# Optimization experiments

Hardware: AMD Instinct MI355X
Metric: run time of the kernel (lower is better)

Reference implementation:

```python
"""Hybrid decoder residual block (one trunk layer).

Attention sub-layer: pre-RMSNorm, ONE combined input projection whose columns are
partitioned among (a) a native-sparse-attention mixer (8 query heads, 2 KV groups;
compressed / selected / sliding-window branches with their own K/V), (b) an RWKV-7
time-mixing mixer (8 heads of size 64) and (c) two per-channel merge gates. Each mixer
is projected to D_MODEL, the two are merged by sigmoid gates (Griffin-style), then one
output projection and the residual add.
Channel sub-layer: pre-RMSNorm, gated MLP with a causal depthwise conv (width 3) between
the up-projection and the SiLU gate, residual add.

Inputs: x (BATCH, SEQ, D_MODEL) float32; per-layer parameters carry a leading DEPTH axis;
rel_bias (REL_BUCKETS, NSA_HEADS) is one T5 bias table shared by all layers.
Output: (BATCH, SEQ, D_MODEL).
"""
import math
import jax
import jax.numpy as jnp
from jax import lax
import numpy as np

D_MODEL = 1024
BATCH = 8
SEQ = 4096
DEPTH = 1

HEAD_DIM = 64
NSA_HEADS = 8
NSA_KV_GROUPS = 2
NSA_GROUP = NSA_HEADS // NSA_KV_GROUPS
NSA_WIDTH = NSA_HEADS * HEAD_DIM
NSA_KV_WIDTH = NSA_KV_GROUPS * HEAD_DIM
CMP_BLOCK = 32
CMP_STRIDE = 16
CMP_SPAN = CMP_BLOCK // CMP_STRIDE
CMP_HIDDEN = 256
SLC_BLOCK = 64
SLC_RATIO = SLC_BLOCK // CMP_STRIDE
SLC_TOPK = 16
OVERLAP_W = (1, 2, 2, 2, 1)
WINDOW = 512
WIN_QBLOCK = 128
REL_BUCKETS = 32
REL_MAX_DIST = 128
RWKV_HEADS = 8
RWKV_WIDTH = RWKV_HEADS * HEAD_DIM
LORA_W = 64
LORA_A = 64
LORA_G = 128
GN_EPS = 64e-5
D_FF = 2816
CONV_WIDTH = 3
RMS_EPS = 1e-6
NEG_INF = -1e30
FORCE = 1e9

RWKV_SIZES = (RWKV_WIDTH, RWKV_WIDTH, RWKV_WIDTH, LORA_W, LORA_A, LORA_G)
RWKV_IN_WIDTH = sum(RWKV_SIZES)
RWKV_SPLITS = tuple(np.cumsum(RWKV_SIZES)[:-1].tolist())
IN_SIZES = (NSA_WIDTH, NSA_KV_WIDTH, NSA_KV_WIDTH, NSA_KV_WIDTH, NSA_KV_WIDTH, NSA_KV_WIDTH, NSA_KV_WIDTH,
            NSA_HEADS * 3, RWKV_IN_WIDTH, D_MODEL, D_MODEL)
IN_WIDTH = sum(IN_SIZES)
IN_SPLITS = tuple(np.cumsum(IN_SIZES)[:-1].tolist())


def rmsnorm(x, g):
    xf = x.astype(jnp.float32)
    y = xf * lax.rsqrt(jnp.mean(xf * xf, axis=-1, keepdims=True) + RMS_EPS)
    return (y * g.astype(jnp.float32)).astype(x.dtype)


def t5_bucket(dist):
    '''Causal T5 bucket of distance t - s: 16 exact buckets, 16 log-spaced up to REL_MAX_DIST.'''
    n = jnp.maximum(dist, 0)
    max_exact = REL_BUCKETS // 2
    ratio = jnp.log(jnp.maximum(n, 1).astype(jnp.float32) / max_exact) / math.log(REL_MAX_DIST / max_exact)
    large = jnp.minimum(max_exact + (ratio * (REL_BUCKETS - max_exact)).astype(jnp.int32), REL_BUCKETS - 1)
    return jnp.where(n < max_exact, n, large)


def masked_softmax(s, mask, axis):
    s = jnp.where(mask, s.astype(jnp.float32), NEG_INF)
    e = jnp.exp(s - jnp.max(s, axis=axis, keepdims=True)) * mask
    return e / jnp.maximum(jnp.sum(e, axis=axis, keepdims=True), 1e-30)


def compress_blocks(kv, pe, w1, w2):
    '''NSA compression phi: blocks of CMP_BLOCK tokens with stride CMP_STRIDE, plus intra-block
    position embedding, flattened and mapped by a 2-layer MLP. kv (B,S,G,dh) -> (B,n_cmp,G,dh).'''
    b, s, g, dh = kv.shape
    chunks = kv.reshape(b, s // CMP_STRIDE, CMP_STRIDE, g, dh)
    n_cmp = s // CMP_STRIDE - CMP_SPAN + 1
    blocks = jnp.concatenate([chunks[:, i:i + n_cmp] for i in range(CMP_SPAN)], axis=2)
    blocks = blocks + pe[None, None, :, None, :]
    flat = blocks.transpose(0, 1, 3, 2, 4).reshape(b, n_cmp, g, CMP_BLOCK * dh)
    return jax.nn.gelu(flat @ w1) @ w2


def nsa_mixer(q, k_c, v_c, k_s, v_s, k_w, v_w, gate, rel_bias, q_norm_g, k_norm_g,
              cmp_pe_k, cmp_w1_k, cmp_w2_k, cmp_pe_v, cmp_w1_v, cmp_w2_v):
    b, s, _ = q.shape
    G, R, dh = NSA_KV_GROUPS, NSA_GROUP, HEAD_DIM
    q = rmsnorm(q.reshape(b, s, G, R, dh), q_norm_g) * (dh ** -0.5)
    k_c, v_c, k_s, v_s, k_w, v_w = [t.reshape(b, s, G, dh) for t in (k_c, v_c, k_s, v_s, k_w, v_w)]
    t_pos = jnp.arange(s)
    bias_tab = rel_bias.reshape(REL_BUCKETS, G, R)

    kc = rmsnorm(compress_blocks(k_c, cmp_pe_k, cmp_w1_k, cmp_w2_k), k_norm_g)
    vc = compress_blocks(v_c, cmp_pe_v, cmp_w1_v, cmp_w2_v)
    n_cmp = kc.shape[1]
    blk_end = jnp.arange(n_cmp) * CMP_STRIDE + CMP_BLOCK - 1
    dist_c = t_pos[:, None] - blk_end[None, :]
    bias_c = bias_tab[t5_bucket(dist_c)].transpose(2, 3, 0, 1)
    s_c = jnp.einsum('bsgrd,bcgd->bgrsc', q, kc).astype(jnp.float32) + bias_c
    p_c = masked_softmax(s_c, dist_c >= 0, axis=-1)
    o_cmp = jnp.einsum('bgrsc,bcgd->bsgrd', p_c, vc)

    n_slc = s // SLC_BLOCK
    imp_c = jnp.sum(p_c, axis=2)
    imp_pad = jnp.pad(imp_c, ((0, 0), (0, 0), (0, 0), (CMP_SPAN - 1, CMP_SPAN)))
    imp = OVERLAP_W[0] * imp_pad[..., 0:SLC_RATIO * n_slc:SLC_RATIO]
    for o in range(1, SLC_RATIO + CMP_SPAN - 1):
        imp = imp + OVERLAP_W[o] * imp_pad[..., o:o + SLC_RATIO * n_slc:SLC_RATIO]
    blk = jnp.arange(n_slc)[None, :]
    cur = (t_pos // SLC_BLOCK)[:, None]
    forced = (blk == 0) | (blk == cur) | (blk == cur - 1)
    score = jnp.where(forced, FORCE, jnp.where(blk <= cur, imp, -FORCE))
    n_sel = min(SLC_TOPK, n_slc)
    _, idx = lax.top_k(score, n_sel)
    sel_valid = idx <= cur

    nq = s // SLC_BLOCK
    k_blocks = rmsnorm(k_s, k_norm_g).reshape(b, n_slc, SLC_BLOCK, G, dh).transpose(0, 3, 1, 2, 4)
    v_blocks = v_s.reshape(b, n_slc, SLC_BLOCK, G, dh).transpose(0, 3, 1, 2, 4)
    gather = jax.vmap(jax.vmap(lambda blocks, ix: blocks[ix]))
    gi = jnp.arange(G).reshape(1, G, 1, 1, 1, 1)
    ri = jnp.arange(R).reshape(1, 1, R, 1, 1, 1)

    def slc_block(args):
        q_b, idx_b, val_b, t_b = args
        k_sel = gather(k_blocks, idx_b)
        v_sel = gather(v_blocks, idx_b)
        kpos = idx_b[..., None] * SLC_BLOCK + jnp.arange(SLC_BLOCK)
        dist = t_b[:, None, None] - kpos
        mask = (val_b[..., None] & (dist >= 0))[:, :, None]
        bias = bias_tab[t5_bucket(dist)[:, :, None], gi, ri]
        sc = jnp.einsum('bcgrd,bgcnld->bgrcnl', q_b, k_sel).astype(jnp.float32) + bias
        p = masked_softmax(sc, mask, axis=(-2, -1))
        return jnp.einsum('bgrcnl,bgcnld->bcgrd', p, v_sel)

    q_ch = jnp.moveaxis(q.reshape(b, nq, SLC_BLOCK, G, R, dh), 1, 0)
    idx_ch = jnp.moveaxis(idx.reshape(b, G, nq, SLC_BLOCK, n_sel), 2, 0)
    val_ch = jnp.moveaxis(sel_valid.reshape(b, G, nq, SLC_BLOCK, n_sel), 2, 0)
    t_ch = t_pos.reshape(nq, SLC_BLOCK)
    o_slc = jnp.moveaxis(lax.map(slc_block, (q_ch, idx_ch, val_ch, t_ch)), 0, 1).reshape(b, s, G, R, dh)

    nw = s // WIN_QBLOCK
    k_pad = jnp.pad(rmsnorm(k_w, k_norm_g), ((0, 0), (WINDOW, 0), (0, 0), (0, 0)))
    v_pad = jnp.pad(v_w, ((0, 0), (WINDOW, 0), (0, 0), (0, 0)))

    def win_block(args):
        q_b, i = args
        start = i * WIN_QBLOCK
        kw = lax.dynamic_slice_in_dim(k_pad, start, WIN_QBLOCK + WINDOW, axis=1)
        vw = lax.dynamic_slice_in_dim(v_pad, start, WIN_QBLOCK + WINDOW, axis=1)
        t_b = start + jnp.arange(WIN_QBLOCK)
        s_b = start - WINDOW + jnp.arange(WIN_QBLOCK + WINDOW)
        dist = t_b[:, None] - s_b[None, :]
        mask = (dist >= 0) & (dist < WINDOW) & (s_b[None, :] >= 0)
        bias = bias_tab[t5_bucket(dist)].transpose(2, 3, 0, 1)
        sc = jnp.einsum('bqgrd,bkgd->bgrqk', q_b, kw).astype(jnp.float32) + bias
        p = masked_softmax(sc, mask, axis=-1)
        return jnp.einsum('bgrqk,bkgd->bqgrd', p, vw)

    q_wch = jnp.moveaxis(q.reshape(b, nw, WIN_QBLOCK, G, R, dh), 1, 0)
    o_win = jnp.moveaxis(lax.map(win_block, (q_wch, jnp.arange(nw))), 0, 1).reshape(b, s, G, R, dh)

    gt = jax.nn.sigmoid(gate.reshape(b, s, G, R, 3).astype(jnp.float32))
    o = gt[..., 0:1] * o_cmp + gt[..., 1:2] * o_slc + gt[..., 2:3] * o_win
    return o.reshape(b, s, NSA_WIDTH)


def rwkv7_mixer(p_in, mu, w0, w2, a0, a2, g2, k_k, k_a, r_k, ln_g, ln_b):
    '''RWKV-7 time mixing on its block of projected columns p_in (B,S,RWKV_IN_WIDTH).'''
    b, s, _ = p_in.shape
    H, N = RWKV_HEADS, HEAD_DIM
    shifted = jnp.pad(p_in, ((0, 0), (1, 0), (0, 0)))[:, :-1]
    xl = p_in + (shifted - p_in) * mu
    r, k, v, xw, xa, xg = jnp.split(xl, RWKV_SPLITS, axis=-1)
    w = -jax.nn.softplus(-(w0 + jnp.tanh(xw) @ w2)) - 0.5
    decay = jnp.exp(-jnp.exp(w.astype(jnp.float32)))
    a = jax.nn.sigmoid(a0 + xa @ a2)
    g = jax.nn.sigmoid(xg) @ g2
    heads = lambda t: t.reshape(b, s, H, N).astype(jnp.float32)
    r, k, v, a, decay = heads(r), heads(k), heads(v), heads(a), heads(decay)
    kk = k * k_k.reshape(H, N).astype(jnp.float32)
    kk = kk / jnp.maximum(jnp.sqrt(jnp.sum(kk * kk, axis=-1, keepdims=True)), 1e-12)
    k = k * (1.0 + (a - 1.0) * k_a.reshape(H, N).astype(jnp.float32))
    xs = tuple(jnp.moveaxis(t, 1, 0) for t in (r, decay, k, v, -kk, kk * a))

    def step(state, inp):
        r_t, w_t, k_t, v_t, a_t, b_t = inp
        sa = jnp.einsum('bhij,bhj->bhi', state, a_t)
        state = state * w_t[:, :, None, :] + sa[..., None] * b_t[:, :, None, :] + v_t[..., None] * k_t[:, :, None, :]
        return state, jnp.einsum('bhij,bhj->bhi', state, r_t)

    state0 = jnp.zeros((b, H, N, N), jnp.float32)
    _, y = lax.scan(step, state0, xs)
    y = jnp.moveaxis(y, 0, 1)
    mean = jnp.mean(y, axis=-1, keepdims=True)
    var = jnp.mean(jnp.square(y - mean), axis=-1, keepdims=True)
    y = (y - mean) * lax.rsqrt(var + GN_EPS) * ln_g.reshape(H, N) + ln_b.reshape(H, N)
    y = y + jnp.sum(r * k * r_k, axis=-1, keepdims=True) * v
    return y.reshape(b, s, RWKV_WIDTH) * g


def conv_ffn(h, w_up, conv_w, conv_b, w_down):
    u = h @ w_up
    s = u.shape[1]
    up = jnp.pad(u, ((0, 0), (CONV_WIDTH - 1, 0), (0, 0)))
    c = conv_b + conv_w[0] * up[:, 0:s]
    for j in range(1, CONV_WIDTH):
        c = c + conv_w[j] * up[:, j:j + s]
    val, gate = jnp.split(c, 2, axis=-1)
    return (jax.nn.silu(gate) * val) @ w_down


def setup_inputs(seed: int = 0) -> dict:
    key = jax.random.key(seed)
    ks = iter(jax.random.split(key, 40))
    L, D = DEPTH, D_MODEL

    def nrm(shape, scale):
        return scale * jax.random.normal(next(ks), shape, jnp.float32)

    def unif(shape, lo, hi):
        return jax.random.uniform(next(ks), shape, jnp.float32, lo, hi)

    return {
        'x': nrm((BATCH, SEQ, D), 1.0),
        'attn_norm_g': 1.0 + nrm((L, D), 0.1),
        'w_in': nrm((L, D, IN_WIDTH), D ** -0.5),
        'rel_bias': nrm((REL_BUCKETS, NSA_HEADS), 0.5),
        'q_norm_g': 1.0 + nrm((L, HEAD_DIM), 0.1),
        'k_norm_g': 1.0 + nrm((L, HEAD_DIM), 0.1),
        'cmp_pe_k': nrm((L, CMP_BLOCK, HEAD_DIM), 0.1),
        'cmp_w1_k': nrm((L, CMP_BLOCK * HEAD_DIM, CMP_HIDDEN), (CMP_BLOCK * HEAD_DIM) ** -0.5),
        'cmp_w2_k': nrm((L, CMP_HIDDEN, HEAD_DIM), CMP_HIDDEN ** -0.5),
        'cmp_pe_v': nrm((L, CMP_BLOCK, HEAD_DIM), 0.1),
        'cmp_w1_v': nrm((L, CMP_BLOCK * HEAD_DIM, CMP_HIDDEN), (CMP_BLOCK * HEAD_DIM) ** -0.5),
        'cmp_w2_v': nrm((L, CMP_HIDDEN, HEAD_DIM), CMP_HIDDEN ** -0.5),
        'rwkv_mu': unif((L, RWKV_IN_WIDTH), 0.0, 1.0),
        'rwkv_w0': unif((L, RWKV_WIDTH), -6.0, -1.0),
        'rwkv_w2': nrm((L, LORA_W, RWKV_WIDTH), 0.5 * LORA_W ** -0.5),
        'rwkv_a0': nrm((L, RWKV_WIDTH), 0.1),
        'rwkv_a2': nrm((L, LORA_A, RWKV_WIDTH), 0.5 * LORA_A ** -0.5),
        'rwkv_g2': nrm((L, LORA_G, RWKV_WIDTH), LORA_G ** -0.5),
        'rwkv_k_k': 0.85 + nrm((L, RWKV_WIDTH), 0.05),
        'rwkv_k_a': 1.0 + nrm((L, RWKV_WIDTH), 0.05),
        'rwkv_r_k': nrm((L, RWKV_HEADS, HEAD_DIM), 0.1),
        'rwkv_ln_g': 1.0 + nrm((L, RWKV_WIDTH), 0.1),
        'rwkv_ln_b': nrm((L, RWKV_WIDTH), 0.01),
        'w_proj_a': nrm((L, NSA_WIDTH, D), NSA_WIDTH ** -0.5),
        'w_proj_b': nrm((L, RWKV_WIDTH, D), RWKV_WIDTH ** -0.5),
        'w_out': nrm((L, D, D), D ** -0.5),
        'ffn_norm_g': 1.0 + nrm((L, D), 0.1),
        'w_up': nrm((L, D, 2 * D_FF), D ** -0.5),
        'conv_w': nrm((L, CONV_WIDTH, 2 * D_FF), CONV_WIDTH ** -0.5),
        'conv_b': nrm((L, 2 * D_FF), 0.01),
        'w_down': nrm((L, D_FF, D), D_FF ** -0.5),
    }


def reference(x, attn_norm_g, w_in, rel_bias, q_norm_g, k_norm_g, cmp_pe_k, cmp_w1_k, cmp_w2_k,
              cmp_pe_v, cmp_w1_v, cmp_w2_v, rwkv_mu, rwkv_w0, rwkv_w2, rwkv_a0, rwkv_a2, rwkv_g2,
              rwkv_k_k, rwkv_k_a, rwkv_r_k, rwkv_ln_g, rwkv_ln_b, w_proj_a, w_proj_b, w_out,
              ffn_norm_g, w_up, conv_w, conv_b, w_down):
    for l in range(DEPTH):
        h = rmsnorm(x, attn_norm_g[l])
        proj = h @ w_in[l]
        q, k_c, v_c, k_s, v_s, k_w, v_w, nsa_gate, rwkv_in, gate_a, gate_b = jnp.split(proj, IN_SPLITS, axis=-1)
        o_a = nsa_mixer(q, k_c, v_c, k_s, v_s, k_w, v_w, nsa_gate, rel_bias, q_norm_g[l], k_norm_g[l],
                        cmp_pe_k[l], cmp_w1_k[l], cmp_w2_k[l], cmp_pe_v[l], cmp_w1_v[l], cmp_w2_v[l])
        o_b = rwkv7_mixer(rwkv_in, rwkv_mu[l], rwkv_w0[l], rwkv_w2[l], rwkv_a0[l], rwkv_a2[l], rwkv_g2[l],
                          rwkv_k_k[l], rwkv_k_a[l], rwkv_r_k[l], rwkv_ln_g[l], rwkv_ln_b[l])
        merged = jax.nn.sigmoid(gate_a) * (o_a @ w_proj_a[l]) + jax.nn.sigmoid(gate_b) * (o_b @ w_proj_b[l])
        x = x + (merged @ w_out[l]).astype(x.dtype)
        h2 = rmsnorm(x, ffn_norm_g[l])
        x = x + conv_ffn(h2, w_up[l], conv_w[l], conv_b[l], w_down[l]).astype(x.dtype)
    return x
```

## Files before the change

### kernel.hip

```cpp
#include <hip/hip_runtime.h>
#include <cstdio>
#include <cstdint>

#define LAS __attribute__((address_space(3)))
#define GAS __attribute__((address_space(1)))
typedef unsigned short bf16_t;
typedef short bf16x8 __attribute__((ext_vector_type(8)));
typedef short s16x4 __attribute__((ext_vector_type(4)));
typedef float f32x2 __attribute__((ext_vector_type(2)));
typedef float f32x4 __attribute__((ext_vector_type(4)));
typedef float f32x16 __attribute__((ext_vector_type(16)));
typedef unsigned u32x2 __attribute__((ext_vector_type(2)));
typedef unsigned u32x4 __attribute__((ext_vector_type(4)));

constexpr int NB = 8, SEQ = 4096, DM = 1024, NT = NB * SEQ;
constexpr int NPROJ = 5120;
constexpr int QW = 512, KVW = 768, RWW = 1792, GTW = 24;
constexpr int DFF = 2816, DFF2 = 5632;
constexpr int NCMP = 255, CMPROWS = 4096;
constexpr float RMS_EPS = 1e-6f, GN_EPS = 64e-5f;
constexpr float LOG2E = 1.4426950408889634f;

constexpr size_t MiB = 1u << 20;
constexpr size_t WS_CTL = 0;
constexpr size_t WS_WIN = 1 * MiB;
constexpr size_t WS_WPA = 12 * MiB;
constexpr size_t WS_WPB = 13 * MiB;
constexpr size_t WS_WOUT = 14 * MiB;
constexpr size_t WS_WUP = 16 * MiB;
constexpr size_t WS_WDN = 27 * MiB;
constexpr size_t WS_WC1K = 33 * MiB;
constexpr size_t WS_WC1V = 34 * MiB;
constexpr size_t WS_MISC = 35 * MiB;
constexpr size_t WS_KC = WS_MISC, WS_VC = WS_MISC + 1 * MiB, WS_SEL = WS_MISC + 2 * MiB;
constexpr size_t WS_PS = WS_MISC;
constexpr size_t WS_WC2T = 38 * MiB + 262144;
constexpr size_t WS_KCB = 38 * MiB + 524288, WS_VCB = 39 * MiB;
constexpr size_t WS_H = 40 * MiB;
constexpr size_t WS_FK = 136 * MiB, WS_FV = 152 * MiB, WS_HK = 168 * MiB, WS_HV = 170 * MiB;
constexpr size_t WS_Q = 104 * MiB;
constexpr size_t WS_KV = 136 * MiB;
constexpr size_t WS_RW = 184 * MiB;
constexpr size_t WS_ACT = WS_Q;
constexpr size_t WS_MRG = WS_RW + 48 * MiB;
constexpr size_t WS_GA = 296 * MiB;
constexpr size_t WS_GB = 360 * MiB;
constexpr size_t WS_U4 = WS_GA;
constexpr size_t WS_GT = 424 * MiB;
constexpr size_t WS_KSN = 428 * MiB;
constexpr size_t WS_KWN = 436 * MiB;
constexpr size_t WS_OA = 444 * MiB;
constexpr size_t WS_OB = 476 * MiB;
constexpr size_t WS_VSN = WS_OB, WS_VWN = WS_OB + 8 * MiB;
constexpr size_t WS_OCMP = WS_OB;
constexpr size_t WS_END = 508 * MiB;

constexpr int LDS_BYTES = 147456 + 256;

__device__ __forceinline__ float bf2f(bf16_t v) { return __uint_as_float((unsigned)v << 16); }
__device__ __forceinline__ unsigned f2bf(float f) { unsigned u = __float_as_uint(f); return (u + 0x7fffu + ((u >> 16) & 1u)) >> 16; }
__device__ __forceinline__ unsigned pk2(float lo, float hi) { return f2bf(lo) | (f2bf(hi) << 16); }
__device__ __forceinline__ float bflo(unsigned w) { return __uint_as_float(w << 16); }
__device__ __forceinline__ float bfhi(unsigned w) { return __uint_as_float(w & 0xffff0000u); }
__device__ __forceinline__ float wave_sum(float v) {
#pragma unroll
    for (int o = 1; o < 64; o <<= 1) v += __shfl_xor(v, o);
    return v;
}
__device__ __forceinline__ float wave_max(float v) {
#pragma unroll
    for (int o = 1; o < 64; o <<= 1) v = fmaxf(v, __shfl_xor(v, o));
    return v;
}
__device__ __forceinline__ float sigmoidf_(float x) { return __builtin_amdgcn_rcpf(1.0f + __builtin_amdgcn_exp2f(-1.4426950408889634f * x)); }
__device__ __forceinline__ float gelu_tanh(float x) { const float z = 0.7978845608028654f * (x + 0.044715f * x * x * x); const float e = __builtin_amdgcn_exp2f(2.8853900817779268f * z); return x * (1.0f - __builtin_amdgcn_rcpf(e + 1.0f)); }
__device__ __forceinline__ int t5_bucket(int n) {
    if (n < 16) return n < 0 ? 0 : n;
    return 16 + (n >= 19) + (n >= 21) + (n >= 24) + (n >= 27) + (n >= 31) + (n >= 35) + (n >= 40) + (n >= 46) + (n >= 52) + (n >= 59) + (n >= 67) + (n >= 77) + (n >= 87) + (n >= 99) + (n >= 113);
}
namespace pg8 {
#define PG8_LAS __attribute__((address_space(3)))
typedef unsigned short bf16_t;
typedef short bf16x8 __attribute__((ext_vector_type(8)));
typedef float f32x4 __attribute__((ext_vector_type(4)));
typedef unsigned u32x4 __attribute__((ext_vector_type(4)));
constexpr int BM = 256, BK = 64, HALF = 128, HTB = HALF * BK * 2  , STAGE_BYTES = 8 * HTB, NXCD = 8, WGM = 8;

__host__ __device__ __forceinline__ int lds_byte(int r, int c) { const int st = (r >> 4) * 2 + (c >> 5), rr = r & 15, cc = c & 31, ob = rr * 64 + cc * 2; return st * 1024 + (ob ^ (((ob >> 9) & 1) << 5)); }
__host__ __device__ __forceinline__ void stage_rc(int b, int& R, int& C) { const int st = b / 1024, sb = b % 1024, swz = sb ^ (((sb >> 9) & 1) << 5); R = (st >> 1) * 16 + swz / 64; C = (st & 1) * 32 + (swz % 64) / 2; }
__host__ __device__ __forceinline__ int perm32(int rho) { const int n = rho >> 4, i = rho & 15; return 8 * (i >> 2) + 4 * n + (i & 3); }

struct Unit { int pm, pn; };
struct Gemm { const bf16_t* A; const bf16_t* Bt; int M, N, K; int ld; int ablk; };

struct StaticOrder {
    int nM, nN, nwg, G, c;
    __host__ __device__ __forceinline__ void init(int M, int N, int G_, int c_) { nM = M / BM; nN = N / BM; nwg = nM * nN; G = G_; c = c_; }
    __host__ __device__ __forceinline__ bool next(int i, Unit& u) const {
        const long L = (long)i * G + c; if (L >= nwg) return false;
        int wgid = (int)L; { const int q = nwg / NXCD, r = nwg % NXCD, xcd = wgid % NXCD, off = wgid / NXCD; wgid = (xcd < r ? xcd * (q + 1) : r * (q + 1) + (xcd - r) * q) + off; }
        const int nig = WGM * nN, gid = wgid / nig, fm = gid * WGM, gsz = (nM - fm) < WGM ? (nM - fm) : WGM;
        u.pm = fm + ((wgid % nig) % gsz); u.pn = (wgid % nig) / gsz; return true;
    }
    __device__ __forceinline__ void a_ready(const Unit&) const {}
    __device__ __forceinline__ void done(const Unit&) const {}
};

struct NormOrder : StaticOrder {
    const float* PS; PG8_LAS float* tab; mutable int last, tag0, tag1;
    __device__ __forceinline__ void a_ready(const Unit& u) const {
        if ((last ? tag1 : tag0) == u.pm) return;
        last ^= 1; if (last) tag1 = u.pm; else tag0 = u.pm;
        const int tid = threadIdx.x;
        if (tid < 256) { const float* pp = PS + (size_t)(u.pm * BM + tid) * 16; const f32x4 a0 = *(const f32x4*)pp, a1 = *(const f32x4*)(pp + 4), a2 = *(const f32x4*)(pp + 8), a3 = *(const f32x4*)(pp + 12);
            tab[last * 256 + tid] = rsqrtf((((a0[0] + a0[1]) + (a0[2] + a0[3])) + ((a1[0] + a1[1]) + (a1[2] + a1[3])) + ((a2[0] + a2[1]) + (a2[2] + a2[3])) + ((a3[0] + a3[1]) + (a3[2] + a3[3]))) * (1.f / 1024.f) + 1e-6f); }
        if (tid == 0) ((PG8_LAS int*)(tab + 512))[last] = u.pm;
    }
};

__device__ __forceinline__ unsigned cvt_pk_bf16(float lo, float hi) { typedef float f2_ __attribute__((ext_vector_type(2))); typedef __bf16 b2_ __attribute__((ext_vector_type(2))); const f2_ v = {lo, hi}; const b2_ b = __builtin_convertvector(v, b2_); return __builtin_bit_cast(unsigned, b); }
typedef float f32x2 __attribute__((ext_vector_type(2)));
__device__ __forceinline__ float sigm(float x) { return __builtin_amdgcn_rcpf(1.0f + __builtin_amdgcn_exp2f(-1.4426950408889634f * x)); }
__device__ __forceinline__ f32x4 sigm4(f32x4 v) { return (f32x4){sigm(v[0]), sigm(v[1]), sigm(v[2]), sigm(v[3])}; }
__device__ __forceinline__ u32x4 pack8(f32x4 v0, f32x4 v1) { u32x4 w; w.x = cvt_pk_bf16(v0[0], v0[1]); w.y = cvt_pk_bf16(v0[2], v0[3]); w.z = cvt_pk_bf16(v1[0], v1[1]); w.w = cvt_pk_bf16(v1[2], v1[3]); return w; }
__device__ __forceinline__ float blo(unsigned w) { return __uint_as_float(w << 16); }
__device__ __forceinline__ float bhi(unsigned w) { return __uint_as_float(w & 0xffff0000u); }

struct EpiProj {
    static constexpr bool PERM = true, AFTER_DRAIN = false;
    unsigned char* ws; const float *qg, *kg; const PG8_LAS float* pel;
    __device__ __forceinline__ void operator()(const f32x4 (&acc)[2][2][4][2], const Unit& u, int wr, int wc, int fr, int fq) const {
        const int pn = u.pn; const int row0 = u.pm * BM + wr * 128 + fr;
        bf16_t* const Q = (bf16_t*)(ws + WS_Q); bf16_t* const FK = (bf16_t*)(ws + WS_FK); bf16_t* const FV = (bf16_t*)(ws + WS_FV); bf16_t* const KSN = (bf16_t*)(ws + WS_KSN); bf16_t* const KWN = (bf16_t*)(ws + WS_KWN);
        bf16_t* const VSN = (bf16_t*)(ws + WS_VSN); bf16_t* const VWN = (bf16_t*)(ws + WS_VWN); bf16_t* const RW = (bf16_t*)(ws + WS_RW); bf16_t* const GA = (bf16_t*)(ws + WS_GA); bf16_t* const GB = (bf16_t*)(ws + WS_GB); float* const GT = (float*)(ws + WS_GT);
        if (pn < 5) {
            const int d0 = 8 * fq;
            if (pn < 2 || (pn >= 3 && wc < 2)) {
                const float* gp = pn < 2 ? qg : kg; const float sc = pn < 2 ? 0.125f * 1.4426950408889634f : 1.0f;
                f32x4 gv[2][2];
#pragma unroll
                for (int bj = 0; bj < 2; ++bj)
#pragma unroll
                    for (int n = 0; n < 2; ++n) gv[bj][n] = *(const f32x4*)(gp + 32 * bj + d0 + 4 * n) * sc;
                bf16_t* base = pn < 2 ? Q + (4 * pn + wc) * 64 : (pn == 3 ? KSN : KWN) + wc * 64; const int ldc = pn < 2 ? 512 : 128;
#pragma unroll
                for (int ai = 0; ai < 2; ++ai)
#pragma unroll
                    for (int m = 0; m < 4; ++m) {
                        float ss = 0.f;
#pragma unroll
                        for (int bj = 0; bj < 2; ++bj)
#pragma unroll
                            for (int n = 0; n < 2; ++n) { const f32x4 v = acc[ai][bj][m][n]; ss += (v[0] * v[0] + v[1] * v[1]) + (v[2] * v[2] + v[3] * v[3]); }
                        ss += __shfl_xor(ss, 16); ss += __shfl_xor(ss, 32);
                        const float rs = rsqrtf(ss * (1.f / 64.f) + 1e-6f);
                        bf16_t* rowp = base + (size_t)(row0 + ai * 64 + m * 16) * ldc + d0;
#pragma unroll
                        for (int bj = 0; bj < 2; ++bj) *(u32x4*)(rowp + 32 * bj) = pack8(acc[ai][bj][m][0] * rs * gv[bj][0], acc[ai][bj][m][1] * rs * gv[bj][1]);
                    }
            } else if (pn >= 3) {
                bf16_t* base = (pn == 3 ? VSN : VWN) + (wc - 2) * 64;
#pragma unroll
                for (int ai = 0; ai < 2; ++ai)
#pragma unroll
                    for (int m = 0; m < 4; ++m) { bf16_t* rowp = base + (size_t)(row0 + ai * 64 + m * 16) * 128 + d0;
#pragma unroll
                        for (int bj = 0; bj < 2; ++bj) *(u32x4*)(rowp + 32 * bj) = pack8(acc[ai][bj][m][0], acc[ai][bj][m][1]); }
            } else {
                bf16_t* F = wc < 2 ? FK : FV; const PG8_LAS float* pe = pel + (wc < 2 ? 0 : 2048); const int g = wc & 1;
#pragma unroll
                for (int ai = 0; ai < 2; ++ai)
#pragma unroll
                    for (int m = 0; m < 4; ++m) { const int row = row0 + ai * 64 + m * 16; const int b = row >> 12, t = row & 4095, cb = t >> 4, l0 = t & 15;
#pragma unroll
                        for (int w = 0; w < 2; ++w) { const int cc = cb - w, l = l0 + 16 * w;
                            if (cc >= 0 && cc < 255) { bf16_t* rowp = F + ((size_t)((b * 255 + cc) * 2 + g)) * 2048 + l * 64 + d0; const PG8_LAS float* pp = pe + l * 64 + d0;
#pragma unroll
                                for (int bj = 0; bj < 2; ++bj) *(u32x4*)(rowp + 32 * bj) = pack8(acc[ai][bj][m][0] + *(const PG8_LAS f32x4*)(pp + 32 * bj), acc[ai][bj][m][1] + *(const PG8_LAS f32x4*)(pp + 32 * bj + 4)); } } }
            }
        } else if (pn < 20) {
            bf16_t* base; int ldc, colt; bool sg = false;
            if (pn < 12) { base = RW; ldc = 1792; colt = (pn - 5) * 256; }
            else if (pn < 16) { base = GA; ldc = 1024; colt = (pn - 12) * 256; sg = true; }
            else { base = GB; ldc = 1024; colt = (pn - 16) * 256; sg = true; }
            const int col0 = colt + wc * 32 + 8 * fq;
#pragma unroll
            for (int ai = 0; ai < 2; ++ai)
#pragma unroll
                for (int m = 0; m < 4; ++m) { bf16_t* rowp = base + (size_t)(row0 + ai * 64 + m * 16) * ldc + col0;
#pragma unroll
                    for (int bj = 0; bj < 2; ++bj) { f32x4 v0 = acc[ai][bj][m][0], v1 = acc[ai][bj][m][1];
                        if (sg) { v0 = sigm4(v0); v1 = sigm4(v1); }
                        *(u32x4*)(rowp + bj * HALF) = pack8(v0, v1); } }
        } else {
            if (wc == 0 && fq < 3) {
#pragma unroll
                for (int ai = 0; ai < 2; ++ai)
#pragma unroll
                    for (int m = 0; m < 4; ++m) { float* rowp = GT + (size_t)(row0 + ai * 64 + m * 16) * 24 + 8 * fq;
#pragma unroll
                        for (int n = 0; n < 2; ++n) *(f32x4*)(rowp + 4 * n) = sigm4(acc[ai][0][m][n]); }
            }
        }
    }
};
template <int ACT> struct EpiBf16 {
    static constexpr bool PERM = true, AFTER_DRAIN = false;
    bf16_t* O; int ldc;
    __device__ __forceinline__ void operator()(const f32x4 (&acc)[2][2][4][2], const Unit& u, int wr, int wc, int fr, int fq) const {
        const int row0 = u.pm * BM + wr * 128 + fr, col0 = u.pn * BM + wc * 32 + 8 * fq;
#pragma unroll
        for (int ai = 0; ai < 2; ++ai)
#pragma unroll
            for (int m = 0; m < 4; ++m) { bf16_t* rowp = O + (size_t)(row0 + ai * 64 + m * 16) * ldc + col0;
#pragma unroll
                for (int bj = 0; bj < 2; ++bj) { f32x4 v0 = acc[ai][bj][m][0], v1 = acc[ai][bj][m][1];
                    if (ACT == 1) { v0 = (f32x4){gelu_tanh(v0[0]), gelu_tanh(v0[1]), gelu_tanh(v0[2]), gelu_tanh(v0[3])}; v1 = (f32x4){gelu_tanh(v1[0]), gelu_tanh(v1[1]), gelu_tanh(v1[2]), gelu_tanh(v1[3])}; }
                    *(u32x4*)(rowp + bj * HALF) = pack8(v0, v1); } }
    }
};
struct EpiPartial {
    static constexpr bool PERM = true, AFTER_DRAIN = false;
    unsigned char* wsb; int isv;
    __device__ __forceinline__ void operator()(const f32x4 (&acc)[2][2][4][2], const Unit& u, int, int, int, int) const {
        const int tile = isv * 16 + u.pm; float* part = (float*)(wsb + 172 * MiB) + (size_t)tile * 65536; unsigned* flag = (unsigned*)(wsb + 49152) + 64 * tile;
        f32x4* p = (f32x4*)part + threadIdx.x;
#pragma unroll
        for (int ai = 0; ai < 2; ++ai)
#pragma unroll
            for (int bj = 0; bj < 2; ++bj)
#pragma unroll
                for (int m = 0; m < 4; ++m)
#pragma unroll
                    for (int n = 0; n < 2; ++n) p[(size_t)(((ai * 2 + bj) * 4 + m) * 2 + n) * 512] = acc[ai][bj][m][n];
        asm volatile("s_waitcnt vmcnt(0)" ::: "memory");
        __syncthreads();
        if (threadIdx.x == 0) { __builtin_amdgcn_fence(__ATOMIC_RELEASE, "agent"); asm volatile("s_waitcnt vmcnt(0)" ::: "memory");
            __hip_atomic_store(flag, 1u, __ATOMIC_RELAXED, __HIP_MEMORY_SCOPE_AGENT); }
    }
};
struct EpiCompress {
    static constexpr bool PERM = true, AFTER_DRAIN = true;
    const bf16_t* W2T;
    bf16_t* OUT;
    const float* kg;
    unsigned char* wsb;
    __device__ __forceinline__ void fused(f32x4 (&acc)[2][2][4][2], const Unit& u, int wr, int wc, int fr, int fq, PG8_LAS unsigned char* lds, int wid, int lane) const {
        constexpr int HP = 528;
        {
            const int tile = (kg ? 0 : 16) + u.pm; const float* part = (const float*)(wsb + 172 * MiB) + (size_t)tile * 65536; unsigned* flag = (unsigned*)(wsb + 49152) + 64 * tile;
            if (threadIdx.x == 0) { while (__hip_atomic_load(flag, __ATOMIC_RELAXED, __HIP_MEMORY_SCOPE_AGENT) == 0u) __builtin_amdgcn_s_sleep(1);
                __builtin_amdgcn_fence(__ATOMIC_ACQUIRE, "agent"); asm volatile("s_waitcnt vmcnt(0)" ::: "memory"); }
            __syncthreads();
            const f32x4* p = (const f32x4*)part + threadIdx.x;
#pragma unroll
            for (int ai = 0; ai < 2; ++ai)
#pragma unroll
                for (int bj = 0; bj < 2; ++bj) {
                    f32x4 t[4][2];
#pragma unroll
                    for (int m = 0; m < 4; ++m)
#pragma unroll
                        for (int n = 0; n < 2; ++n) t[m][n] = p[(size_t)(((ai * 2 + bj) * 4 + m) * 2 + n) * 512];
#pragma unroll
                    for (int m = 0; m < 4; ++m)
#pragma unroll
                        for (int n = 0; n < 2; ++n) acc[ai][bj][m][n] = acc[ai][bj][m][n] + t[m][n];
                    asm volatile("" ::: "memory"); }
        }
#pragma unroll
        for (int ai = 0; ai < 2; ++ai)
#pragma unroll
            for (int m = 0; m < 4; ++m) { const int r = wr * 128 + ai * 64 + m * 16 + fr;
#pragma unroll
                for (int bj = 0; bj < 2; ++bj) { const f32x4 v0 = acc[ai][bj][m][0], v1 = acc[ai][bj][m][1];
                    *(PG8_LAS u32x4*)(lds + r * HP + (bj * 128 + wc * 32 + 8 * fq) * 2) = pack8((f32x4){gelu_tanh(v0[0]), gelu_tanh(v0[1]), gelu_tanh(v0[2]), gelu_tanh(v0[3])}, (f32x4){gelu_tanh(v1[0]), gelu_tanh(v1[1]), gelu_tanh(v1[2]), gelu_tanh(v1[3])}); } }
        asm volatile("s_waitcnt lgkmcnt(0)" ::: "memory"); __builtin_amdgcn_s_barrier(); asm volatile("" ::: "memory");
        typedef float f32x16_ __attribute__((ext_vector_type(16)));
        const int r32 = lane & 31, hi = lane >> 5;
        f32x16_ o0 = (f32x16_){0.f, 0.f, 0.f, 0.f, 0.f, 0.f, 0.f, 0.f, 0.f, 0.f, 0.f, 0.f, 0.f, 0.f, 0.f, 0.f}, o1 = o0;
        const PG8_LAS unsigned char* hb = lds + (32 * wid + r32) * HP + 16 * hi;
        const bf16_t* wa = W2T + (size_t)r32 * 256 + 8 * hi;
#pragma unroll 4
        for (int ks = 0; ks < 16; ++ks) { const bf16x8 hf = *(const PG8_LAS bf16x8*)(hb + 32 * ks);
            o0 = __builtin_amdgcn_mfma_f32_32x32x16_bf16(*(const bf16x8*)(wa + 16 * ks), hf, o0, 0, 0, 0);
            o1 = __builtin_amdgcn_mfma_f32_32x32x16_bf16(*(const bf16x8*)(wa + 32 * 256 + 16 * ks), hf, o1, 0, 0, 0); }
        float rs = 1.0f;
        if (kg) { float ss = 0.f;
#pragma unroll
            for (int r = 0; r < 16; ++r) ss += o0[r] * o0[r] + o1[r] * o1[r];
            ss += __shfl_xor(ss, 32); rs = rsqrtf(ss * (1.f / 64.f) + 1e-6f); }
        const int R = u.pm * BM + 32 * wid + r32;
        if (R < 4080) { const int g = R & 1, bc = R >> 1, b = bc / 255, c = bc - b * 255; bf16_t* op = OUT + ((size_t)(b * 2 + g) * 256 + c) * 64 + 4 * hi;
#pragma unroll
            for (int q = 0; q < 4; ++q) { f32x4 a0 = (f32x4){o0[4 * q], o0[4 * q + 1], o0[4 * q + 2], o0[4 * q + 3]} * rs, a1 = (f32x4){o1[4 * q], o1[4 * q + 1], o1[4 * q + 2], o1[4 * q + 3]} * rs;
                if (kg) { a0 = a0 * *(const f32x4*)(kg + 8 * q + 4 * hi); a1 = a1 * *(const f32x4*)(kg + 32 + 8 * q + 4 * hi); }
                typedef unsigned u32x2_ __attribute__((ext_vector_type(2)));
                u32x2_ w0; w0.x = cvt_pk_bf16(a0[0], a0[1]); w0.y = cvt_pk_bf16(a0[2], a0[3]); u32x2_ w1; w1.x = cvt_pk_bf16(a1[0], a1[1]); w1.y = cvt_pk_bf16(a1[2], a1[3]);
                *(u32x2_*)(op + 8 * q) = w0; *(u32x2_*)(op + 32 + 8 * q) = w1; } }
    }
};
template <int MODE> struct EpiMerge {
    static constexpr bool PERM = true, AFTER_DRAIN = false;
    const bf16_t* G; bf16_t* O;
    __device__ __forceinline__ void operator()(const f32x4 (&acc)[2][2][4][2], const Unit& u, int wr, int wc, int fr, int fq) const {
        const int row0 = u.pm * BM + wr * 128 + fr, col0 = u.pn * BM + wc * 32 + 8 * fq;
#pragma unroll
        for (int ai = 0; ai < 2; ++ai) {
            u32x4 gq[4][2], oq[4][2];
#pragma unroll
            for (int m = 0; m < 4; ++m) { const size_t off = (size_t)(row0 + ai * 64 + m * 16) * 1024 + col0;
#pragma unroll
                for (int bj = 0; bj < 2; ++bj) { gq[m][bj] = *(const u32x4*)(G + off + bj * HALF); if (MODE == 1) oq[m][bj] = *(const u32x4*)(O + off + bj * HALF); } }
#pragma unroll
            for (int m = 0; m < 4; ++m) { const size_t off = (size_t)(row0 + ai * 64 + m * 16) * 1024 + col0;
#pragma unroll
                for (int bj = 0; bj < 2; ++bj) { const u32x4 g = gq[m][bj];
                    f32x4 v0 = acc[ai][bj][m][0], v1 = acc[ai][bj][m][1];
                    v0 = v0 * (f32x4){blo(g.x), bhi(g.x), blo(g.y), bhi(g.y)}; v1 = v1 * (f32x4){blo(g.z), bhi(g.z), blo(g.w), bhi(g.w)};
                    if (MODE == 1) { const u32x4 o = oq[m][bj];
                        v0 = v0 + (f32x4){blo(o.x), bhi(o.x), blo(o.y), bhi(o.y)}; v1 = v1 + (f32x4){blo(o.z), bhi(o.z), blo(o.w), bhi(o.w)}; }
                    *(u32x4*)(O + off + bj * HALF) = pack8(v0, v1); } } }
    }
};
struct EpiResid {
    static constexpr bool PERM = false, AFTER_DRAIN = false;
    const float* base; float* out;
    __device__ __forceinline__ void operator()(const f32x4 (&acc)[2][2][4][2], const Unit& u, int wr, int wc, int fr, int fq) const {
        const int row0 = u.pm * BM + wr * 128 + fr, col0 = u.pn * BM + wc * 32 + 4 * fq;
#pragma unroll
        for (int ai = 0; ai < 2; ++ai)
#pragma unroll
            for (int m = 0; m < 4; ++m) { const size_t off = (size_t)(row0 + ai * 64 + m * 16) * 1024 + col0;
#pragma unroll
                for (int bj = 0; bj < 2; ++bj)
#pragma unroll
                    for (int n = 0; n < 2; ++n) { const f32x4 b = *(const f32x4*)(base + off + bj * HALF + n * 16); *(f32x4*)(out + off + bj * HALF + n * 16) = b + acc[ai][bj][m][n]; } }
    }
};
#define XBLK_BASE(u, wr, wc, fr, fq) ((((size_t)(u).pm * 16 + (u).pn * 4 + ((wc) >> 1)) * 256 + ((wr) * 128 + (fr))) * 64 + ((wc) & 1) * 32 + 4 * (fq))
#define XBLK_PIECE(ai, m, bj, n) ((bj) * 32768 + (ai) * 4096 + (m) * 1024 + (n) * 16)
struct EpiResidB {
    static constexpr bool PERM = false, AFTER_DRAIN = false;
    const bf16_t* base; float* out;
    __device__ __forceinline__ void operator()(const f32x4 (&acc)[2][2][4][2], const Unit& u, int wr, int wc, int fr, int fq) const {
        const int row0 = u.pm * BM + wr * 128 + fr, col0 = u.pn * BM + wc * 32 + 4 * fq;
        typedef unsigned u32x2_ __attribute__((ext_vector_type(2)));
        const bf16_t* const xb0 = base + XBLK_BASE(u, wr, wc, fr, fq);
        u32x2_ rb[2][4][2][2];
#pragma unroll
        for (int ai = 0; ai < 2; ++ai)
#pragma unroll
            for (int m = 0; m < 4; ++m) { const size_t off = (size_t)(row0 + ai * 64 + m * 16) * 1024 + col0;
#pragma unroll
                for (int bj = 0; bj < 2; ++bj)
#pragma unroll
                    for (int n = 0; n < 2; ++n) rb[ai][m][bj][n] = *(const u32x2_*)(xb0 + XBLK_PIECE(ai, m, bj, n)); }
#pragma unroll
        for (int ai = 0; ai < 2; ++ai)
#pragma unroll
            for (int m = 0; m < 4; ++m) { const size_t off = (size_t)(row0 + ai * 64 + m * 16) * 1024 + col0;
#pragma unroll
                for (int bj = 0; bj < 2; ++bj)
#pragma unroll
                    for (int n = 0; n < 2; ++n) { const u32x2_ b = rb[ai][m][bj][n]; *(f32x4*)(out + off + bj * HALF + n * 16) = (f32x4){blo(b.x), bhi(b.x), blo(b.y), bhi(b.y)} + acc[ai][bj][m][n]; } }
    }
};
struct EpiResidNorm {
    static constexpr bool PERM = false, AFTER_DRAIN = false;
    const float* base; float* out; bf16_t* XB; float* PS;
    __device__ __forceinline__ void operator()(const f32x4 (&acc)[2][2][4][2], const Unit& u, int wr, int wc, int fr, int fq) const {
        const int row0 = u.pm * BM + wr * 128 + fr, col0 = u.pn * BM + wc * 32 + 4 * fq;
        typedef unsigned u32x2_ __attribute__((ext_vector_type(2)));
        bf16_t* const xb0 = XB + XBLK_BASE(u, wr, wc, fr, fq);
#pragma unroll
        for (int ai = 0; ai < 2; ++ai) {
            f32x4 xr[4][2][2];
#pragma unroll
            for (int m = 0; m < 4; ++m) { const size_t off = (size_t)(row0 + ai * 64 + m * 16) * 1024 + col0;
#pragma unroll
                for (int bj = 0; bj < 2; ++bj)
#pragma unroll
                    for (int n = 0; n < 2; ++n) xr[m][bj][n] = *(const f32x4*)(base + off + bj * HALF + n * 16); }
#pragma unroll
            for (int m = 0; m < 4; ++m) { const int row = row0 + ai * 64 + m * 16; const size_t off = (size_t)row * 1024 + col0; float ss = 0.f;
#pragma unroll
                for (int bj = 0; bj < 2; ++bj)
#pragma unroll
                    for (int n = 0; n < 2; ++n) { const f32x4 v = xr[m][bj][n] + acc[ai][bj][m][n];
                        u32x2_ w; w.x = cvt_pk_bf16(v[0], v[1]); w.y = cvt_pk_bf16(v[2], v[3]); *(u32x2_*)(xb0 + XBLK_PIECE(ai, m, bj, n)) = w;
                        ss += (v[0] * v[0] + v[1] * v[1]) + (v[2] * v[2] + v[3] * v[3]); }
                ss += __shfl_xor(ss, 16); ss += __shfl_xor(ss, 32);
                if (fq == 0) PS[(size_t)row * 16 + u.pn * 4 + wc] = ss; } }
    }
};
#ifndef USE_DPP
#define USE_DPP 1
#endif
__device__ __forceinline__ float dpp_prev1(float cur, float prv) {
#if USE_DPP
    const int t = __builtin_amdgcn_update_dpp(0, __float_as_int(prv), 0x10F  , 0xF, 0xF, true);
    return __int_as_float(__builtin_amdgcn_update_dpp(t, __float_as_int(cur), 0x111  , 0xF, 0xF, false));
#else
    const int lane = threadIdx.x & 63; const float a = __shfl(cur, lane - 1), b = __shfl(prv, lane + 15); return (lane & 15) >= 1 ? a : b;
#endif
}
__device__ __forceinline__ float dpp_prev2(float cur, float prv) {
#if USE_DPP
    const int t = __builtin_amdgcn_update_dpp(0, __float_as_int(prv), 0x10E  , 0xF, 0xF, true);
    return __int_as_float(__builtin_amdgcn_update_dpp(t, __float_as_int(cur), 0x112  , 0xF, 0xF, false));
#else
    const int lane = threadIdx.x & 63; const float a = __shfl(cur, lane - 2), b = __shfl(prv, lane + 14); return (lane & 15) >= 2 ? a : b;
#endif
}
struct EpiUpConv {
    static constexpr bool PERM = true, AFTER_DRAIN = false;
    bf16_t* ACT; float* U4; const float* cw; const float* cb; const float* PS; PG8_LAS unsigned char* rstd_lds;
    __device__ __forceinline__ void operator()(const f32x4 (&acc)[2][2][4][2], const Unit& u, int wr, int wc, int fr, int fq) const {
        const int row0 = u.pm * BM + wr * 128 + fr;
        const int cv0 = u.pn * 128 + wc * 32 + 8 * fq;
        const int blk = u.pm * 2 + wr;
        bf16_t* const actb = ACT + (((size_t)u.pm * 44 + 2 * u.pn + (wc >> 1)) * 256 + wr * 128 + fr) * 64 + (wc & 1) * 32 + 8 * fq;
        f32x4 (&A)[2][2][4][2] = const_cast<f32x4 (&)[2][2][4][2]>(acc);
        {   const PG8_LAS int* tg = (const PG8_LAS int*)((PG8_LAS float*)rstd_lds + 512); const PG8_LAS float* rt = (const PG8_LAS float*)rstd_lds + (tg[0] == u.pm ? 0 : 256);
#pragma unroll
            for (int mm = 0; mm < 8; ++mm) { const float rs = rt[wr * 128 + mm * 16 + fr];
#pragma unroll
                for (int bj = 0; bj < 2; ++bj)
#pragma unroll
                    for (int n = 0; n < 2; ++n) A[mm >> 2][bj][mm & 3][n] = A[mm >> 2][bj][mm & 3][n] * rs; }
        }
#pragma unroll
        for (int n = 0; n < 2; ++n) {
            f32x4 w0[2], w1[2], w2[2], bb[2];
#pragma unroll
            for (int bj = 0; bj < 2; ++bj) { const int c = bj * 2816 + cv0 + 4 * n;
                w0[bj] = *(const f32x4*)(cw + c); w1[bj] = *(const f32x4*)(cw + 5632 + c); w2[bj] = *(const f32x4*)(cw + 2 * 5632 + c); bb[bj] = *(const f32x4*)(cb + c); }
            {   const int tc = u.pn * 256 + wc * 32 + 8 * fq + 4 * n;
                if (fr < 2) {
#pragma unroll
                    for (int bj = 0; bj < 2; ++bj) *(f32x4*)(U4 + ((size_t)blk * 4 + fr) * 5632 + tc + bj * 128) = acc[0][bj][0][n]; }
                if (fr >= 14) {
#pragma unroll
                    for (int bj = 0; bj < 2; ++bj) *(f32x4*)(U4 + ((size_t)blk * 4 + 2 + (fr - 14)) * 5632 + tc + bj * 128) = acc[1][bj][3][n]; }
            }
#pragma unroll
            for (int mm = 0; mm < 8; ++mm) { const int ai = mm >> 2, m = mm & 3;
                f32x4 c[2];
#pragma unroll
                for (int bj = 0; bj < 2; ++bj) {
                    const f32x4 cur = acc[ai][bj][m][n]; const f32x4 prv = (mm == 0) ? (f32x4){0.f, 0.f, 0.f, 0.f} : acc[(mm - 1) >> 2][bj][(mm - 1) & 3][n];
#pragma unroll
                    for (int e = 0; e < 4; ++e) c[bj][e] = fmaf(w2[bj][e], cur[e], bb[bj][e]);
                    {   float c0 = c[bj][0], c1 = c[bj][1], c2 = c[bj][2], c3 = c[bj][3];
                        asm volatile("s_nop 1\n\t"
                                     "v_fmac_f32_dpp %0, %4, %8 row_shr:1 row_mask:0xf bank_mask:0xf bound_ctrl:1\n\tv_fmac_f32_dpp %1, %5, %9 row_shr:1 row_mask:0xf bank_mask:0xf bound_ctrl:1\n\t"
                                     "v_fmac_f32_dpp %2, %6, %10 row_shr:1 row_mask:0xf bank_mask:0xf bound_ctrl:1\n\tv_fmac_f32_dpp %3, %7, %11 row_shr:1 row_mask:0xf bank_mask:0xf bound_ctrl:1\n\t"
                                     "v_fmac_f32_dpp %0, %4, %12 row_shr:2 row_mask:0xf bank_mask:0xf bound_ctrl:1\n\tv_fmac_f32_dpp %1, %5, %13 row_shr:2 row_mask:0xf bank_mask:0xf bound_ctrl:1\n\t"
                                     "v_fmac_f32_dpp %2, %6, %14 row_shr:2 row_mask:0xf bank_mask:0xf bound_ctrl:1\n\tv_fmac_f32_dpp %3, %7, %15 row_shr:2 row_mask:0xf bank_mask:0xf bound_ctrl:1"
                                     : "+v"(c0), "+v"(c1), "+v"(c2), "+v"(c3)
                                     : "v"(cur[0]), "v"(cur[1]), "v"(cur[2]), "v"(cur[3]), "v"(w1[bj][0]), "v"(w1[bj][1]), "v"(w1[bj][2]), "v"(w1[bj][3]), "v"(w0[bj][0]), "v"(w0[bj][1]), "v"(w0[bj][2]), "v"(w0[bj][3]));
                        if (mm > 0)
                            asm volatile("s_nop 1\n\t"
                                     "v_fmac_f32_dpp %0, %4, %8 row_shl:15 row_mask:0xf bank_mask:0xf bound_ctrl:1\n\tv_fmac_f32_dpp %1, %5, %9 row_shl:15 row_mask:0xf bank_mask:0xf bound_ctrl:1\n\t"
                                     "v_fmac_f32_dpp %2, %6, %10 row_shl:15 row_mask:0xf bank_mask:0xf bound_ctrl:1\n\tv_fmac_f32_dpp %3, %7, %11 row_shl:15 row_mask:0xf bank_mask:0xf bound_ctrl:1\n\t"
                                     "v_fmac_f32_dpp %0, %4, %12 row_shl:14 row_mask:0xf bank_mask:0xf bound_ctrl:1\n\tv_fmac_f32_dpp %1, %5, %13 row_shl:14 row_mask:0xf bank_mask:0xf bound_ctrl:1\n\t"
                                     "v_fmac_f32_dpp %2, %6, %14 row_shl:14 row_mask:0xf bank_mask:0xf bound_ctrl:1\n\tv_fmac_f32_dpp %3, %7, %15 row_shl:14 row_mask:0xf bank_mask:0xf bound_ctrl:1"
                                     : "+v"(c0), "+v"(c1), "+v"(c2), "+v"(c3)
                                     : "v"(prv[0]), "v"(prv[1]), "v"(prv[2]), "v"(prv[3]), "v"(w1[bj][0]), "v"(w1[bj][1]), "v"(w1[bj][2]), "v"(w1[bj][3]), "v"(w0[bj][0]), "v"(w0[bj][1]), "v"(w0[bj][2]), "v"(w0[bj][3]));
                        c[bj][0] = c0; c[bj][1] = c1; c[bj][2] = c2; c[bj][3] = c3; } }
                f32x4 a;
#pragma unroll
                for (int e = 0; e < 4; ++e) a[e] = c[1][e] * sigm(c[1][e]) * c[0][e];
                u32x2 w; w.x = cvt_pk_bf16(a[0], a[1]); w.y = cvt_pk_bf16(a[2], a[3]);
                if (mm > 0 || fr >= 2) *(u32x2*)(actb + mm * 1024 + 4 * n) = w;
            }
        }
    }
};
template <class Epi, class Sched, bool ALIGN_EPI = false, bool SP2 = false>
__device__ __forceinline__ void gemm_phase(PG8_LAS unsigned char* lds, const Gemm g, const Sched& S, const Epi& E) {
    const int tid = threadIdx.x, wid = __builtin_amdgcn_readfirstlane(tid >> 6), lane = tid & 63, wr = wid >> 2, wc = wid & 3, fr = lane & 15, fq = lane >> 4;
    const int nt = g.K / BK, K = g.ld ? g.ld : g.K;
    unsigned voffA[2], voffB[2];
#pragma unroll
    for (int i = 0; i < 2; ++i) { int R, C; stage_rc(tid * 16 + i * 8192, R, C); const int Rb = Epi::PERM ? ((R & ~31) + perm32(R & 31)) : R;
        voffA[i] = (unsigned)((128 * (R >> 6) + (R & 63)) * (g.ablk ? BK : K) + C) * 2u; voffB[i] = (unsigned)(Rb * K + C) * 2u; }
    const size_t kstep = (size_t)(BK * 2);
    const size_t hstep = (size_t)HALF * K * 2;
    const size_t hstepA = (size_t)64 * (g.ablk ? BK : K) * 2;
    const size_t kstepA = g.ablk ? (size_t)256 * BK * 2 : kstep;
    const size_t tstep = 2 * hstep;
    const unsigned ldsw = (unsigned)wid * 1024u;
    const int aoff = lds_byte(wr * 64 + fr, fq * 8), boff = lds_byte(wc * 32 + fr, fq * 8);
#define PG8_SA(b, h) (((b) * 2 + (h)) * HTB)
#define PG8_SB(b, h) ((4 + (b) * 2 + (h)) * HTB)
#define PG8_STAGE(bufoff, gbase, voff) do { _Pragma("unroll") for (int _i = 0; _i < 2; ++_i) \
        __builtin_amdgcn_global_load_lds((const unsigned*)((const char*)(gbase) + (voff)[_i]), (PG8_LAS unsigned*)(lds + (bufoff) + ldsw + _i * 8192), 16, 0, 0); } while (0)
#define PG8_LDA(dst, b, h) do { _Pragma("unroll") for (int m = 0; m < 4; ++m) _Pragma("unroll") for (int k = 0; k < 2; ++k) dst[m][k] = *(const PG8_LAS bf16x8*)(lds + PG8_SA(b, h) + aoff + m * 2048 + k * 1024); } while (0)
#define PG8_LDB(dst, b, h) do { _Pragma("unroll") for (int n = 0; n < 2; ++n) _Pragma("unroll") for (int k = 0; k < 2; ++k) dst[n][k] = *(const PG8_LAS bf16x8*)(lds + PG8_SB(b, h) + boff + n * 2048 + k * 1024); } while (0)
#define PG8_MMA(ai, bj, At, Bt) do { __builtin_amdgcn_s_setprio(1); _Pragma("unroll") for (int m = 0; m < 4; ++m) _Pragma("unroll") for (int n = 0; n < 2; ++n) _Pragma("unroll") for (int k = 0; k < 2; ++k) \
        acc[ai][bj][m][n] = __builtin_amdgcn_mfma_f32_16x16x32_bf16(Bt[n][k], At[m][k], acc[ai][bj][m][n], 0, 0, 0); __builtin_amdgcn_s_setprio(0); } while (0)
#define PG8_WAIT_V(n) asm volatile("s_waitcnt vmcnt(" #n ")" ::: "memory")
#define PG8_WAIT_L(n) asm volatile("s_waitcnt lgkmcnt(" #n ")" ::: "memory")
#define PG8_BAR __builtin_amdgcn_s_barrier()
#define PG8_SCHED __builtin_amdgcn_sched_barrier(0)
    Unit cur, nxt; int ui = 0;
    if (!S.next(0, cur)) return;
    f32x4 acc[2][2][4][2];
#pragma unroll
    for (int a = 0; a < 2; ++a)
#pragma unroll
        for (int b = 0; b < 2; ++b)
#pragma unroll
            for (int m = 0; m < 4; ++m)
#pragma unroll
                for (int n = 0; n < 2; ++n) acc[a][b][m][n] = (f32x4){0.f, 0.f, 0.f, 0.f};
    bf16x8 At[4][2], B0[2][2], B1[2][2];
    const char* cA = (const char*)g.A + (size_t)cur.pm * tstep; const char* cB = (const char*)g.Bt + (size_t)cur.pn * tstep;
    S.a_ready(cur);
    if constexpr (SP2) {
        PG8_STAGE(PG8_SB(0, 0), cB, voffB); PG8_STAGE(PG8_SB(0, 1), cB + hstep, voffB); PG8_STAGE(PG8_SA(0, 0), cA, voffA); PG8_STAGE(PG8_SA(0, 1), cA + hstepA, voffA);
        if (wr == 1) PG8_BAR;
        PG8_WAIT_V(2); PG8_BAR;
        PG8_STAGE(PG8_SB(1, 0), cB + kstep, voffB); PG8_STAGE(PG8_SA(1, 0), cA + kstepA, voffA); PG8_STAGE(PG8_SB(1, 1), cB + hstep + kstep, voffB);
        PG8_WAIT_V(6); PG8_BAR;
    } else {
        PG8_STAGE(PG8_SB(0, 0), cB, voffB); PG8_STAGE(PG8_SA(0, 0), cA, voffA); PG8_STAGE(PG8_SB(0, 1), cB + hstep, voffB); PG8_STAGE(PG8_SA(0, 1), cA + hstepA, voffA);
        if (wr == 1) PG8_BAR;
        PG8_WAIT_V(4); PG8_BAR;
        PG8_STAGE(PG8_SB(1, 0), cB + kstep, voffB); PG8_STAGE(PG8_SA(1, 0), cA + kstepA, voffA); PG8_STAGE(PG8_SB(1, 1), cB + hstep + kstep, voffB);
        PG8_WAIT_V(6); PG8_BAR;
    }
    for (;;) {
        const bool has_next = S.next(ui + 1, nxt);
        const char* nA = has_next ? (const char*)g.A + (size_t)nxt.pm * tstep : cA; const char* nB = has_next ? (const char*)g.Bt + (size_t)nxt.pn * tstep : cB;
        for (int t = 0; t < nt; t += 2) {
            const bool last = (t == nt - 2);
            const char* a1 = cA + (size_t)(t + 1) * kstepA;
            const char* a2 = last ? nA : cA + (size_t)(t + 2) * kstepA; const char* b2 = last ? nB : cB + (size_t)(t + 2) * kstep;
            const char* a3 = a2 + kstepA; const char* b3 = b2 + kstep;
            if (last && has_next) S.a_ready(nxt);
            if constexpr (SP2) {
            PG8_LDB(B0, 0, 0); PG8_LDB(B1, 0, 1); PG8_SCHED; PG8_LDA(At, 0, 0); PG8_STAGE(PG8_SA(1, 1), a1 + hstepA, voffA);
            PG8_WAIT_V(8); PG8_WAIT_L(0); PG8_BAR; PG8_MMA(0, 0, At, B0); PG8_MMA(0, 1, At, B1); PG8_BAR; PG8_SCHED;
            PG8_LDA(At, 0, 1); PG8_STAGE(PG8_SB(0, 0), b2, voffB); PG8_STAGE(PG8_SB(0, 1), b2 + hstep, voffB); PG8_STAGE(PG8_SA(0, 0), a2, voffA);
            PG8_WAIT_V(8); PG8_WAIT_L(0); PG8_BAR; PG8_MMA(1, 0, At, B0); PG8_MMA(1, 1, At, B1); PG8_BAR; PG8_SCHED;
            PG8_LDB(B0, 1, 0); PG8_LDB(B1, 1, 1); PG8_SCHED; PG8_LDA(At, 1, 0); PG8_STAGE(PG8_SA(0, 1), a2 + hstepA, voffA);
            PG8_WAIT_V(8); PG8_WAIT_L(0); PG8_BAR; PG8_MMA(0, 0, At, B0); PG8_MMA(0, 1, At, B1); PG8_BAR; PG8_SCHED;
            PG8_LDA(At, 1, 1); PG8_STAGE(PG8_SB(1, 0), b3, voffB); PG8_STAGE(PG8_SB(1, 1), b3 + hstep, voffB); PG8_STAGE(PG8_SA(1, 0), a3, voffA);
            PG8_WAIT_V(8); PG8_WAIT_L(0); PG8_BAR; PG8_MMA(1, 0, At, B0); PG8_MMA(1, 1, At, B1); PG8_BAR; PG8_SCHED;
            } else {
            PG8_LDB(B0, 0, 0); PG8_SCHED; PG8_LDA(At, 0, 0); PG8_STAGE(PG8_SA(1, 1), a1 + hstepA, voffA);
            PG8_WAIT_L(8); PG8_BAR; PG8_WAIT_L(0); PG8_MMA(0, 0, At, B0); PG8_BAR; PG8_SCHED;
            PG8_LDB(B1, 0, 1); PG8_STAGE(PG8_SB(0, 0), b2, voffB);
            PG8_BAR; PG8_WAIT_L(0); PG8_MMA(0, 1, At, B1); PG8_BAR;
            PG8_LDA(At, 0, 1); PG8_STAGE(PG8_SA(0, 0), a2, voffA);
            PG8_BAR; PG8_WAIT_L(0); PG8_MMA(1, 0, At, B0); PG8_BAR; PG8_SCHED;
            PG8_STAGE(PG8_SB(0, 1), b2 + hstep, voffB);
            PG8_WAIT_V(6); PG8_BAR; PG8_MMA(1, 1, At, B1); PG8_BAR;
            PG8_LDB(B0, 1, 0); PG8_SCHED; PG8_LDA(At, 1, 0); PG8_STAGE(PG8_SA(0, 1), a2 + hstepA, voffA);
            PG8_WAIT_L(8); PG8_BAR; PG8_WAIT_L(0); PG8_MMA(0, 0, At, B0); PG8_BAR; PG8_SCHED;
            PG8_LDB(B1, 1, 1); PG8_STAGE(PG8_SB(1, 0), b3, voffB);
            PG8_BAR; PG8_WAIT_L(0); PG8_MMA(0, 1, At, B1); PG8_BAR;
            PG8_LDA(At, 1, 1); PG8_STAGE(PG8_SA(1, 0), a3, voffA);
            PG8_BAR; PG8_WAIT_L(0); PG8_MMA(1, 0, At, B0); PG8_BAR; PG8_SCHED;
            PG8_STAGE(PG8_SB(1, 1), b3 + hstep, voffB);
            PG8_WAIT_V(6); PG8_BAR; PG8_MMA(1, 1, At, B1); PG8_BAR;
            }
        }
        if constexpr (ALIGN_EPI) { if (wr == 0) PG8_BAR; }
        if constexpr (!Epi::AFTER_DRAIN) { E(acc, cur, wr, wc, fr, fq); S.done(cur); }
        if (!has_next) break;
#pragma unroll
        for (int a = 0; a < 2; ++a)
#pragma unroll
            for (int b = 0; b < 2; ++b)
#pragma unroll
                for (int m = 0; m < 4; ++m)
#pragma unroll
                    for (int n = 0; n < 2; ++n) acc[a][b][m][n] = (f32x4){0.f, 0.f, 0.f, 0.f};
        cur = nxt; cA = nA; cB = nB; ++ui;
        if constexpr (ALIGN_EPI) { if (wr == 1) PG8_BAR; }
    }
    PG8_WAIT_V(0);
    if constexpr (!ALIGN_EPI) { if (wr == 0) PG8_BAR; }
    PG8_BAR;
    if constexpr (Epi::AFTER_DRAIN) { E.fused(acc, cur, wr, wc, fr, fq, lds, wid, lane); S.done(cur); }
#undef PG8_SA
#undef PG8_SB
#undef PG8_STAGE
#undef PG8_LDA
#undef PG8_LDB
#undef PG8_MMA
#undef PG8_WAIT_V
#undef PG8_WAIT_L
#undef PG8_BAR
#undef PG8_SCHED
}
}
#ifndef PG8_SP2
#define PG8_SP2 true
#endif
#ifndef PG8_ALIGN
#define PG8_ALIGN true
#endif

struct Args {
    const float* in[31]; float* out; unsigned char* ws;
    int ph_lo, ph_hi;
};
enum InIdx { I_X = 0, I_ANG, I_WIN, I_RELB, I_QNG, I_KNG, I_PEK, I_W1K, I_W2K, I_PEV, I_W1V, I_W2V, I_MU, I_W0, I_W2, I_A0, I_A2, I_G2, I_KK, I_KA, I_RK, I_LNG, I_LNB,
             I_WPA, I_WPB, I_WOUT, I_FNG, I_WUP, I_CW, I_CB, I_WDN };

#define LDS_WAIT() asm volatile("s_waitcnt lgkmcnt(0)" ::: "memory")
#define VM_WAIT() asm volatile("s_waitcnt vmcnt(0)" ::: "memory")

__device__ __forceinline__ int srccol(int mode, int nd) {
    if (mode == 1) {
        if (nd < 1280) { const int t = nd >> 8, p = nd & 255; return 256 * t + 64 * ((p >> 5) & 3) + 32 * (p >> 7) + (p & 31); }
        if (nd < 5120) return nd + 24; if (nd < 5144) return 1280 + (nd - 5120); return -1; }
    if (mode == 2) {
        const int pn = nd >> 8, r = nd & 255; return (r >> 7) * 2816 + pn * 128 + (r & 127); }
    return nd;
}
__device__ __forceinline__ void tr_item(const float* W, int Nsrc, bf16_t* WT, int K, LAS float* scr, int kb, int nb, int lane, int mode, const float* rscale = nullptr) {
    const int k0 = 64 * kb, n0 = 32 * nb; const int sc = srccol(mode, n0 + (lane & 31));
    const int scc = sc >= 0 ? sc : 0; const float* wp = W + (size_t)(k0 + (lane >> 5)) * Nsrc + scc; float v[32];
#pragma unroll
    for (int i = 0; i < 32; ++i) v[i] = wp[(size_t)(2 * i) * Nsrc];
    if (rscale) { const float* rp = rscale + k0 + (lane >> 5); float rs[32];
#pragma unroll
        for (int i = 0; i < 32; ++i) rs[i] = rp[2 * i];
#pragma unroll
        for (int i = 0; i < 32; ++i) v[i] *= rs[i]; }
#pragma unroll
    for (int i = 0; i < 32; ++i) scr[(2 * i + (lane >> 5)) * 33 + (lane & 31)] = sc >= 0 ? v[i] : 0.f;
    LDS_WAIT(); asm volatile("" ::: "memory");
    const int c = lane & 7;
#pragma unroll
    for (int j = 0; j < 4; ++j) { const int n = (lane >> 3) + 8 * j; const LAS float* s = scr + (8 * c) * 33 + n;
        u32x4 o; o.x = pk2(s[0 * 33], s[1 * 33]); o.y = pk2(s[2 * 33], s[3 * 33]); o.z = pk2(s[4 * 33], s[5 * 33]); o.w = pk2(s[6 * 33], s[7 * 33]);
        *(u32x4*)(WT + (size_t)(n0 + n) * K + k0 + 8 * c) = o; }
    LDS_WAIT(); asm volatile("" ::: "memory");
}
__device__ __forceinline__ void rms_rows2_to_bf16(const float* x0, const float* x1, const float* g, bf16_t* o0, bf16_t* o1, int lane) {
    const f32x4* xa = (const f32x4*)x0 + lane; const f32x4* xb = (const f32x4*)x1 + lane; const f32x4* gr = (const f32x4*)g + lane;
    f32x4 va[4], vb[4]; float sa = 0.f, sb = 0.f;
#pragma unroll
    for (int j = 0; j < 4; ++j) { va[j] = xa[64 * j]; vb[j] = xb[64 * j]; }
#pragma unroll
    for (int j = 0; j < 4; ++j) { sa += (va[j].x * va[j].x + va[j].y * va[j].y) + (va[j].z * va[j].z + va[j].w * va[j].w); sb += (vb[j].x * vb[j].x + vb[j].y * vb[j].y) + (vb[j].z * vb[j].z + vb[j].w * vb[j].w); }
    const float ra = rsqrtf(wave_sum(sa) * (1.f / 1024.f) + RMS_EPS), rb = rsqrtf(wave_sum(sb) * (1.f / 1024.f) + RMS_EPS);
    unsigned long long* oa = (unsigned long long*)o0 + lane; unsigned long long* ob = (unsigned long long*)o1 + lane;
#pragma unroll
    for (int j = 0; j < 4; ++j) { const f32x4 gg = gr[64 * j];
        oa[64 * j] = (unsigned long long)pk2(va[j].x * ra * gg.x, va[j].y * ra * gg.y) | ((unsigned long long)pk2(va[j].z * ra * gg.z, va[j].w * ra * gg.w) << 32);
        ob[64 * j] = (unsigned long long)pk2(vb[j].x * rb * gg.x, vb[j].y * rb * gg.y) | ((unsigned long long)pk2(vb[j].z * rb * gg.z, vb[j].w * rb * gg.w) << 32); }
}
__device__ __forceinline__ void prologue_early_items(const Args& a, LAS float* scr, int gw, int NGW, int lane) {
    constexpr int I0 = 16 * 168, I6 = 32 * 8, I7 = 32 * 8; constexpr int NITEMS = I0 + I6 + I7 + 64 + 16;
    unsigned char* ws = a.ws;
    for (int it = gw; it < NITEMS; it += NGW) {
        int r = it;
        if (r < I0) { tr_item(a.in[I_WIN], 5144, (bf16_t*)(ws + WS_WIN), 1024, scr, r / 168, r % 168, lane, 1); continue; } r -= I0;
        if (r < I6) { tr_item(a.in[I_W1K], 256, (bf16_t*)(ws + WS_WC1K), 2048, scr, r / 8, r % 8, lane, 0); continue; } r -= I6;
        if (r < I7) { tr_item(a.in[I_W1V], 256, (bf16_t*)(ws + WS_WC1V), 2048, scr, r / 8, r % 8, lane, 0); continue; } r -= I7;
        if (r >= 64) { const int q = r - 64;
            tr_item(a.in[q < 8 ? I_W2K : I_W2V], 64, (bf16_t*)(ws + WS_WC2T + (q < 8 ? 0 : 32768)), 256, scr, (q & 7) >> 1, q & 1, lane, 0); continue; }
        if (r < 16) tr_item(a.in[I_W2], 512, (bf16_t*)(ws + 38 * MiB), 64, scr, 0, r, lane, 0);
        else if (r < 32) tr_item(a.in[I_A2], 512, (bf16_t*)(ws + 38 * MiB + 65536), 64, scr, 0, r - 16, lane, 0);
        else tr_item(a.in[I_G2], 512, (bf16_t*)(ws + 38 * MiB + 131072), 128, scr, (r - 32) / 16, (r - 32) % 16, lane, 0);
    }
}
__device__ __forceinline__ void prologue_late_items(const Args& a, LAS float* scr, int gw, int NGW, int lane) {
    constexpr int I1 = 8 * 32, I2 = 8 * 32, I3 = 16 * 32, I4 = 16 * 176, I5 = 44 * 32; constexpr int NITEMS = I1 + I2 + I3 + I4 + I5;
    unsigned char* ws = a.ws;
    for (int it = gw; it < NITEMS; it += NGW) {
        int r = it;
        if (r < I1) { tr_item(a.in[I_WPA], 1024, (bf16_t*)(ws + WS_WPA), 512, scr, r / 32, r % 32, lane, 0); continue; } r -= I1;
        if (r < I2) { tr_item(a.in[I_WPB], 1024, (bf16_t*)(ws + WS_WPB), 512, scr, r / 32, r % 32, lane, 0); continue; } r -= I2;
        if (r < I3) { tr_item(a.in[I_WOUT], 1024, (bf16_t*)(ws + WS_WOUT), 1024, scr, r / 32, r % 32, lane, 0); continue; } r -= I3;
        if (r < I4) { tr_item(a.in[I_WUP], 5632, (bf16_t*)(ws + WS_WUP), 1024, scr, r / 176, r % 176, lane, 2, a.in[I_FNG]); continue; } r -= I4;
        tr_item(a.in[I_WDN], 1024, (bf16_t*)(ws + WS_WDN), 2816, scr, r / 32, r % 32, lane, 0);
    }
}
__device__ __forceinline__ void phase_prologue(const Args& a, LAS unsigned char* lds, int bid, int nb) {
    const int tid = threadIdx.x, lane = tid & 63, wave = tid >> 6;
    LAS float* scr = (LAS float*)(lds + wave * 16384);
    const int gw = bid * 8 + wave, NGW = nb * 8;
    prologue_early_items(a, scr, gw, NGW, lane);
    bf16_t* H = (bf16_t*)(a.ws + WS_H);
    for (int m = 4 * gw; m < NT; m += 4 * NGW) {
        rms_rows2_to_bf16(a.in[I_X] + (size_t)m * 1024, a.in[I_X] + (size_t)(m + 1) * 1024, a.in[I_ANG], H + (size_t)m * 1024, H + (size_t)(m + 1) * 1024, lane);
        rms_rows2_to_bf16(a.in[I_X] + (size_t)(m + 2) * 1024, a.in[I_X] + (size_t)(m + 3) * 1024, a.in[I_ANG], H + (size_t)(m + 2) * 1024, H + (size_t)(m + 3) * 1024, lane); }
}
__device__ __forceinline__ void gates_items(const Args& a, int gw, int NGW, int lane) {
    const int r32 = lane & 31, hi = lane >> 5;
    const bf16_t* H = (const bf16_t*)(a.ws + WS_H); const bf16_t* WG = (const bf16_t*)(a.ws + WS_WIN) + (size_t)(5120 + r32) * 1024 + 8 * hi; float* GT = (float*)(a.ws + WS_GT);
    for (int grp = gw; grp < NT / 32; grp += NGW) {
        const size_t m = (size_t)grp * 32 + r32; const bf16_t* hp = H + m * 1024 + 8 * hi;
        f32x16 acc = (f32x16){0.f, 0.f, 0.f, 0.f, 0.f, 0.f, 0.f, 0.f, 0.f, 0.f, 0.f, 0.f, 0.f, 0.f, 0.f, 0.f};
#pragma unroll 1
        for (int k8 = 0; k8 < 64; k8 += 8) {
            bf16x8 wa[8], hb[8];
#pragma unroll
            for (int q = 0; q < 8; ++q) { wa[q] = *(const bf16x8*)(WG + 16 * (k8 + q)); hb[q] = *(const bf16x8*)(hp + 16 * (k8 + q)); }
#pragma unroll
            for (int q = 0; q < 8; ++q) acc = __builtin_amdgcn_mfma_f32_32x32x16_bf16(wa[q], hb[q], acc, 0, 0, 0); }
#pragma unroll
        for (int q = 0; q < 3; ++q) *(f32x4*)(GT + m * 24 + 8 * q + 4 * hi) = (f32x4){sigmoidf_(acc[4 * q]), sigmoidf_(acc[4 * q + 1]), sigmoidf_(acc[4 * q + 2]), sigmoidf_(acc[4 * q + 3])};
    }
}
namespace att {
constexpr int SLOTB = 8192;
constexpr int L_BT = 0  , L_WS = 4096  , L_SEL = 6144  , L_FLG = 6656  , L_K = 8192, NSTG = 4  , L_V = L_K + NSTG * SLOTB, L_END = L_V + NSTG * SLOTB;
constexpr int C_K = 8192  , C_V = C_K + 4 * SLOTB, C_IMP = C_V + 4 * SLOTB  , IMPP = 260, C_END = C_IMP + 64 * IMPP * 4, C_BT = C_END  , C_GT = C_BT + 2048  , C_END2 = C_GT + 3072;
static_assert(C_END2 <= LDS_BYTES - 256, "cmp LDS");
__device__ __forceinline__ int crow(int r, int hi) { return (r & 3) + 8 * (r >> 2) + 4 * hi; }
__device__ __forceinline__ unsigned cvtpk(float lo, float hi) { typedef float f2_ __attribute__((ext_vector_type(2))); typedef __bf16 b2_ __attribute__((ext_vector_type(2))); const f2_ v = {lo, hi}; const b2_ b = __builtin_convertvector(v, b2_); return __builtin_bit_cast(unsigned, b); }
__device__ __forceinline__ void glds16(const void* gsrc, LAS unsigned char* dst) {
    __builtin_amdgcn_global_load_lds((const unsigned*)gsrc, (LAS unsigned*)dst, 16, 0, 0);
}
__device__ __forceinline__ void qkt(f32x16& p0, f32x16& p1, const LAS unsigned char* Kslot, const bf16x8* qr, int r32, int hi) {
    const LAS unsigned char* kb = Kslot + hi * 1024 + r32 * 16;
    p0 = (f32x16){0.f, 0.f, 0.f, 0.f, 0.f, 0.f, 0.f, 0.f, 0.f, 0.f, 0.f, 0.f, 0.f, 0.f, 0.f, 0.f}; p1 = p0;
    bf16x8 kf[4][2];
#pragma unroll
    for (int d0 = 0; d0 < 4; ++d0) { kf[d0][0] = *(const LAS bf16x8*)(kb + d0 * 2048); kf[d0][1] = *(const LAS bf16x8*)(kb + d0 * 2048 + 512); }
    __builtin_amdgcn_sched_barrier(0);
#pragma unroll
    for (int d0 = 0; d0 < 4; ++d0) {
        p0 = __builtin_amdgcn_mfma_f32_32x32x16_bf16(kf[d0][0], qr[d0], p0, 0, 0, 0);
        p1 = __builtin_amdgcn_mfma_f32_32x32x16_bf16(kf[d0][1], qr[d0], p1, 0, 0, 0);
    }
}
typedef short v4i16_t __attribute__((ext_vector_type(4)));
__device__ __forceinline__ s16x4 vtr(const LAS unsigned char* p) { return __builtin_bit_cast(s16x4, __builtin_amdgcn_ds_read_tr16_b64_v4i16((LAS v4i16_t*)p)); }
__device__ __forceinline__ void pv(f32x16* o, const LAS unsigned char* vp, bf16x8 pa0, bf16x8 pa1, bf16x8 pa2, bf16x8 pa3) {
    s16x4 lo[2][4], hi[2][4];
#pragma unroll
    for (int d0 = 0; d0 < 2; ++d0)
#pragma unroll
        for (int ks = 0; ks < 4; ++ks) { lo[d0][ks] = vtr(vp + d0 * 4096 + ks * 1024); hi[d0][ks] = vtr(vp + d0 * 4096 + ks * 1024 + 512); }
    __builtin_amdgcn_sched_barrier(0);
#define PK(d, k) (bf16x8){lo[d][k][0], lo[d][k][1], lo[d][k][2], lo[d][k][3], hi[d][k][0], hi[d][k][1], hi[d][k][2], hi[d][k][3]}
    o[0] = __builtin_amdgcn_mfma_f32_32x32x16_bf16(pa0, PK(0, 0), o[0], 0, 0, 0); o[1] = __builtin_amdgcn_mfma_f32_32x32x16_bf16(pa0, PK(1, 0), o[1], 0, 0, 0);
    o[0] = __builtin_amdgcn_mfma_f32_32x32x16_bf16(pa1, PK(0, 1), o[0], 0, 0, 0); o[1] = __builtin_amdgcn_mfma_f32_32x32x16_bf16(pa1, PK(1, 1), o[1], 0, 0, 0);
    o[0] = __builtin_amdgcn_mfma_f32_32x32x16_bf16(pa2, PK(0, 2), o[0], 0, 0, 0); o[1] = __builtin_amdgcn_mfma_f32_32x32x16_bf16(pa2, PK(1, 2), o[1], 0, 0, 0);
    o[0] = __builtin_amdgcn_mfma_f32_32x32x16_bf16(pa3, PK(0, 3), o[0], 0, 0, 0); o[1] = __builtin_amdgcn_mfma_f32_32x32x16_bf16(pa3, PK(1, 3), o[1], 0, 0, 0);
#undef PK
}
__device__ __forceinline__ void qkt_c(f32x16& p0, f32x16& p1, const LAS unsigned char* Kslot, const bf16x8* qr, const f32x16& cin, int r32, int hi) {
    const LAS unsigned char* kb = Kslot + hi * 1024 + r32 * 16;
#pragma unroll
    for (int d0 = 0; d0 < 4; ++d0) {
        const bf16x8 b0 = *(const LAS bf16x8*)(kb + d0 * 2048);
        const bf16x8 b1 = *(const LAS bf16x8*)(kb + d0 * 2048 + 512);
        if (d0 == 0) { p0 = __builtin_amdgcn_mfma_f32_32x32x16_bf16(b0, qr[0], cin, 0, 0, 0); p1 = __builtin_amdgcn_mfma_f32_32x32x16_bf16(b1, qr[0], cin, 0, 0, 0); }
        else { p0 = __builtin_amdgcn_mfma_f32_32x32x16_bf16(b0, qr[d0], p0, 0, 0, 0); p1 = __builtin_amdgcn_mfma_f32_32x32x16_bf16(b1, qr[d0], p1, 0, 0, 0); }
    }
}
__device__ __forceinline__ void qkt_acc(f32x16& p0, f32x16& p1, const LAS unsigned char* Kslot, const bf16x8* qr, int r32, int hi) {
    const LAS unsigned char* kb = Kslot + hi * 1024 + r32 * 16;
    bf16x8 kf[4][2];
#pragma unroll
    for (int d0 = 0; d0 < 4; ++d0) { kf[d0][0] = *(const LAS bf16x8*)(kb + d0 * 2048); kf[d0][1] = *(const LAS bf16x8*)(kb + d0 * 2048 + 512); }
    __builtin_amdgcn_sched_barrier(0);
#pragma unroll
    for (int d0 = 0; d0 < 4; ++d0) {
        p0 = __builtin_amdgcn_mfma_f32_32x32x16_bf16(kf[d0][0], qr[d0], p0, 0, 0, 0);
        p1 = __builtin_amdgcn_mfma_f32_32x32x16_bf16(kf[d0][1], qr[d0], p1, 0, 0, 0);
    }
}
template <int MODE>
__device__ __forceinline__ void branch(f32x16 (&o)[2], LAS unsigned char* shm, const bf16x8 (&qr)[4], const bf16_t* Kg  , const bf16_t* Vg  ,
                                       int qb, unsigned long long sel, float bfar  , int wid, int lane) {
    const int r32 = lane & 31, hi = lane >> 5, th = wid & 1, hr = wid >> 1;
    const int tq = 32 * th + r32;
    const int j0 = MODE == 0 ? 0 : (qb >= 8 ? qb - 8 : 0), nt = qb - j0 + 1;
    LAS float* wsf = (LAS float*)(shm + L_WS) + wid * 64;
    const LAS float* bt = (const LAS float*)(shm + L_BT) + hr * 256;
    const bf16_t* ksrc = Kg + (size_t)lane * 128 + wid * 8;
    const bf16_t* vsrc = Vg + (size_t)(16 * (wid & 3) + (lane >> 2)) * 128 + (wid >> 2) * 32 + (lane & 3) * 8;
    const LAS unsigned char* vp0 = shm + L_V + ((lane >> 4) & 1) * 32 + (lane & 3) * 8 + (4 * hi + ((lane & 15) >> 2)) * 64;
    o[0] = (f32x16){0.f, 0.f, 0.f, 0.f, 0.f, 0.f, 0.f, 0.f, 0.f, 0.f, 0.f, 0.f, 0.f, 0.f, 0.f, 0.f}; o[1] = o[0];
    float M = 0.f, lsum = 0.f;
    bool scaled = false;
#define DMA_TILE(ii) do { const int s_ = ((ii) & (NSTG - 1)) * SLOTB; glds16(ksrc + (size_t)(64 * (j0 + (ii))) * 128, shm + L_K + s_ + wid * 1024); glds16(vsrc + (size_t)(64 * (j0 + (ii))) * 128, shm + L_V + s_ + wid * 1024); } while (0)
#define SCORE(P0, P1, ii) qkt(P0, P1, shm + L_K + ((ii) & (NSTG - 1)) * SLOTB, qr, r32, hi)
#define FINISH(P0, P1, ii) do { const int j = j0 + (ii), dq = qb - j; const bool far = dq >= 3; \
        bool rowsel = true; if (MODE == 0) rowsel = (sel >> j) & 1ull; \
        if (!far) { \
            if (!scaled) { const float fb = __builtin_amdgcn_exp2f(bfar); lsum *= fb; _Pragma("unroll") for (int r = 0; r < 16; ++r) { o[0][r] *= fb; o[1][r] *= fb; } scaled = true; } \
        } else if (MODE == 1 && dq == 8) {                             \
            _Pragma("unroll") for (int r = 0; r < 16; ++r) { const int d0 = 512 + tq - crow(r, hi), d1 = d0 - 32; P0[r] = d0 < 512 ? P0[r] : -INFINITY; P1[r] = d1 < 512 ? P1[r] : -INFINITY; } } \
        if (__any(M != 0.f)) { _Pragma("unroll") for (int r = 0; r < 16; ++r) { P0[r] -= M; P1[r] -= M; } }     \
        float sm = 0.f; \
        _Pragma("unroll") for (int r = 0; r < 16; ++r) { P0[r] = __builtin_amdgcn_exp2f(P0[r]); P1[r] = __builtin_amdgcn_exp2f(P1[r]); sm += P0[r] + P1[r]; } \
        u32x4 pw0, pw1, pw2, pw3; \
        pw0 = (u32x4){cvtpk(P0[0], P0[1]), cvtpk(P0[2], P0[3]), cvtpk(P0[4], P0[5]), cvtpk(P0[6], P0[7])}; \
        pw1 = (u32x4){cvtpk(P0[8], P0[9]), cvtpk(P0[10], P0[11]), cvtpk(P0[12], P0[13]), cvtpk(P0[14], P0[15])}; \
        pw2 = (u32x4){cvtpk(P1[0], P1[1]), cvtpk(P1[2], P1[3]), cvtpk(P1[4], P1[5]), cvtpk(P1[6], P1[7])}; \
        pw3 = (u32x4){cvtpk(P1[8], P1[9]), cvtpk(P1[10], P1[11]), cvtpk(P1[12], P1[13]), cvtpk(P1[14], P1[15])}; \
        if (MODE == 0 && !__all(rowsel)) { const unsigned mk = rowsel ? 0xffffffffu : 0u; pw0 &= mk; pw1 &= mk; pw2 &= mk; pw3 &= mk; sm = rowsel ? sm : 0.f; } \
        lsum += sm; \
        pv(o, vp0 + ((ii) & (NSTG - 1)) * SLOTB, __builtin_bit_cast(bf16x8, pw0), __builtin_bit_cast(bf16x8, pw1), __builtin_bit_cast(bf16x8, pw2), __builtin_bit_cast(bf16x8, pw3)); \
        if (__any(sm > 1.0e12f)) {                                     \
            float big = fmaxf(sm, __shfl_xor(sm, 32)); const float dl = big > 1.0f ? floorf(__builtin_amdgcn_logf(big)) : 0.f; const float f = __builtin_amdgcn_exp2f(-dl); M += dl; \
            lsum *= f; if (hi == 0) wsf[r32] = f; LDS_WAIT(); asm volatile("" ::: "memory"); \
            _Pragma("unroll") for (int r = 0; r < 16; ++r) { const float fr = wsf[crow(r, hi)]; o[0][r] *= fr; o[1][r] *= fr; } \
            LDS_WAIT(); asm volatile("" ::: "memory"); } } while (0)
    DMA_TILE(0); if (nt > 1) DMA_TILE(1); if (nt > 2) DMA_TILE(2);
    for (int i = 0; i < nt; ++i) {
        { const int rem = nt - 1 - i; if (rem >= 2) asm volatile("s_waitcnt vmcnt(4)" ::: "memory"); else if (rem == 1) asm volatile("s_waitcnt vmcnt(2)" ::: "memory"); else asm volatile("s_waitcnt vmcnt(0)" ::: "memory"); }
        __builtin_amdgcn_s_barrier(); asm volatile("" ::: "memory");
        if (i + 3 < nt) DMA_TILE(i + 3);
        f32x16 p0, p1;
        if (qb - (j0 + i) < 3) {
            const LAS float* bl = bt + (191 - 64 * (qb - (j0 + i)) - tq + 4 * hi);
#pragma unroll
            for (int r = 0; r < 16; ++r) { p0[r] = bl[(r & 3) + 8 * (r >> 2)]; p1[r] = bl[32 + (r & 3) + 8 * (r >> 2)]; }
            qkt_acc(p0, p1, shm + L_K + (i & (NSTG - 1)) * SLOTB, qr, r32, hi);
        } else SCORE(p0, p1, i);
        FINISH(p0, p1, i);
    }
#undef STEP
#undef FINISH
#undef SCORE
#undef DMA_TILE
    lsum += __shfl_xor(lsum, 32);
    if (hi == 0) wsf[32 + r32] = lsum;
    LDS_WAIT(); asm volatile("" ::: "memory");
#pragma unroll
    for (int r = 0; r < 16; ++r) { const float li = __builtin_amdgcn_rcpf(fmaxf(wsf[32 + crow(r, hi)], 1e-30f)); o[0][r] *= li; o[1][r] *= li; }
    LDS_WAIT(); asm volatile("" ::: "memory");
    __syncthreads();
}
__device__ __forceinline__ void cmp_branch(f32x16 (&o)[2], LAS unsigned char* shm, const bf16x8 (&qr)[4], const bf16_t* Kg, const bf16_t* Vg, int qb, float bfar, int wid, int lane) {
    const int r32 = lane & 31, hi = lane >> 5, th = wid & 1, hr = wid >> 1, tid = threadIdx.x;
    const int tq = 32 * th + r32;
    const int nkt = (4 * qb + 3 + 63) >> 6;
    LAS float* wsf = (LAS float*)(shm + L_WS) + wid * 64;
    const LAS float* bt = (const LAS float*)(shm + L_BT) + hr * 256;
    LAS unsigned* imp = (LAS unsigned*)(shm + C_IMP);
    const LAS float* btc = (const LAS float*)(shm + C_BT) + hr * 128 + 1;
    const bf16_t* ksrc = Kg + (size_t)lane * 64 + wid * 8;
    const bf16_t* vsrc = Vg + (size_t)(16 * (wid & 3) + (lane >> 2)) * 64 + (wid >> 2) * 32 + (lane & 3) * 8;
    const LAS unsigned char* vp0 = shm + C_V + ((lane >> 4) & 1) * 32 + (lane & 3) * 8 + (4 * hi + ((lane & 15) >> 2)) * 64;
    for (int kt = 0; kt < nkt; ++kt) { glds16(ksrc + (size_t)(64 * kt) * 64, shm + C_K + kt * SLOTB + wid * 1024); glds16(vsrc + (size_t)(64 * kt) * 64, shm + C_V + kt * SLOTB + wid * 1024); }
    for (int e = tid; e < 64 * IMPP; e += 512) imp[e] = 0u;
    o[0] = (f32x16){0.f, 0.f, 0.f, 0.f, 0.f, 0.f, 0.f, 0.f, 0.f, 0.f, 0.f, 0.f, 0.f, 0.f, 0.f, 0.f}; o[1] = o[0];
    VM_WAIT(); __syncthreads();
    float mrun = -1e30f, lrun = 0.f;
#define CMP_SCORES(kt) \
        f32x16 p0, p1; \
        if (64 * qb - 31 - 1024 * (kt) - 1008 >= 113) qkt(p0, p1, shm + C_K + (kt) * SLOTB, qr, r32, hi);     \
        else { const int dl = 64 * qb + tq - 31 - 1024 * (kt) - 64 * hi; \
            _Pragma("unroll") for (int r = 0; r < 16; ++r) { const int d0 = dl - 16 * ((r & 3) + 8 * (r >> 2)), d1 = d0 - 512; \
                p0[r] = btc[min(max(d0, -1), 113)]; p1[r] = btc[min(max(d1, -1), 113)]; } \
            qkt_acc(p0, p1, shm + C_K + (kt) * SLOTB, qr, r32, hi); }
    for (int kt = 0; kt < nkt; ++kt) {
        CMP_SCORES(kt)
        float sm = 0.f;
#pragma unroll
        for (int r = 0; r < 16; ++r) sm += __builtin_amdgcn_exp2f(p0[r]) + __builtin_amdgcn_exp2f(p1[r]);
        lrun += sm;
    }
    lrun += __shfl_xor(lrun, 32); mrun = 0.f;
    if (__any(!(lrun < 1.0e30f) || (lrun < 1.0e-30f && 64 * qb + tq >= 31))) {
    mrun = -1e30f; lrun = 0.f;
    for (int kt = 0; kt < nkt; ++kt) {
        CMP_SCORES(kt)
        float mx = mrun;
#pragma unroll
        for (int r = 0; r < 16; ++r) mx = fmaxf(mx, fmaxf(p0[r], p1[r]));
        mx = fmaxf(mx, __shfl_xor(mx, 32));
        float sm = 0.f;
#pragma unroll
        for (int r = 0; r < 16; ++r) sm += __builtin_amdgcn_exp2f(p0[r] - mx) + __builtin_amdgcn_exp2f(p1[r] - mx);
        sm += __shfl_xor(sm, 32);
        lrun = lrun * __builtin_amdgcn_exp2f(mrun - mx) + sm; mrun = mx;
    }
    }
    const float invl = 1.0f / fmaxf(lrun, 1e-30f), invf = invl * 67108864.0f;
    const bool shifted = __any(mrun != 0.f);
    for (int kt = 0; kt < nkt; ++kt) {
        CMP_SCORES(kt)
#pragma unroll
        for (int r = 0; r < 16; ++r) { p0[r] = __builtin_amdgcn_exp2f(shifted ? p0[r] - mrun : p0[r]); p1[r] = __builtin_amdgcn_exp2f(shifted ? p1[r] - mrun : p1[r]); }
        LAS unsigned* ir = imp + tq * IMPP + 64 * kt;
#pragma unroll
        for (int r = 0; r < 16; ++r) { __hip_atomic_fetch_add(ir + crow(r, hi), (unsigned)(p0[r] * invf + 0.5f), __ATOMIC_RELAXED, __HIP_MEMORY_SCOPE_WORKGROUP); __hip_atomic_fetch_add(ir + 32 + crow(r, hi), (unsigned)(p1[r] * invf + 0.5f), __ATOMIC_RELAXED, __HIP_MEMORY_SCOPE_WORKGROUP); }
        u32x4 pw0, pw1, pw2, pw3;
        pw0 = (u32x4){cvtpk(p0[0], p0[1]), cvtpk(p0[2], p0[3]), cvtpk(p0[4], p0[5]), cvtpk(p0[6], p0[7])};
        pw1 = (u32x4){cvtpk(p0[8], p0[9]), cvtpk(p0[10], p0[11]), cvtpk(p0[12], p0[13]), cvtpk(p0[14], p0[15])};
        pw2 = (u32x4){cvtpk(p1[0], p1[1]), cvtpk(p1[2], p1[3]), cvtpk(p1[4], p1[5]), cvtpk(p1[6], p1[7])};
        pw3 = (u32x4){cvtpk(p1[8], p1[9]), cvtpk(p1[10], p1[11]), cvtpk(p1[12], p1[13]), cvtpk(p1[14], p1[15])};
        pv(o, vp0 + kt * SLOTB, __builtin_bit_cast(bf16x8, pw0), __builtin_bit_cast(bf16x8, pw1), __builtin_bit_cast(bf16x8, pw2), __builtin_bit_cast(bf16x8, pw3));
    }
#undef CMP_SCORES
    if (hi == 0) wsf[r32] = invl;
    LDS_WAIT(); asm volatile("" ::: "memory");
#pragma unroll
    for (int r = 0; r < 16; ++r) { const float li = wsf[crow(r, hi)]; o[0][r] *= li; o[1][r] *= li; }
    LDS_WAIT(); asm volatile("" ::: "memory");
    __syncthreads();
    {   const int j = lane, cur = qb;
        const bool forced = (j == 0) || (j == cur) || (j == cur - 1), valid = j <= cur;
#pragma unroll 1
        for (int u = 0; u < 8; u += 4) {
            unsigned key[4], T[4];
#pragma unroll
            for (int v = 0; v < 4; ++v) { const LAS unsigned* ip = imp + (8 * wid + u + v) * IMPP + 4 * j;
                const unsigned sc0 = (j > 0 ? ip[-1] : 0u) + 2u * ip[0] + 2u * ip[1] + 2u * ip[2] + ip[3];
                key[v] = valid ? (forced ? 0xffffffffu : sc0 + 1u) : 0u; T[v] = 0u; }
#define BIS_STEP(BM) do { unsigned c0, c1, c2, c3, n0, n1, n2, n3; unsigned long long m0, m1, m2, m3; \
                asm volatile("s_or_b32 %[c0], %[t0], %[bm]\n\ts_or_b32 %[c1], %[t1], %[bm]\n\ts_or_b32 %[c2], %[t2], %[bm]\n\ts_or_b32 %[c3], %[t3], %[bm]\n\t" \
                             "v_cmp_le_u32_e64 %[m0], %[c0], %[k0]\n\tv_cmp_le_u32_e64 %[m1], %[c1], %[k1]\n\tv_cmp_le_u32_e64 %[m2], %[c2], %[k2]\n\tv_cmp_le_u32_e64 %[m3], %[c3], %[k3]\n\t" \
                             "s_bcnt1_i32_b64 %[n0], %[m0]\n\ts_bcnt1_i32_b64 %[n1], %[m1]\n\ts_bcnt1_i32_b64 %[n2], %[m2]\n\ts_bcnt1_i32_b64 %[n3], %[m3]\n\t" \
                             "s_cmp_ge_u32 %[n0], 16\n\ts_cselect_b32 %[t0], %[c0], %[t0]\n\ts_cmp_ge_u32 %[n1], 16\n\ts_cselect_b32 %[t1], %[c1], %[t1]\n\t" \
                             "s_cmp_ge_u32 %[n2], 16\n\ts_cselect_b32 %[t2], %[c2], %[t2]\n\ts_cmp_ge_u32 %[n3], 16\n\ts_cselect_b32 %[t3], %[c3], %[t3]" \
                             : [t0] "+s"(T[0]), [t1] "+s"(T[1]), [t2] "+s"(T[2]), [t3] "+s"(T[3]), [c0] "=&s"(c0), [c1] "=&s"(c1), [c2] "=&s"(c2), [c3] "=&s"(c3), \
                               [m0] "=&s"(m0), [m1] "=&s"(m1), [m2] "=&s"(m2), [m3] "=&s"(m3), [n0] "=&s"(n0), [n1] "=&s"(n1), [n2] "=&s"(n2), [n3] "=&s"(n3) \
                             : [k0] "v"(key[0]), [k1] "v"(key[1]), [k2] "v"(key[2]), [k3] "v"(key[3]), [bm] "n"(BM) : "scc"); } while (0)
#define BIS_4(B3) do { BIS_STEP(1u << (B3)); BIS_STEP(1u << ((B3) - 1)); BIS_STEP(1u << ((B3) - 2)); BIS_STEP(1u << ((B3) - 3)); } while (0)
#define BIS_FIN() (__builtin_popcountll(__ballot(key[0] >= T[0])) == 16 && __builtin_popcountll(__ballot(key[1] >= T[1])) == 16 && __builtin_popcountll(__ballot(key[2] >= T[2])) == 16 && __builtin_popcountll(__ballot(key[3] >= T[3])) == 16)
            do { BIS_4(31); if (BIS_FIN()) break; BIS_4(27); if (BIS_FIN()) break; BIS_4(23); if (BIS_FIN()) break; BIS_4(19); if (BIS_FIN()) break;
                 BIS_4(15); if (BIS_FIN()) break; BIS_4(11); if (BIS_FIN()) break; BIS_4(7); if (BIS_FIN()) break; BIS_4(3); } while (0);
#undef BIS_FIN
#undef BIS_4
#undef BIS_STEP
#pragma unroll
            for (int v = 0; v < 4; ++v) {
                const unsigned long long gtm = __ballot(key[v] > T[v]), eqm = __ballot(key[v] == T[v]);
                const int need = 16 - (int)__builtin_popcountll(gtm);
                const int eqrank = (int)__builtin_amdgcn_mbcnt_hi((unsigned)(eqm >> 32), __builtin_amdgcn_mbcnt_lo((unsigned)eqm, 0u));
                const unsigned long long msk = __ballot(valid && (key[v] > T[v] || (key[v] == T[v] && eqrank < need)));
                if (lane == 0) ((LAS unsigned long long*)(shm + L_SEL))[8 * wid + u + v] = msk; } }
    }
    LDS_WAIT(); asm volatile("" ::: "memory");
    __syncthreads();
}
}

__device__ __forceinline__ void phase_attn(const Args& a, LAS unsigned char* lds, int bid, int nb) {
    using namespace att;
    const int tid = threadIdx.x, lane = tid & 63, wid = __builtin_amdgcn_readfirstlane(tid >> 6);
    const int r32 = lane & 31, hi = lane >> 5, th = wid & 1, hr = wid >> 1;
    const bf16_t* Q = (const bf16_t*)(a.ws + WS_Q); const bf16_t* VSN = (const bf16_t*)(a.ws + WS_VSN); const bf16_t* VWN = (const bf16_t*)(a.ws + WS_VWN);
    const bf16_t* KSN = (const bf16_t*)(a.ws + WS_KSN); const bf16_t* KWN = (const bf16_t*)(a.ws + WS_KWN);
    const bf16_t* KCB = (const bf16_t*)(a.ws + WS_KCB); const bf16_t* VCB = (const bf16_t*)(a.ws + WS_VCB); bf16_t* OA = (bf16_t*)(a.ws + WS_OA);
    const float* GT = (const float*)(a.ws + WS_GT);
    const float* relb = a.in[I_RELB];
    LAS unsigned char* shm = lds;
    for (int it = bid; it < 1024; it += nb) {
        const int c = it & 255, k = it >> 8, x = c >> 4, bg = c & 15;
        const int qb = (k == 0) ? 63 - x : (k == 1) ? 32 + x : (k == 2) ? 31 - x : x;
        const int b = bg >> 1, g = bg & 1, h = g * 4 + hr;
        for (int e = tid; e < 1024; e += 512) { const int hh = e >> 8, d = 191 - (e & 255); ((LAS float*)(shm + L_BT))[e] = d < 0 ? -INFINITY : relb[t5_bucket(d) * 8 + g * 4 + hh] * LOG2E; }
        const float bfar = relb[31 * 8 + h] * LOG2E;
        __syncthreads();
        for (int e = tid; e < 768; e += 512) { const int tk = e / 12, c12 = e % 12; ((LAS float*)(shm + C_GT))[e] = GT[((size_t)b * SEQ + 64 * qb + tk) * 24 + g * 12 + c12]; }
        { const int hh = tid >> 7, e = tid & 127, d = e - 1; ((LAS float*)(shm + C_BT))[tid] = d < 0 ? -INFINITY : (relb[t5_bucket(min(d, 113)) * 8 + g * 4 + hh] - relb[31 * 8 + g * 4 + hh]) * LOG2E; }
        const int t = 64 * qb + 32 * th + r32; const size_t m = (size_t)b * SEQ + t;
        bf16x8 qr[4];
#pragma unroll
        for (int d0 = 0; d0 < 4; ++d0) qr[d0] = *(const bf16x8*)(Q + m * 512 + h * 64 + hi * 8 + d0 * 16);
        __syncthreads();
        f32x16 acc[2];
#define GATE_ACC(O, K, FIRST) do { const LAS float* gp_ = (const LAS float*)(shm + C_GT) + (32 * th + 4 * hi) * 12 + hr * 3 + (K); \
            _Pragma("unroll") for (int r = 0; r < 16; ++r) { const float gk = gp_[((r & 3) + 8 * (r >> 2)) * 12]; \
            if (FIRST) { acc[0][r] = gk * O[0][r]; acc[1][r] = gk * O[1][r]; } else { acc[0][r] += gk * O[0][r]; acc[1][r] += gk * O[1][r]; } } } while (0)
        LAS float* park = (LAS float*)(shm + C_IMP) + wid * 2048 + lane;
        { f32x16 oc[2]; cmp_branch(oc, shm, qr, KCB + (size_t)bg * 256 * 64, VCB + (size_t)bg * 256 * 64, qb, bfar, wid, lane); GATE_ACC(oc, 0, true);
#pragma unroll
          for (int r = 0; r < 16; ++r) { park[r * 64] = acc[0][r]; park[(16 + r) * 64] = acc[1][r]; } }
        const unsigned long long sel = ((const LAS unsigned long long*)(shm + L_SEL))[32 * th + r32];
        { f32x16 os[2]; branch<0>(os, shm, qr, KSN + (size_t)b * SEQ * 128 + g * 64, VSN + (size_t)b * SEQ * 128 + g * 64, qb, sel, bfar, wid, lane);
#pragma unroll
          for (int r = 0; r < 16; ++r) { acc[0][r] = park[r * 64]; acc[1][r] = park[(16 + r) * 64]; }
          GATE_ACC(os, 1, false);
#pragma unroll
          for (int r = 0; r < 16; ++r) { park[r * 64] = acc[0][r]; park[(16 + r) * 64] = acc[1][r]; } }
        { f32x16 ow[2]; branch<1>(ow, shm, qr, KWN + (size_t)b * SEQ * 128 + g * 64, VWN + (size_t)b * SEQ * 128 + g * 64, qb, sel, bfar, wid, lane);
#pragma unroll
          for (int r = 0; r < 16; ++r) { acc[0][r] = park[r * 64]; acc[1][r] = park[(16 + r) * 64]; }
          GATE_ACC(ow, 2, false); }
#undef GATE_ACC
#pragma unroll
        for (int r = 0; r < 16; ++r) { const size_t mm = (size_t)b * SEQ + 64 * qb + 32 * th + crow(r, hi);
#pragma unroll
            for (int d0 = 0; d0 < 2; ++d0) OA[mm * 512 + h * 64 + 32 * d0 + r32] = (bf16_t)(cvtpk(acc[d0][r], 0.f) & 0xffffu); }
    }
}
namespace rk {
constexpr int PITCH = 144;
constexpr int SLOT = 64 * PITCH;
constexpr size_t RS_MP = 40 * MiB, RS_NN = 72 * MiB, RS_RH = 104 * MiB, RS_Y0 = 136 * MiB, RS_GCB = 168 * MiB;
constexpr size_t WS_W2T = 38 * MiB, WS_A2T = WS_W2T + 65536, WS_G2T = WS_A2T + 65536;
__device__ __forceinline__ int crow(int r, int hi) { return (r & 3) + 8 * (r >> 2) + 4 * hi; }
__device__ __forceinline__ unsigned cvtpk(float lo, float hi) { typedef float f2_ __attribute__((ext_vector_type(2))); typedef __bf16 b2_ __attribute__((ext_vector_type(2))); const f2_ v = {lo, hi}; const b2_ b = __builtin_convertvector(v, b2_); return __builtin_bit_cast(unsigned, b); }
__device__ __forceinline__ float fexp(float x) { return __builtin_amdgcn_exp2f(x * 1.4426950408889634f); }
__device__ __forceinline__ float ftanh(float x) { const float e = __builtin_amdgcn_exp2f(x * 2.8853900817779268f); return 1.0f - 2.0f * __builtin_amdgcn_rcpf(e + 1.0f); }
__device__ __forceinline__ float fsoftplus(float x) { return x > 20.f ? x : 0.6931471805599453f * __builtin_amdgcn_logf(1.0f + __builtin_amdgcn_exp2f(x * 1.4426950408889634f)); }
__device__ __forceinline__ float fsigm(float x) { return __builtin_amdgcn_rcpf(1.0f + __builtin_amdgcn_exp2f(-x * 1.4426950408889634f)); }
__device__ __forceinline__ unsigned cvt1(float x) { return cvtpk(x, 0.f) & 0xffffu; }
__device__ __forceinline__ f32x16 zero16() { return (f32x16){0.f, 0.f, 0.f, 0.f, 0.f, 0.f, 0.f, 0.f, 0.f, 0.f, 0.f, 0.f, 0.f, 0.f, 0.f, 0.f}; }
__device__ __forceinline__ void tile_nt(f32x16& acc, const LAS unsigned char* XA, int ta, const LAS unsigned char* YB, int tb, int r32, int hi) {
    const LAS unsigned char* pa = XA + (32 * ta + r32) * PITCH + 16 * hi; const LAS unsigned char* pb = YB + (32 * tb + r32) * PITCH + 16 * hi;
    bf16x8 fa[4], fb[4];
#pragma unroll
    for (int ks = 0; ks < 4; ++ks) { fa[ks] = *(const LAS bf16x8*)(pa + 32 * ks); fb[ks] = *(const LAS bf16x8*)(pb + 32 * ks); }
    __builtin_amdgcn_sched_barrier(0);
#pragma unroll
    for (int ks = 0; ks < 4; ++ks) acc = __builtin_amdgcn_mfma_f32_32x32x16_bf16(fa[ks], fb[ks], acc, 0, 0, 0);
}
__device__ __forceinline__ void wr_t(LAS unsigned char* D, const f32x16& acc, int ta, int tb, int r32, int hi) {
#pragma unroll
    for (int q = 0; q < 4; ++q) { u32x2 w; w.x = cvtpk(acc[4 * q], acc[4 * q + 1]); w.y = cvtpk(acc[4 * q + 2], acc[4 * q + 3]);
        *(LAS u32x2*)(D + (32 * tb + r32) * PITCH + (32 * ta + 8 * q + 4 * hi) * 2) = w; }
}
__device__ __forceinline__ void wr_d(LAS unsigned char* D, const f32x16& acc, int ta, int tb, int r32, int hi) {
#pragma unroll
    for (int r = 0; r < 16; ++r) *(LAS bf16_t*)(D + (32 * ta + crow(r, hi)) * PITCH + (32 * tb + r32) * 2) = (bf16_t)cvt1(acc[r]);
}
}

__device__ __forceinline__ void rwkv_pass1(const Args& a, LAS unsigned char* lds, int bid, int nb) {
    using namespace rk;
    const int tid = threadIdx.x, lane = tid & 63, wid = __builtin_amdgcn_readfirstlane(tid >> 6), r32 = lane & 31, hi = lane >> 5;
    const bf16_t* RW = (const bf16_t*)(a.ws + WS_RW); const float* mu = a.in[I_MU];
    const bf16_t* W2T = (const bf16_t*)(a.ws + WS_W2T); const bf16_t* A2T = (const bf16_t*)(a.ws + WS_A2T);
#define SL(k) (lds + (k) * SLOT)
    LAS float* WP = (LAS float*)(lds + 8 * SLOT);
    LAS float* AP = (LAS float*)(lds + 8 * SLOT + 17408);
    LAS float* CL = (LAS float*)(lds + 8 * SLOT + 2 * 17408);
    LAS float* SEG = CL + 64 * 68; LAS float* CLAST = SEG + 8 * 68;
    const int tj = tid >> 3, jb = (tid & 7) * 8;
    const int tile = wid & 3, ta = tile >> 1, tb = tile & 1, grp = wid >> 2;
#define LBAR() do { asm volatile("s_waitcnt lgkmcnt(0)" ::: "memory"); __builtin_amdgcn_s_barrier(); asm volatile("" ::: "memory"); } while (0)
    u32x4 fa0, fa1, fb0, fb1, fr0, fr1, fk0, fk1, fv0, fv1;
#define LOAD_RAW(itx) do { const int c_ = (itx) & 63, h_ = ((itx) >> 6) & 7, b_ = (itx) >> 9; const size_t mr_ = (size_t)b_ * SEQ + 64 * c_ + (tid >> 3); const bool hp_ = (64 * c_ + (tid >> 3)) > 0; \
        const bf16_t* r1_ = RW + mr_ * 1792 + 1536 + (tid & 7) * 16; const bf16_t* r3_ = RW + mr_ * 1792 + h_ * 64 + (tid & 7) * 8; const u32x4 z_ = (u32x4){0u, 0u, 0u, 0u}; \
        fa0 = *(const u32x4*)r1_; fa1 = *(const u32x4*)(r1_ + 8); fb0 = hp_ ? *(const u32x4*)(r1_ - 1792) : z_; fb1 = hp_ ? *(const u32x4*)(r1_ - 1792 + 8) : z_; \
        fr0 = *(const u32x4*)r3_; fk0 = *(const u32x4*)(r3_ + 512); fv0 = *(const u32x4*)(r3_ + 1024); \
        fr1 = hp_ ? *(const u32x4*)(r3_ - 1792) : z_; fk1 = hp_ ? *(const u32x4*)(r3_ - 1792 + 512) : z_; fv1 = hp_ ? *(const u32x4*)(r3_ - 1792 + 1024) : z_; } while (0)
    const f32x4 m0_ = *(const f32x4*)(mu + 1536 + (tid & 7) * 16), m1_ = *(const f32x4*)(mu + 1536 + (tid & 7) * 16 + 4), m2_ = *(const f32x4*)(mu + 1536 + (tid & 7) * 16 + 8), m3_ = *(const f32x4*)(mu + 1536 + (tid & 7) * 16 + 12);
    if (bid < 4096) LOAD_RAW(bid);
    for (int it = bid; it < 4096; it += nb) {
        const int c = it & 63, h = (it >> 6) & 7, b = it >> 9; const int t0 = 64 * c; const size_t m0 = (size_t)b * SEQ + t0;
        {   const int t = tid >> 3, c0 = (tid & 7) * 16; const int col = 1536 + c0; const size_t m = m0 + t;
            const u32x4 p0 = fa0, p1 = fa1, s0 = fb0, s1 = fb1; (void)m;
            float x[16]; const unsigned pw[8] = {p0.x, p0.y, p0.z, p0.w, p1.x, p1.y, p1.z, p1.w}, sw[8] = {s0.x, s0.y, s0.z, s0.w, s1.x, s1.y, s1.z, s1.w};
            const float mv[16] = {m0_.x, m0_.y, m0_.z, m0_.w, m1_.x, m1_.y, m1_.z, m1_.w, m2_.x, m2_.y, m2_.z, m2_.w, m3_.x, m3_.y, m3_.z, m3_.w};
#pragma unroll
            for (int e = 0; e < 8; ++e) { const float pl_ = bflo(pw[e]), ph_ = bfhi(pw[e]); x[2 * e] = pl_ + (bflo(sw[e]) - pl_) * mv[2 * e]; x[2 * e + 1] = ph_ + (bfhi(sw[e]) - ph_) * mv[2 * e + 1]; }
            if (c0 < 64) {
#pragma unroll
                for (int e = 0; e < 16; ++e) x[e] = ftanh(x[e]); }
            LAS unsigned char* dst = (c0 < 64 ? SL(14) : SL(15)) + t * PITCH + (c0 & 63) * 2;
            *(LAS u32x4*)dst = (u32x4){cvtpk(x[0], x[1]), cvtpk(x[2], x[3]), cvtpk(x[4], x[5]), cvtpk(x[6], x[7])};
            *(LAS u32x4*)(dst + 16) = (u32x4){cvtpk(x[8], x[9]), cvtpk(x[10], x[11]), cvtpk(x[12], x[13]), cvtpk(x[14], x[15])};
        }
        bf16x8 wf[4];
        {   const bf16_t* WT = (grp == 0 ? W2T : A2T) + (size_t)(h * 64 + 32 * ta + r32) * 64 + 8 * hi;
#pragma unroll
            for (int ks = 0; ks < 4; ++ks) wf[ks] = *(const bf16x8*)(WT + 16 * ks); }
        LBAR();
        {   const LAS unsigned char* pb = (grp == 0 ? SL(14) : SL(15)) + (32 * tb + r32) * PITCH + 16 * hi;
            f32x16 acc = zero16(); bf16x8 xf_[4];
#pragma unroll
            for (int ks = 0; ks < 4; ++ks) xf_[ks] = *(const LAS bf16x8*)(pb + 32 * ks);
            __builtin_amdgcn_sched_barrier(0);
#pragma unroll
            for (int ks = 0; ks < 4; ++ks) acc = __builtin_amdgcn_mfma_f32_32x32x16_bf16(wf[ks], xf_[ks], acc, 0, 0, 0);
            LAS float* D = grp == 0 ? WP : AP;
#pragma unroll
            for (int q = 0; q < 4; ++q) *(LAS f32x4*)(D + (32 * tb + r32) * 68 + 32 * ta + 8 * q + 4 * hi) = (f32x4){acc[4 * q], acc[4 * q + 1], acc[4 * q + 2], acc[4 * q + 3]};
        }
        f32x4 pq[16];
        {   const int hj = h * 64 + jb;
#pragma unroll
            for (int q = 0; q < 3; ++q) { pq[2 * q] = *(const f32x4*)(mu + q * 512 + hj); pq[2 * q + 1] = *(const f32x4*)(mu + q * 512 + hj + 4); }
            pq[6] = *(const f32x4*)(a.in[I_W0] + hj); pq[7] = *(const f32x4*)(a.in[I_W0] + hj + 4); pq[8] = *(const f32x4*)(a.in[I_A0] + hj); pq[9] = *(const f32x4*)(a.in[I_A0] + hj + 4);
            pq[10] = *(const f32x4*)(a.in[I_KK] + hj); pq[11] = *(const f32x4*)(a.in[I_KK] + hj + 4); pq[12] = *(const f32x4*)(a.in[I_KA] + hj); pq[13] = *(const f32x4*)(a.in[I_KA] + hj + 4);
            pq[14] = *(const f32x4*)(a.in[I_RK] + hj); pq[15] = *(const f32x4*)(a.in[I_RK] + hj + 4); }
        LBAR();
        float rr[8], kp[8], av[8], bv[8], lw[8];
        {   const size_t m = m0 + tj; const int hj = h * 64 + jb; const bool hasp = (t0 + tj) > 0;
            float x3[3][8];
#pragma unroll
            for (int q = 0; q < 3; ++q) { const int col = q * 512 + hj; const u32x4 p = q == 0 ? fr0 : q == 1 ? fk0 : fv0; const u32x4 s = q == 0 ? fr1 : q == 1 ? fk1 : fv1; (void)m; (void)hasp;
                const unsigned pw[4] = {p.x, p.y, p.z, p.w}, sw[4] = {s.x, s.y, s.z, s.w}; const f32x4 ma_ = pq[2 * q], mb_ = pq[2 * q + 1]; (void)col; const float mv[8] = {ma_.x, ma_.y, ma_.z, ma_.w, mb_.x, mb_.y, mb_.z, mb_.w};
#pragma unroll
                for (int e = 0; e < 4; ++e) { const float pl_ = bflo(pw[e]), ph_ = bfhi(pw[e]); x3[q][2 * e] = pl_ + (bflo(sw[e]) - pl_) * mv[2 * e]; x3[q][2 * e + 1] = ph_ + (bfhi(sw[e]) - ph_) * mv[2 * e + 1]; } }
            const f32x4 wp0 = *(const LAS f32x4*)(WP + tj * 68 + jb), wp1 = *(const LAS f32x4*)(WP + tj * 68 + jb + 4), ap0 = *(const LAS f32x4*)(AP + tj * 68 + jb), ap1 = *(const LAS f32x4*)(AP + tj * 68 + jb + 4);
            const float wpre[8] = {wp0.x, wp0.y, wp0.z, wp0.w, wp1.x, wp1.y, wp1.z, wp1.w}, apre[8] = {ap0.x, ap0.y, ap0.z, ap0.w, ap1.x, ap1.y, ap1.z, ap1.w};
            float ssq = 0.f, bon = 0.f, kkr[8];
#define LD8(arr, name) const f32x4 name##a_ = pq[arr], name##b_ = pq[arr + 1]; const float name[8] = {name##a_.x, name##a_.y, name##a_.z, name##a_.w, name##b_.x, name##b_.y, name##b_.z, name##b_.w}
            LD8(6, pw0); LD8(8, pa0); LD8(10, pkk); LD8(12, pka); LD8(14, prk);
#undef LD8
#pragma unroll
            for (int e = 0; e < 8; ++e) {
                const float wl = -fsoftplus(-(pw0[e] + wpre[e])) - 0.5f; lw[e] = -fexp(wl);
                const float aa = fsigm(pa0[e] + apre[e]);
                const float r = x3[0][e], k = x3[1][e]; *(LAS bf16_t*)(SL(7) + (jb + e) * PITCH + tj * 2) = (bf16_t)cvt1(x3[2][e]); rr[e] = r;
                kkr[e] = k * pkk[e]; ssq += kkr[e] * kkr[e];
                kp[e] = k * (1.0f + (aa - 1.0f) * pka[e]); bon += r * kp[e] * prk[e]; av[e] = aa;
            }
            ssq += __shfl_xor(ssq, 1); ssq += __shfl_xor(ssq, 2); ssq += __shfl_xor(ssq, 4);
            bon += __shfl_xor(bon, 1); bon += __shfl_xor(bon, 2); bon += __shfl_xor(bon, 4);
            const float inv = 1.0f / fmaxf(sqrtf(ssq), 1e-12f);
#pragma unroll
            for (int e = 0; e < 8; ++e) { const float kk = kkr[e] * inv; bv[e] = kk * av[e]; av[e] = -kk; }
            if ((tid & 7) == 0) ((float*)(a.ws + RS_GCB))[(size_t)it * 128 + 64 + tj] = bon;
            *(LAS f32x4*)(WP + tj * 68 + jb) = (f32x4){lw[0], lw[1], lw[2], lw[3]}; *(LAS f32x4*)(WP + tj * 68 + jb + 4) = (f32x4){lw[4], lw[5], lw[6], lw[7]};
        }
        LBAR();
        {   const int j = tid & 63, sg = tid >> 6; float run = 0.f;
#pragma unroll
            for (int u = 0; u < 8; ++u) { run += WP[(8 * sg + u) * 68 + j]; CL[(8 * sg + u) * 68 + j] = run; }
            SEG[sg * 68 + j] = run;
        }
        LBAR();
        {   const int j = tid & 63, sg = tid >> 6; float off = 0.f;
            for (int s = 0; s < sg; ++s) off += SEG[s * 68 + j];
#pragma unroll
            for (int u = 0; u < 8; ++u) CL[(8 * sg + u) * 68 + j] += off;
            if (sg == 7) CLAST[j] = off + SEG[7 * 68 + j];
        }
        LBAR();
        {   const f32x4 c0 = *(const LAS f32x4*)(CL + tj * 68 + jb), c1 = *(const LAS f32x4*)(CL + tj * 68 + jb + 4), e0 = *(const LAS f32x4*)(CLAST + jb), e1 = *(const LAS f32x4*)(CLAST + jb + 4);
            const float cl[8] = {c0.x, c0.y, c0.z, c0.w, c1.x, c1.y, c1.z, c1.w}, ce[8] = {e0.x, e0.y, e0.z, e0.w, e1.x, e1.y, e1.z, e1.w};
            float At[8], Rt[8], Bt[8], Kt[8], Bc[8], Kc[8];
#pragma unroll
            for (int e = 0; e < 8; ++e) { const float G = fexp(cl[e]), Gm1 = fexp(cl[e] - lw[e]), iG = fexp(-cl[e]), Gr = fexp(ce[e] - cl[e]);
                At[e] = av[e] * Gm1; Rt[e] = rr[e] * G; Bt[e] = bv[e] * iG; Kt[e] = kp[e] * iG; Bc[e] = bv[e] * Gr; Kc[e] = kp[e] * Gr; }
#define PK8(v) (u32x4){cvtpk(v[0], v[1]), cvtpk(v[2], v[3]), cvtpk(v[4], v[5]), cvtpk(v[6], v[7])}
            *(LAS u32x4*)(SL(0) + tj * PITCH + jb * 2) = PK8(At); *(LAS u32x4*)(SL(4) + tj * PITCH + jb * 2) = PK8(Rt);
            *(LAS u32x4*)(SL(1) + tj * PITCH + jb * 2) = PK8(Bt); *(LAS u32x4*)(SL(2) + tj * PITCH + jb * 2) = PK8(Kt);
#undef PK8
#pragma unroll
            for (int e = 0; e < 8; ++e) { *(LAS bf16_t*)(SL(3) + (jb + e) * PITCH + tj * 2) = (bf16_t)cvt1(At[e]); *(LAS bf16_t*)(SL(5) + (jb + e) * PITCH + tj * 2) = (bf16_t)cvt1(Bc[e]);
                *(LAS bf16_t*)(SL(6) + (jb + e) * PITCH + tj * 2) = (bf16_t)cvt1(Kc[e]); }
            if (tj == 0) { float* gc = (float*)(a.ws + RS_GCB) + (size_t)it * 128 + jb;
#pragma unroll
                for (int e = 0; e < 8; ++e) gc[e] = fexp(ce[e]); }
        }
        LBAR();
        if (it + nb < 4096) LOAD_RAW(it + nb);
        {   f32x16 acc = zero16(), acc2 = zero16();
            tile_nt(acc, grp == 0 ? SL(1) : SL(2), ta, SL(0), tb, r32, hi);
            tile_nt(acc2, grp == 0 ? SL(1) : SL(2), ta, SL(4), tb, r32, hi);
            const int tt = 32 * tb + r32;
#pragma unroll
            for (int r = 0; r < 16; ++r) { const int s = 32 * ta + crow(r, hi); acc[r] = s < tt ? acc[r] : 0.f; acc2[r] = s <= tt ? acc2[r] : 0.f; }
            if (grp == 0) { wr_t(SL(8), acc, ta, tb, r32, hi); wr_d(SL(9), acc, ta, tb, r32, hi);
#pragma unroll
                for (int r = 0; r < 16; ++r) acc[r] += (32 * ta + crow(r, hi) == tt) ? 1.0f : 0.f;
                wr_t(SL(13), acc, ta, tb, r32, hi); wr_t(SL(11), acc2, ta, tb, r32, hi); }
            else { wr_t(SL(10), acc, ta, tb, r32, hi); wr_t(SL(12), acc2, ta, tb, r32, hi); }
        }
        LBAR();
        {   f32x16 acc = zero16();
            if (grp == 0) { tile_nt(acc, SL(9), ta, SL(8), tb, r32, hi); wr_t(SL(0), acc, ta, tb, r32, hi); wr_d(SL(1), acc, ta, tb, r32, hi); }
            else { tile_nt(acc, SL(10), ta, SL(7), tb, r32, hi); wr_t(SL(14), acc, ta, tb, r32, hi); }
        }
        LBAR();
#pragma unroll
        for (int k = 1; k <= 3; ++k) {
            const int qr = (k & 1) ? 0 : 8, qt = qr + 1, qr2 = (k & 1) ? 8 : 0, qt2 = qr2 + 1, tr_ = (k & 1) ? 13 : 2, tr2 = (k & 1) ? 2 : 13;
            f32x16 acc = zero16();
            if (grp == 0) { if (k < 3) { tile_nt(acc, SL(qt), ta, SL(qr), tb, r32, hi); wr_t(SL(qr2), acc, ta, tb, r32, hi); wr_d(SL(qt2), acc, ta, tb, r32, hi); } }
            else { tile_nt(acc, SL(qt), ta, SL(tr_), tb, r32, hi);
#pragma unroll
                for (int q = 0; q < 4; ++q) { const u32x2 o = *(const LAS u32x2*)(SL(tr_) + (32 * tb + r32) * PITCH + (32 * ta + 8 * q + 4 * hi) * 2);
                    acc[4 * q] += bflo(o.x); acc[4 * q + 1] += bfhi(o.x); acc[4 * q + 2] += bflo(o.y); acc[4 * q + 3] += bfhi(o.y); }
                wr_t(SL(tr2), acc, ta, tb, r32, hi); }
            LBAR();
        }
        {   f32x16 acc = zero16();
            if (grp == 0) { tile_nt(acc, SL(2), ta, SL(3), tb, r32, hi); wr_t(SL(10), acc, ta, tb, r32, hi); }
            else { tile_nt(acc, SL(2), ta, SL(14), tb, r32, hi); wr_t(SL(15), acc, ta, tb, r32, hi); }
        }
        LBAR();
        {   unsigned char* ws = a.ws;
            if (grp == 0) {
                f32x16 acc = zero16(); tile_nt(acc, SL(10), ta, SL(11), tb, r32, hi);
                bf16_t* RH = (bf16_t*)(ws + RS_RH) + (size_t)it * 4096;
#pragma unroll
                for (int q = 0; q < 4; ++q) { const int t = 32 * tb + r32, j = 32 * ta + 8 * q + 4 * hi; const u32x2 o = *(const LAS u32x2*)(SL(4) + t * PITCH + j * 2);
                    u32x2 w; w.x = cvtpk(acc[4 * q] + bflo(o.x), acc[4 * q + 1] + bfhi(o.x)); w.y = cvtpk(acc[4 * q + 2] + bflo(o.y), acc[4 * q + 3] + bfhi(o.y)); *(u32x2*)(RH + t * 64 + j) = w; }
                f32x16 y = zero16(); tile_nt(y, SL(15), ta, SL(11), tb, r32, hi); tile_nt(y, SL(7), ta, SL(12), tb, r32, hi);
                bf16_t* Y0 = (bf16_t*)(ws + RS_Y0) + (size_t)it * 4096 + (tile * 64 + lane) * 16;
                *(u32x4*)Y0 = (u32x4){cvtpk(y[0], y[1]), cvtpk(y[2], y[3]), cvtpk(y[4], y[5]), cvtpk(y[6], y[7])}; *(u32x4*)(Y0 + 8) = (u32x4){cvtpk(y[8], y[9]), cvtpk(y[10], y[11]), cvtpk(y[12], y[13]), cvtpk(y[14], y[15])};
            } else {
                f32x16 acc = zero16(); tile_nt(acc, SL(10), ta, SL(5), tb, r32, hi);
                bf16_t* MP = (bf16_t*)(ws + RS_MP) + (size_t)it * 4096;
#pragma unroll
                for (int q = 0; q < 4; ++q) { const int j = 32 * tb + r32, j2 = 32 * ta + 8 * q + 4 * hi; u32x2 w; w.x = cvtpk(acc[4 * q], acc[4 * q + 1]); w.y = cvtpk(acc[4 * q + 2], acc[4 * q + 3]); *(u32x2*)(MP + j * 64 + j2) = w; }
                f32x16 n = zero16(); tile_nt(n, SL(5), ta, SL(15), tb, r32, hi); tile_nt(n, SL(6), ta, SL(7), tb, r32, hi);
                bf16_t* NN = (bf16_t*)(ws + RS_NN) + (size_t)it * 4096 + (tile * 64 + lane) * 16;
                *(u32x4*)NN = (u32x4){cvtpk(n[0], n[1]), cvtpk(n[2], n[3]), cvtpk(n[4], n[5]), cvtpk(n[6], n[7])}; *(u32x4*)(NN + 8) = (u32x4){cvtpk(n[8], n[9]), cvtpk(n[10], n[11]), cvtpk(n[12], n[13]), cvtpk(n[14], n[15])};
            }
        }
        LBAR();
    }
#undef SL
#undef LOAD_RAW
#undef LBAR
}

__device__ __forceinline__ void rwkv_pass2(const Args& a, LAS unsigned char* lds, int bid, int nb) {
    using namespace rk;
    const int tid = threadIdx.x, lane = tid & 63, wid = __builtin_amdgcn_readfirstlane(tid >> 6), r32 = lane & 31, hi = lane >> 5;
    const int ta = (wid & 3) >> 1, tb = wid & 1;
    for (int bh = bid; bh < 64; bh += nb) {
        __syncthreads();
        for (int e = tid; e < 2 * SLOT / 4; e += 512) ((LAS unsigned*)lds)[e] = 0u;
        __syncthreads();
        f32x16 st = zero16();
        if (wid < 4) {
            const bf16_t* MPb = (const bf16_t*)(a.ws + RS_MP) + (size_t)bh * 64 * 4096 + (32 * ta + r32) * 64 + 8 * hi;
            const float* gcb = (const float*)(a.ws + RS_GCB) + (size_t)bh * 64 * 128 + 32 * ta + 4 * hi;
            const bf16_t* NNb = (const bf16_t*)(a.ws + RS_NN) + (size_t)bh * 64 * 4096 + ((ta * 2 + tb) * 64 + lane) * 16;
            bf16x8 mfA[4], mfB[4], mfC[4]; f32x4 gA[4], gB[4], gC[4]; u32x4 nA0, nA1, nB0, nB1, nC0, nC1;
#define P2_LD(mf, g, n0, n1, cc) { const int c_ = (cc) < 62 ? (cc) : 62; \
                _Pragma("unroll") for (int ks = 0; ks < 4; ++ks) mf[ks] = *(const bf16x8*)(MPb + (size_t)c_ * 4096 + 16 * ks); \
                _Pragma("unroll") for (int q = 0; q < 4; ++q) g[q] = *(const f32x4*)(gcb + (size_t)c_ * 128 + 8 * q); \
                n0 = *(const u32x4*)(NNb + (size_t)c_ * 4096); n1 = *(const u32x4*)(NNb + (size_t)c_ * 4096 + 8); }
#define P2_STEP(mf, g, n0, n1, cc) { const int c_ = (cc); \
                const unsigned nw[8] = {n0.x, n0.y, n0.z, n0.w, n1.x, n1.y, n1.z, n1.w}; \
                _Pragma("unroll") for (int q = 0; q < 4; ++q) { \
                    st[4 * q] = st[4 * q] * g[q].x + bflo(nw[2 * q]); st[4 * q + 1] = st[4 * q + 1] * g[q].y + bfhi(nw[2 * q]); st[4 * q + 2] = st[4 * q + 2] * g[q].z + bflo(nw[2 * q + 1]); st[4 * q + 3] = st[4 * q + 3] * g[q].w + bfhi(nw[2 * q + 1]); } \
                const LAS unsigned char* pb = lds + (c_ & 1) * SLOT + (32 * tb + r32) * PITCH + 16 * hi;          \
                { const bf16x8 sf0_ = *(const LAS bf16x8*)(pb), sf1_ = *(const LAS bf16x8*)(pb + 32), sf2_ = *(const LAS bf16x8*)(pb + 64), sf3_ = *(const LAS bf16x8*)(pb + 96);     \
                  __builtin_amdgcn_sched_barrier(0); \
                  f32x16 s2_ = __builtin_amdgcn_mfma_f32_32x32x16_bf16(mf[2], sf2_, zero16(), 0, 0, 0);     \
                  st = __builtin_amdgcn_mfma_f32_32x32x16_bf16(mf[0], sf0_, st, 0, 0, 0); s2_ = __builtin_amdgcn_mfma_f32_32x32x16_bf16(mf[3], sf3_, s2_, 0, 0, 0); \
                  st = __builtin_amdgcn_mfma_f32_32x32x16_bf16(mf[1], sf1_, st, 0, 0, 0); _Pragma("unroll") for (int r_ = 0; r_ < 16; ++r_) st[r_] += s2_[r_]; } \
                  \
                LAS unsigned char* Sn = lds + ((c_ + 1) & 1) * SLOT; bf16_t* SG = (bf16_t*)(a.ws + RS_MP) + ((size_t)bh * 64 + c_) * 4096; \
                asm volatile("s_waitcnt lgkmcnt(0)" ::: "memory"); \
                __builtin_amdgcn_s_barrier(); asm volatile("" ::: "memory");    \
                _Pragma("unroll") for (int q = 0; q < 4; ++q) { u32x2 w; w.x = cvtpk(st[4 * q], st[4 * q + 1]); w.y = cvtpk(st[4 * q + 2], st[4 * q + 3]); \
                    const int i = 32 * tb + r32, j = 32 * ta + 8 * q + 4 * hi; \
                    *(LAS u32x2*)(Sn + i * PITCH + j * 2) = w; *(u32x2*)(SG + i * 64 + j) = w; } \
                asm volatile("s_waitcnt lgkmcnt(0)" ::: "memory"); \
                __builtin_amdgcn_s_barrier(); asm volatile("" ::: "memory"); }
            P2_LD(mfA, gA, nA0, nA1, 0) P2_LD(mfB, gB, nB0, nB1, 1)
#pragma unroll 1
            for (int c = 0; c < 63; c += 3) {
                P2_LD(mfC, gC, nC0, nC1, c + 2) P2_STEP(mfA, gA, nA0, nA1, c)
                P2_LD(mfA, gA, nA0, nA1, c + 3) P2_STEP(mfB, gB, nB0, nB1, c + 1)
                P2_LD(mfB, gB, nB0, nB1, c + 4) P2_STEP(mfC, gC, nC0, nC1, c + 2)
            }
#undef P2_LD
#undef P2_STEP
        } else {
            for (int c = 0; c < 63; ++c) { asm volatile("" ::: "memory"); __builtin_amdgcn_s_barrier(); asm volatile("" ::: "memory"); __builtin_amdgcn_s_barrier(); asm volatile("" ::: "memory"); }
        }
    }
}

__device__ __forceinline__ void rwkv_pass3(const Args& a, LAS unsigned char* lds, int bid, int nb) {
    using namespace rk;
    const int tid = threadIdx.x, lane = tid & 63, wid = tid >> 6, r32 = lane & 31, hi = lane >> 5;
    LAS unsigned char* vb = lds + wid * (72 * PITCH);
    const bf16_t* RW = (const bf16_t*)(a.ws + WS_RW); const float* mu = a.in[I_MU]; bf16_t* OB = (bf16_t*)(a.ws + WS_OB);
    const bf16_t* G2T = (const bf16_t*)(a.ws + WS_G2T);
    for (int it = bid * 8 + wid; it < 4096; it += nb * 8) {
        const int c = it & 63, h = (it >> 6) & 7, b = it >> 9;
        {
            const bf16_t* vsrc = RW + ((size_t)b * SEQ + 64 * c - 1 + (lane >> 3)) * 1792 + 1024 + h * 64 + (lane & 7) * 8;
#pragma unroll
            for (int k = 0; k < 9; ++k) { u32x4 w = (u32x4){0u, 0u, 0u, 0u}; if (c > 0 || k > 0 || (lane >> 3) > 0) w = *(const u32x4*)(vsrc + (size_t)(8 * k) * 1792);
                *(LAS u32x4*)(vb + (8 * k + (lane >> 3)) * PITCH + (lane & 7) * 16) = w; }
        }
        asm volatile("s_waitcnt lgkmcnt(0)" ::: "memory");
#pragma unroll 1
        for (int tbr = 0; tbr < 2; ++tbr) { const int tb = 1 - tbr;
            f32x16 y[2], g[2];
#pragma unroll
            for (int ia = 0; ia < 2; ++ia) { const bf16_t* Y0 = (const bf16_t*)(a.ws + RS_Y0) + (size_t)it * 4096 + ((ia * 2 + tb) * 64 + lane) * 16;
                const u32x4 v0 = *(const u32x4*)Y0, v1 = *(const u32x4*)(Y0 + 8); const unsigned w[8] = {v0.x, v0.y, v0.z, v0.w, v1.x, v1.y, v1.z, v1.w};
#pragma unroll
                for (int e = 0; e < 8; ++e) { y[ia][2 * e] = bflo(w[e]); y[ia][2 * e + 1] = bfhi(w[e]); }
                g[ia] = zero16(); }
            if (c > 0) {
                const bf16_t* S0 = (const bf16_t*)(a.ws + RS_MP) + (size_t)(it - 1) * 4096; const bf16_t* RH = (const bf16_t*)(a.ws + RS_RH) + (size_t)it * 4096 + (32 * tb + r32) * 64 + 8 * hi;
                bf16x8 rf[4], sf[2][4];
#pragma unroll
                for (int ks = 0; ks < 4; ++ks) { rf[ks] = *(const bf16x8*)(RH + 16 * ks);
#pragma unroll
                    for (int ia = 0; ia < 2; ++ia) sf[ia][ks] = *(const bf16x8*)(S0 + (32 * ia + r32) * 64 + 8 * hi + 16 * ks); }
#pragma unroll
                for (int ks = 0; ks < 4; ++ks)
#pragma unroll
                    for (int ia = 0; ia < 2; ++ia) y[ia] = __builtin_amdgcn_mfma_f32_32x32x16_bf16(sf[ia][ks], rf[ks], y[ia], 0, 0, 0);
            }
            const int t = 64 * c + 32 * tb + r32; const size_t m = (size_t)b * SEQ + t;
#pragma unroll 4
            for (int ks = 0; ks < 8; ++ks) {
                const int col = 1664 + 16 * ks + 8 * hi; const f32x4 ma_ = *(const f32x4*)(mu + col), mb_ = *(const f32x4*)(mu + col + 4); const float mv[8] = {ma_.x, ma_.y, ma_.z, ma_.w, mb_.x, mb_.y, mb_.z, mb_.w};
                const u32x4 p = *(const u32x4*)(RW + m * 1792 + col); u32x4 s = (u32x4){0u, 0u, 0u, 0u}; if (t > 0) s = *(const u32x4*)(RW + (m - 1) * 1792 + col);
                const unsigned pw[4] = {p.x, p.y, p.z, p.w}, sw[4] = {s.x, s.y, s.z, s.w}; float x[8];
#pragma unroll
                for (int e = 0; e < 4; ++e) { const float pl_ = bflo(pw[e]), ph_ = bfhi(pw[e]); x[2 * e] = fsigm(pl_ + (bflo(sw[e]) - pl_) * mv[2 * e]); x[2 * e + 1] = fsigm(ph_ + (bfhi(sw[e]) - ph_) * mv[2 * e + 1]); }
                const u32x4 xw = (u32x4){cvtpk(x[0], x[1]), cvtpk(x[2], x[3]), cvtpk(x[4], x[5]), cvtpk(x[6], x[7])}; const bf16x8 xf = __builtin_bit_cast(bf16x8, xw);
#pragma unroll
                for (int ia = 0; ia < 2; ++ia) g[ia] = __builtin_amdgcn_mfma_f32_32x32x16_bf16(*(const bf16x8*)(G2T + (size_t)(h * 64 + 32 * ia + r32) * 128 + 16 * ks + 8 * hi), xf, g[ia], 0, 0, 0);
            }
            float s = 0.f;
#pragma unroll
            for (int ia = 0; ia < 2; ++ia)
#pragma unroll
                for (int r = 0; r < 16; ++r) s += y[ia][r];
            s += __shfl_xor(s, 32); const float mean = s * (1.f / 64.f); float q = 0.f;
#pragma unroll
            for (int ia = 0; ia < 2; ++ia)
#pragma unroll
                for (int r = 0; r < 16; ++r) { y[ia][r] -= mean; q += y[ia][r] * y[ia][r]; }
            q += __shfl_xor(q, 32); const float rstd = rsqrtf(q * (1.f / 64.f) + GN_EPS);
            const float bon = ((const float*)(a.ws + RS_GCB))[(size_t)it * 128 + 64 + 32 * tb + r32];
            LAS unsigned char* rowc = vb + (32 * tb + r32 + 1) * PITCH;
            f32x4 nmq = *(const f32x4*)(mu + 1024 + h * 64 + 4 * hi), nlg = *(const f32x4*)(a.in[I_LNG] + h * 64 + 4 * hi), nlb = *(const f32x4*)(a.in[I_LNB] + h * 64 + 4 * hi);
#pragma unroll
            for (int ia = 0; ia < 2; ++ia)
#pragma unroll
                for (int qd = 0; qd < 4; ++qd) { const int i0 = 32 * ia + 8 * qd + 4 * hi;
                    const u32x2 p = *(const LAS u32x2*)(rowc + i0 * 2), sp = *(const LAS u32x2*)(rowc - PITCH + i0 * 2);
                    const float pv[4] = {bflo(p.x), bfhi(p.x), bflo(p.y), bfhi(p.y)}, sv[4] = {bflo(sp.x), bfhi(sp.x), bflo(sp.y), bfhi(sp.y)};
                    float o[4]; const f32x4 mq_ = nmq, lg_ = nlg, lb_ = nlb;
                    if (ia * 4 + qd < 7) { const int i1 = 32 * ((ia * 4 + qd + 1) >> 2) + 8 * ((ia * 4 + qd + 1) & 3) + 4 * hi; nmq = *(const f32x4*)(mu + 1024 + h * 64 + i1); nlg = *(const f32x4*)(a.in[I_LNG] + h * 64 + i1); nlb = *(const f32x4*)(a.in[I_LNB] + h * 64 + i1); }
#pragma unroll
                    for (int e = 0; e < 4; ++e) { const float v = pv[e] + (sv[e] - pv[e]) * mq_[e];
                        o[e] = (y[ia][4 * qd + e] * rstd * lg_[e] + lb_[e] + bon * v) * g[ia][4 * qd + e]; }
                    u32x2 w; w.x = cvtpk(o[0], o[1]); w.y = cvtpk(o[2], o[3]);
                    asm volatile("s_waitcnt lgkmcnt(0)" ::: "memory");
                    *(LAS u32x2*)(rowc + i0 * 2) = w; }
        }
        asm volatile("s_waitcnt lgkmcnt(0)" ::: "memory");
        {
            bf16_t* odst = OB + ((size_t)b * SEQ + 64 * c + (lane >> 3)) * 512 + h * 64 + (lane & 7) * 8;
#pragma unroll
            for (int k = 0; k < 8; ++k) *(u32x4*)(odst + (size_t)(8 * k) * 512) = *(const LAS u32x4*)(vb + (8 * k + (lane >> 3) + 1) * PITCH + (lane & 7) * 16);
        }
        asm volatile("s_waitcnt lgkmcnt(0)" ::: "memory");
    }
}
__device__ __forceinline__ void phase_convfix(const Args& a, int bid, int nb) {
    const float* U4 = (const float*)(a.ws + WS_U4); bf16_t* ACT = (bf16_t*)(a.ws + WS_ACT);
    const float* cw = a.in[I_CW]; const float* cb = a.in[I_CB];
    const int total = 256 * 2816;
    for (int e0 = bid * 512 + threadIdx.x; e0 < total; e0 += 3 * nb * 512) {
        float u0[3][2], u1[3][2], pm2[3][2], pm1[3][2], w0[3][2], w1[3][2], w2[3][2], bb[3][2];
#pragma unroll
        for (int q = 0; q < 3; ++q) { const int e = e0 + q * nb * 512; const bool ok = e < total; const int ee = ok ? e : 0;
            const int blk = ee / 2816, c = ee % 2816, tc = (c >> 7) * 256 + (c & 127); const bool first = (blk & 31) == 0; const int pb = first ? blk : blk - 1;
#pragma unroll
            for (int bj = 0; bj < 2; ++bj) { const int oc = bj * 2816 + c, tcc = tc + bj * 128;
                u0[q][bj] = U4[((size_t)blk * 4 + 0) * 5632 + tcc]; u1[q][bj] = U4[((size_t)blk * 4 + 1) * 5632 + tcc];
                const float a2 = U4[((size_t)pb * 4 + 2) * 5632 + tcc], a1 = U4[((size_t)pb * 4 + 3) * 5632 + tcc]; pm2[q][bj] = first ? 0.f : a2; pm1[q][bj] = first ? 0.f : a1;
                w0[q][bj] = cw[oc]; w1[q][bj] = cw[5632 + oc]; w2[q][bj] = cw[2 * 5632 + oc]; bb[q][bj] = cb[oc]; } }
#pragma unroll
        for (int q = 0; q < 3; ++q) { const int e = e0 + q * nb * 512; if (e < total) { const int blk = e / 2816, c = e % 2816;
            float cc[2][2];
#pragma unroll
            for (int bj = 0; bj < 2; ++bj) { cc[0][bj] = bb[q][bj] + w0[q][bj] * pm2[q][bj] + w1[q][bj] * pm1[q][bj] + w2[q][bj] * u0[q][bj];
                cc[1][bj] = bb[q][bj] + w0[q][bj] * pm1[q][bj] + w1[q][bj] * u0[q][bj] + w2[q][bj] * u1[q][bj]; }
#pragma unroll
            for (int r = 0; r < 2; ++r) { const float gt = cc[r][1]; ACT[(((size_t)(blk >> 1) * 44 + (c >> 6)) * 256 + (blk & 1) * 128 + r) * 64 + (c & 63)] = (bf16_t)f2bf(gt * sigmoidf_(gt) * cc[r][0]); } } }
    }
}

typedef GAS unsigned gu32;
#define RLX_AGENT __ATOMIC_RELAXED, __HIP_MEMORY_SCOPE_AGENT
#define XB_TMO      128
#define XB_XCNT(j)  (256  + 64 * (j))
#define XB_XSUB(j)  (1280 + 64 * (j))
#define XB_XGEN(j)  (2304 + 64 * (j))
#define XB_TOP      3328
#define XB_TOPGEN   3392
#define XCD_BAR_WORDS 3456
#define XB_SPIN_CAP (1u << 18)

__device__ __forceinline__ unsigned xb_ld(unsigned* p)              { return __hip_atomic_load(p, __ATOMIC_RELAXED, __HIP_MEMORY_SCOPE_AGENT); }
__device__ __forceinline__ unsigned xb_add(unsigned* p, unsigned v) { return __hip_atomic_fetch_add(p, v, __ATOMIC_RELAXED, __HIP_MEMORY_SCOPE_AGENT); }
__device__ __forceinline__ unsigned xb_xcc_id() { return (unsigned)__builtin_amdgcn_s_getreg((3 << 11) | 20) & 0xFu; }
#define XB_SPIN(cond, bar) do { unsigned _sp = 0; while (cond) { __builtin_amdgcn_s_sleep(1); \
    if ((++_sp & 255u) == 0u) { if (xb_ld(&(bar)[XB_TMO])) break; if (_sp > XB_SPIN_CAP) { atomicAdd(&(bar)[XB_TMO], 1u); break; } } } } while (0)

struct XcdBarrier {
    unsigned* bar; unsigned x;
    volatile LAS unsigned* st;
};

__device__ __forceinline__ XcdBarrier xcd_barrier_post(unsigned* bar, volatile LAS unsigned* st) {
    XcdBarrier b; b.bar = bar; b.x = xb_xcc_id(); b.st = st;
    if (threadIdx.x == 0) (void)xb_add(&bar[XB_XCNT(b.x)], 1u);
    return b;
}
__device__ __forceinline__ void xcd_barrier_complete(unsigned* bar, unsigned x, unsigned& nloc, unsigned& nx) {
    const unsigned G = gridDim.x * gridDim.y * gridDim.z;
    unsigned sum, cnt, mine, sp = 0u;
    for (;;) {
        sum = 0u; cnt = 0u; mine = 0u;
#pragma unroll
        for (unsigned j = 0; j < 16; ++j) { const unsigned c = xb_ld(&bar[XB_XCNT(j)]); sum += c; cnt += (c > 0u) ? 1u : 0u; mine = (j == x) ? c : mine; }
        if (sum == G) break;
        __builtin_amdgcn_s_sleep(1);
        if ((++sp & 255u) == 0u) { if (xb_ld(&bar[XB_TMO])) break; if (sp > XB_SPIN_CAP) { atomicAdd(&bar[XB_TMO], 1u); break; } }
    }
    nloc = mine > 0u ? mine : 1u; nx = cnt > 0u ? cnt : 1u;
}

__device__ __forceinline__ void xcd_barrier(const XcdBarrier& b) {
    asm volatile("s_waitcnt vmcnt(0)" ::: "memory");
    __syncthreads();
    if (threadIdx.x == 0) {
        unsigned* bar = b.bar;
        __builtin_amdgcn_s_waitcnt(0);
        unsigned nloc = b.st[0], nx = b.st[1];
        if (nloc == 0u) { xcd_barrier_complete(bar, b.x, nloc, nx); b.st[0] = nloc; b.st[1] = nx; }
        const unsigned old = xb_add(&bar[XB_XSUB(b.x)], 1u);
        const unsigned gen = old / nloc;
        if (old + 1u == (gen + 1u) * nloc) {
            __builtin_amdgcn_fence(__ATOMIC_RELEASE, "agent");
            asm volatile("s_waitcnt vmcnt(0)" ::: "memory");
            const unsigned og = xb_add(&bar[XB_TOP], 1u);
            const unsigned tg = og / nx;
            if (og + 1u == (tg + 1u) * nx) xb_add(&bar[XB_TOPGEN], 1u);
            else XB_SPIN(xb_ld(&bar[XB_TOPGEN]) == tg, bar);
            __builtin_amdgcn_fence(__ATOMIC_ACQUIRE, "agent");
            xb_add(&bar[XB_XGEN(b.x)], 1u);
            asm volatile("s_waitcnt vmcnt(0)" ::: "memory");
        } else {
            XB_SPIN(xb_ld(&bar[XB_XGEN(b.x)]) == gen, bar);
            __builtin_amdgcn_fence(__ATOMIC_ACQUIRE, "agent");
            asm volatile("s_waitcnt vmcnt(0)" ::: "memory");
        }
    }
    __syncthreads();
}

constexpr int N_PHASES = 17;
__global__ void __launch_bounds__(512, 2) mega(Args args) {
    extern __shared__ __attribute__((aligned(16))) unsigned char lds_raw[];
    LAS unsigned char* lds = (LAS unsigned char*)lds_raw;
    const int bid = blockIdx.x, nb = gridDim.x;
    unsigned char* ws = args.ws;
    volatile LAS unsigned* MISC = (volatile LAS unsigned*)(lds + 147456);
    if (threadIdx.x < 16) MISC[threadIdx.x] = 0u;
    __syncthreads();
    XcdBarrier xbar = xcd_barrier_post((unsigned*)(ws + WS_CTL) + 4096, MISC + 8);
#define GRID_SYNC() xcd_barrier(xbar)
#ifndef ONLY_PHASE
#define ONLY_PHASE -1
#endif
#define IN(k) ((ONLY_PHASE < 0 || ONLY_PHASE == (k)) && args.ph_lo <= (k) && (k) < args.ph_hi)
#ifndef REP_PHASE
#define REP_PHASE -1
#endif
#ifndef REP_N
#define REP_N 2
#endif
#define SEAM(k) do { if (args.ph_lo <= (k) && (k) + 1 < args.ph_hi) GRID_SYNC(); } while (0)
#define PHASE(k, ...) do { if (IN(k)) { for (int rep_ = 0; rep_ < (REP_PHASE == (k) ? REP_N : 1); ++rep_) { if (rep_) GRID_SYNC(); __VA_ARGS__ } } } while (0)
    PHASE(0, phase_prologue(args, lds, bid, nb);); SEAM(0);
    PHASE(1, { pg8::Gemm g{(const bf16_t*)(ws + WS_H), (const bf16_t*)(ws + WS_WIN), NT, NPROJ, 1024}; pg8::StaticOrder S; S.init(NT, NPROJ, nb, bid);
        { LAS f32x4* pl = (LAS f32x4*)(lds + 131072); const int t = threadIdx.x; pl[t] = ((const f32x4*)args.in[I_PEK])[t]; pl[512 + t] = ((const f32x4*)args.in[I_PEV])[t]; __syncthreads(); }
        pg8::EpiProj E{ws, args.in[I_QNG], args.in[I_KNG], (const LAS float*)(lds + 131072)};
        pg8::gemm_phase<pg8::EpiProj, pg8::StaticOrder, PG8_ALIGN, PG8_SP2>(lds, g, S, E); });
      SEAM(2);
    PHASE(3, {
        if (bid < 64) {
            const int tile = bid & 31, kh = bid >> 5, isv = tile >> 4;
            pg8::Gemm g{(const bf16_t*)(ws + (isv ? WS_FV : WS_FK)) + 1024 * kh, (const bf16_t*)(ws + (isv ? WS_WC1V : WS_WC1K)) + 1024 * kh, CMPROWS, 256, 1024, 2048};
            pg8::StaticOrder S; S.init(CMPROWS, 256, nb, tile & 15);
            if (kh) { pg8::EpiPartial E{ws, isv}; pg8::gemm_phase<pg8::EpiPartial, pg8::StaticOrder, false, PG8_SP2>(lds, g, S, E); }
            else { pg8::EpiCompress E{(const bf16_t*)(ws + WS_WC2T + (isv ? 32768 : 0)), (bf16_t*)(ws + (isv ? WS_VCB : WS_KCB)), isv ? nullptr : args.in[I_KNG], ws};
                   pg8::gemm_phase<pg8::EpiCompress, pg8::StaticOrder, false, PG8_SP2>(lds, g, S, E); } }
        else { if (bid == 64) { const int it = threadIdx.x >> 6, ln = threadIdx.x & 63;
                for (int k = 0; k < 4; ++k) { const int q = it * 4 + k; ((bf16_t*)(ws + ((q & 1) ? WS_VCB : WS_KCB)))[((size_t)(q >> 1) * 256 + 255) * 64 + ln] = 0; } }
            gates_items(args, (bid - 64) * 8 + (threadIdx.x >> 6), (nb - 64) * 8, threadIdx.x & 63); }
    });   SEAM(5);
    PHASE(6, phase_attn(args, lds, bid, nb);); SEAM(6);
    PHASE(7, rwkv_pass1(args, lds, bid, nb);); SEAM(7);
    PHASE(8, { if (bid < 64) rwkv_pass2(args, lds, bid, nb); else if (nb > 64) prologue_late_items(args, (LAS float*)(lds + (threadIdx.x >> 6) * 16384), (bid - 64) * 8 + (threadIdx.x >> 6), (nb - 64) * 8, threadIdx.x & 63); else {} if (nb <= 64) prologue_late_items(args, (LAS float*)(lds + (threadIdx.x >> 6) * 16384), bid * 8 + (threadIdx.x >> 6), nb * 8, threadIdx.x & 63); }); SEAM(8);
    PHASE(9, rwkv_pass3(args, lds, bid, nb);); SEAM(9);
    for (int rep8_ = 0; rep8_ < (REP_PHASE == 10 ? REP_N : 1); ++rep8_) {
    if (rep8_) GRID_SYNC();
    PHASE(10, { pg8::Gemm g{(const bf16_t*)(ws + WS_OA), (const bf16_t*)(ws + WS_WPA), NT, 1024, 512}; pg8::StaticOrder S; S.init(NT, 1024, nb, bid);
        pg8::EpiMerge<0> E{(const bf16_t*)(ws + WS_GA), (bf16_t*)(ws + WS_MRG)}; pg8::gemm_phase<pg8::EpiMerge<0>, pg8::StaticOrder, PG8_ALIGN, PG8_SP2>(lds, g, S, E); });
    PHASE(11, { pg8::Gemm g{(const bf16_t*)(ws + WS_OB), (const bf16_t*)(ws + WS_WPB), NT, 1024, 512}; pg8::StaticOrder S; S.init(NT, 1024, nb, bid);
        pg8::EpiMerge<1> E{(const bf16_t*)(ws + WS_GB), (bf16_t*)(ws + WS_MRG)}; pg8::gemm_phase<pg8::EpiMerge<1>, pg8::StaticOrder, PG8_ALIGN, PG8_SP2>(lds, g, S, E); });
    }
    SEAM(11);
    PHASE(12, { pg8::Gemm g{(const bf16_t*)(ws + WS_MRG), (const bf16_t*)(ws + WS_WOUT), NT, 1024, 1024}; pg8::StaticOrder S; S.init(NT, 1024, nb, bid);
        pg8::EpiResidNorm E{args.in[I_X], args.out, (bf16_t*)(ws + WS_H), (float*)(ws + WS_PS)}; pg8::gemm_phase<pg8::EpiResidNorm, pg8::StaticOrder, PG8_ALIGN, PG8_SP2>(lds, g, S, E); }); SEAM(12);
    PHASE(14, { pg8::Gemm g{(const bf16_t*)(ws + WS_H), (const bf16_t*)(ws + WS_WUP), NT, DFF2, 1024, 0, 1}; pg8::NormOrder S; S.init(NT, DFF2, nb, bid); S.PS = (const float*)(ws + WS_PS); S.tab = (LAS float*)(lds + 131072); S.last = 0; S.tag0 = -1; S.tag1 = -1;
        if (threadIdx.x < 2) ((LAS int*)(lds + 131072 + 2048))[threadIdx.x] = -1;
        __syncthreads();
        pg8::EpiUpConv E{(bf16_t*)(ws + WS_ACT), (float*)(ws + WS_U4), args.in[I_CW], args.in[I_CB], (const float*)(ws + WS_PS), lds + 131072}; pg8::gemm_phase<pg8::EpiUpConv, pg8::NormOrder, PG8_ALIGN, PG8_SP2>(lds, g, S, E); }); SEAM(14);
    PHASE(15, phase_convfix(args, bid, nb);); SEAM(15);
    PHASE(16, { pg8::Gemm g{(const bf16_t*)(ws + WS_ACT), (const bf16_t*)(ws + WS_WDN), NT, 1024, DFF, 0, 1}; pg8::StaticOrder S; S.init(NT, 1024, nb, bid);
        pg8::EpiResidB E{(const bf16_t*)(ws + WS_H), args.out}; pg8::gemm_phase<pg8::EpiResidB, pg8::StaticOrder, PG8_ALIGN, PG8_SP2>(lds, g, S, E); });
#undef PHASE
#undef IN
#undef SEAM
}

extern "C" void kernel_launch(void* const* d_in, const int* in_sizes, int n_in, void* d_out, int out_size, void* d_ws, size_t ws_size, hipStream_t stream) {
    static int grid = 0;
    if (grid == 0) {
        if (n_in != 31 || out_size != NT * DM || ws_size < WS_END) { fprintf(stderr, "kernel_launch: unexpected problem (n_in %d out %d ws %zu); nothing launched\n", n_in, out_size, ws_size); grid = -1; return; }
        int dev = 0, cus = 0, per_cu = 0;
        (void)hipGetDevice(&dev); (void)hipDeviceGetAttribute(&cus, hipDeviceAttributeMultiprocessorCount, dev);
        if (hipFuncSetAttribute((const void*)mega, hipFuncAttributeMaxDynamicSharedMemorySize, LDS_BYTES) != hipSuccess) { fprintf(stderr, "kernel_launch: hipFuncSetAttribute failed\n"); grid = -1; return; }
        (void)hipOccupancyMaxActiveBlocksPerMultiprocessor(&per_cu, (const void*)mega, 512, LDS_BYTES);
        (void)hipGetLastError();
        if (per_cu < 1) per_cu = 1;
        grid = cus;
        fprintf(stderr, "kernel_launch: cus %d occupancy/cu %d grid %d\n", cus, per_cu, grid);
    }
    if (grid < 0) return;
    Args a{};
    for (int i = 0; i < 31; ++i) a.in[i] = (const float*)d_in[i];
    a.out = (float*)d_out; a.ws = (unsigned char*)d_ws;
    a.ph_lo = 0; a.ph_hi = N_PHASES;
    if (hipMemsetAsync((char*)d_ws + WS_CTL, 0, 65536, stream) != hipSuccess) { fprintf(stderr, "kernel_launch: memset of the barrier words failed\n"); return; }
    hipLaunchKernelGGL(mega, dim3(grid), dim3(512), LDS_BYTES, stream, a);
}
```

Before: 1.805 ms.

## Quantize merge gates to u8, block down-proj weights, restructure attention and RWKV loops

Sigmoid merge gates are now stored as 8-bit values, with the 1/255 scale folded into the transposed projection weights, which halves gate traffic in the merge GEMM epilogues. The down-projection weight is written in a K-blocked layout so B-tile loads are contiguous. Several other changes ride along: the window-attention loop is double-stepped with paired DMA prefetch, the bias table is rebuilt only when the KV group changes, RWKV GroupNorm parameters are read from LDS, the gate MFMA loop is simplified, one grid barrier is replaced by a local sync, and the grid is rounded down to a multiple of 64 CUs. The u8 gates add quantization error, and dropping the grid barrier risks ordering bugs between phases.

New measurement: 1.765 ms. 1.02x faster.

```diff
diff --git a/kernel.hip b/kernel.hip
--- a/kernel.hip
+++ b/kernel.hip
@@ -91,7 +91,7 @@
 __host__ __device__ __forceinline__ int perm32(int rho) { const int n = rho >> 4, i = rho & 15; return 8 * (i >> 2) + 4 * n + (i & 3); }
 
 struct Unit { int pm, pn; };
-struct Gemm { const bf16_t* A; const bf16_t* Bt; int M, N, K; int ld; int ablk; };
+struct Gemm { const bf16_t* A; const bf16_t* Bt; int M, N, K; int ld; int ablk; int bblk; };
 
 struct StaticOrder {
     int nM, nN, nwg, G, c;
@@ -188,10 +188,20 @@
             for (int ai = 0; ai < 2; ++ai)
 #pragma unroll
                 for (int m = 0; m < 4; ++m) { bf16_t* rowp = base + (size_t)(row0 + ai * 64 + m * 16) * ldc + col0;
+                    if (sg) {
+                        unsigned char* rowq = (unsigned char*)base + (size_t)(row0 + ai * 64 + m * 16) * 1024 + col0;
+#pragma unroll
+                        for (int bj = 0; bj < 2; ++bj) { u32x2 w;
+#pragma unroll
+                            for (int n = 0; n < 2; ++n) { const f32x4 v = acc[ai][bj][m][n]; unsigned p = 0u;
+#pragma unroll
+                                for (int e = 0; e < 4; ++e) p = __builtin_amdgcn_cvt_pk_u8_f32(__builtin_amdgcn_rcpf(__builtin_amdgcn_exp2f(-1.4426950408889634f * v[e]) * (1.f / 255.f) + (1.f / 255.f)), e, p);
+                                if (n == 0) w.x = p; else w.y = p; }
+                            *(u32x2*)(rowq + bj * HALF) = w; }
+                    } else {
 #pragma unroll
                     for (int bj = 0; bj < 2; ++bj) { f32x4 v0 = acc[ai][bj][m][0], v1 = acc[ai][bj][m][1];
-                        if (sg) { v0 = sigm4(v0); v1 = sigm4(v1); }
-                        *(u32x4*)(rowp + bj * HALF) = pack8(v0, v1); } }
+                        *(u32x4*)(rowp + bj * HALF) = pack8(v0, v1); } } }
         } else {
             if (wc == 0 && fq < 3) {
 #pragma unroll
@@ -302,22 +312,22 @@
 };
 template <int MODE> struct EpiMerge {
     static constexpr bool PERM = true, AFTER_DRAIN = false;
-    const bf16_t* G; bf16_t* O;
+    const unsigned char* G; bf16_t* O;
     __device__ __forceinline__ void operator()(const f32x4 (&acc)[2][2][4][2], const Unit& u, int wr, int wc, int fr, int fq) const {
         const int row0 = u.pm * BM + wr * 128 + fr, col0 = u.pn * BM + wc * 32 + 8 * fq;
 #pragma unroll
         for (int ai = 0; ai < 2; ++ai) {
-            u32x4 gq[4][2], oq[4][2];
+            u32x2 gq[4][2]; u32x4 oq[4][2];
 #pragma unroll
             for (int m = 0; m < 4; ++m) { const size_t off = (size_t)(row0 + ai * 64 + m * 16) * 1024 + col0;
 #pragma unroll
-                for (int bj = 0; bj < 2; ++bj) { gq[m][bj] = *(const u32x4*)(G + off + bj * HALF); if (MODE == 1) oq[m][bj] = *(const u32x4*)(O + off + bj * HALF); } }
+                for (int bj = 0; bj < 2; ++bj) { gq[m][bj] = *(const u32x2*)(G + off + bj * HALF); if (MODE == 1) oq[m][bj] = *(const u32x4*)(O + off + bj * HALF); } }
 #pragma unroll
             for (int m = 0; m < 4; ++m) { const size_t off = (size_t)(row0 + ai * 64 + m * 16) * 1024 + col0;
 #pragma unroll
-                for (int bj = 0; bj < 2; ++bj) { const u32x4 g = gq[m][bj];
+                for (int bj = 0; bj < 2; ++bj) { const u32x2 g = gq[m][bj];
                     f32x4 v0 = acc[ai][bj][m][0], v1 = acc[ai][bj][m][1];
-                    v0 = v0 * (f32x4){blo(g.x), bhi(g.x), blo(g.y), bhi(g.y)}; v1 = v1 * (f32x4){blo(g.z), bhi(g.z), blo(g.w), bhi(g.w)};
+                    v0 = v0 * (f32x4){(float)(g.x & 255u), (float)((g.x >> 8) & 255u), (float)((g.x >> 16) & 255u), (float)(g.x >> 24)}; v1 = v1 * (f32x4){(float)(g.y & 255u), (float)((g.y >> 8) & 255u), (float)((g.y >> 16) & 255u), (float)(g.y >> 24)};
                     if (MODE == 1) { const u32x4 o = oq[m][bj];
                         v0 = v0 + (f32x4){blo(o.x), bhi(o.x), blo(o.y), bhi(o.y)}; v1 = v1 + (f32x4){blo(o.z), bhi(o.z), blo(o.w), bhi(o.w)}; }
                     *(u32x4*)(O + off + bj * HALF) = pack8(v0, v1); } } }
@@ -485,9 +495,11 @@
     unsigned voffA[2], voffB[2];
 #pragma unroll
     for (int i = 0; i < 2; ++i) { int R, C; stage_rc(tid * 16 + i * 8192, R, C); const int Rb = Epi::PERM ? ((R & ~31) + perm32(R & 31)) : R;
-        voffA[i] = (unsigned)((128 * (R >> 6) + (R & 63)) * (g.ablk ? BK : K) + C) * 2u; voffB[i] = (unsigned)(Rb * K + C) * 2u; }
+        voffA[i] = (unsigned)((128 * (R >> 6) + (R & 63)) * (g.ablk ? BK : K) + C) * 2u; voffB[i] = (unsigned)(Rb * (g.bblk ? BK : K) + C) * 2u; }
     const size_t kstep = (size_t)(BK * 2);
     const size_t hstep = (size_t)HALF * K * 2;
+    const size_t hstepB = (size_t)HALF * (g.bblk ? BK : K) * 2;
+    const size_t kstepB = g.bblk ? (size_t)256 * BK * 2 : kstep;
     const size_t hstepA = (size_t)64 * (g.ablk ? BK : K) * 2;
     const size_t kstepA = g.ablk ? (size_t)256 * BK * 2 : kstep;
     const size_t tstep = 2 * hstep;
@@ -520,16 +532,16 @@
     const char* cA = (const char*)g.A + (size_t)cur.pm * tstep; const char* cB = (const char*)g.Bt + (size_t)cur.pn * tstep;
     S.a_ready(cur);
     if constexpr (SP2) {
-        PG8_STAGE(PG8_SB(0, 0), cB, voffB); PG8_STAGE(PG8_SB(0, 1), cB + hstep, voffB); PG8_STAGE(PG8_SA(0, 0), cA, voffA); PG8_STAGE(PG8_SA(0, 1), cA + hstepA, voffA);
+        PG8_STAGE(PG8_SB(0, 0), cB, voffB); PG8_STAGE(PG8_SB(0, 1), cB + hstepB, voffB); PG8_STAGE(PG8_SA(0, 0), cA, voffA); PG8_STAGE(PG8_SA(0, 1), cA + hstepA, voffA);
         if (wr == 1) PG8_BAR;
         PG8_WAIT_V(2); PG8_BAR;
-        PG8_STAGE(PG8_SB(1, 0), cB + kstep, voffB); PG8_STAGE(PG8_SA(1, 0), cA + kstepA, voffA); PG8_STAGE(PG8_SB(1, 1), cB + hstep + kstep, voffB);
+        PG8_STAGE(PG8_SB(1, 0), cB + kstepB, voffB); PG8_STAGE(PG8_SA(1, 0), cA + kstepA, voffA); PG8_STAGE(PG8_SB(1, 1), cB + hstepB + kstepB, voffB);
         PG8_WAIT_V(6); PG8_BAR;
     } else {
-        PG8_STAGE(PG8_SB(0, 0), cB, voffB); PG8_STAGE(PG8_SA(0, 0), cA, voffA); PG8_STAGE(PG8_SB(0, 1), cB + hstep, voffB); PG8_STAGE(PG8_SA(0, 1), cA + hstepA, voffA);
+        PG8_STAGE(PG8_SB(0, 0), cB, voffB); PG8_STAGE(PG8_SA(0, 0), cA, voffA); PG8_STAGE(PG8_SB(0, 1), cB + hstepB, voffB); PG8_STAGE(PG8_SA(0, 1), cA + hstepA, voffA);
         if (wr == 1) PG8_BAR;
         PG8_WAIT_V(4); PG8_BAR;
-        PG8_STAGE(PG8_SB(1, 0), cB + kstep, voffB); PG8_STAGE(PG8_SA(1, 0), cA + kstepA, voffA); PG8_STAGE(PG8_SB(1, 1), cB + hstep + kstep, voffB);
+        PG8_STAGE(PG8_SB(1, 0), cB + kstepB, voffB); PG8_STAGE(PG8_SA(1, 0), cA + kstepA, voffA); PG8_STAGE(PG8_SB(1, 1), cB + hstepB + kstepB, voffB);
         PG8_WAIT_V(6); PG8_BAR;
     }
     for (;;) {
@@ -538,17 +550,17 @@
         for (int t = 0; t < nt; t += 2) {
             const bool last = (t == nt - 2);
             const char* a1 = cA + (size_t)(t + 1) * kstepA;
-            const char* a2 = last ? nA : cA + (size_t)(t + 2) * kstepA; const char* b2 = last ? nB : cB + (size_t)(t + 2) * kstep;
-            const char* a3 = a2 + kstepA; const char* b3 = b2 + kstep;
+            const char* a2 = last ? nA : cA + (size_t)(t + 2) * kstepA; const char* b2 = last ? nB : cB + (size_t)(t + 2) * kstepB;
+            const char* a3 = a2 + kstepA; const char* b3 = b2 + kstepB;
             if (last && has_next) S.a_ready(nxt);
             if constexpr (SP2) {
             PG8_LDB(B0, 0, 0); PG8_LDB(B1, 0, 1); PG8_SCHED; PG8_LDA(At, 0, 0); PG8_STAGE(PG8_SA(1, 1), a1 + hstepA, voffA);
             PG8_WAIT_V(8); PG8_WAIT_L(0); PG8_BAR; PG8_MMA(0, 0, At, B0); PG8_MMA(0, 1, At, B1); PG8_BAR; PG8_SCHED;
-            PG8_LDA(At, 0, 1); PG8_STAGE(PG8_SB(0, 0), b2, voffB); PG8_STAGE(PG8_SB(0, 1), b2 + hstep, voffB); PG8_STAGE(PG8_SA(0, 0), a2, voffA);
+            PG8_LDA(At, 0, 1); PG8_STAGE(PG8_SB(0, 0), b2, voffB); PG8_STAGE(PG8_SB(0, 1), b2 + hstepB, voffB); PG8_STAGE(PG8_SA(0, 0), a2, voffA);
             PG8_WAIT_V(8); PG8_WAIT_L(0); PG8_BAR; PG8_MMA(1, 0, At, B0); PG8_MMA(1, 1, At, B1); PG8_BAR; PG8_SCHED;
             PG8_LDB(B0, 1, 0); PG8_LDB(B1, 1, 1); PG8_SCHED; PG8_LDA(At, 1, 0); PG8_STAGE(PG8_SA(0, 1), a2 + hstepA, voffA);
             PG8_WAIT_V(8); PG8_WAIT_L(0); PG8_BAR; PG8_MMA(0, 0, At, B0); PG8_MMA(0, 1, At, B1); PG8_BAR; PG8_SCHED;
-            PG8_LDA(At, 1, 1); PG8_STAGE(PG8_SB(1, 0), b3, voffB); PG8_STAGE(PG8_SB(1, 1), b3 + hstep, voffB); PG8_STAGE(PG8_SA(1, 0), a3, voffA);
+            PG8_LDA(At, 1, 1); PG8_STAGE(PG8_SB(1, 0), b3, voffB); PG8_STAGE(PG8_SB(1, 1), b3 + hstepB, voffB); PG8_STAGE(PG8_SA(1, 0), a3, voffA);
             PG8_WAIT_V(8); PG8_WAIT_L(0); PG8_BAR; PG8_MMA(1, 0, At, B0); PG8_MMA(1, 1, At, B1); PG8_BAR; PG8_SCHED;
             } else {
             PG8_LDB(B0, 0, 0); PG8_SCHED; PG8_LDA(At, 0, 0); PG8_STAGE(PG8_SA(1, 1), a1 + hstepA, voffA);
@@ -557,7 +569,7 @@
             PG8_BAR; PG8_WAIT_L(0); PG8_MMA(0, 1, At, B1); PG8_BAR;
             PG8_LDA(At, 0, 1); PG8_STAGE(PG8_SA(0, 0), a2, voffA);
             PG8_BAR; PG8_WAIT_L(0); PG8_MMA(1, 0, At, B0); PG8_BAR; PG8_SCHED;
-            PG8_STAGE(PG8_SB(0, 1), b2 + hstep, voffB);
+            PG8_STAGE(PG8_SB(0, 1), b2 + hstepB, voffB);
             PG8_WAIT_V(6); PG8_BAR; PG8_MMA(1, 1, At, B1); PG8_BAR;
             PG8_LDB(B0, 1, 0); PG8_SCHED; PG8_LDA(At, 1, 0); PG8_STAGE(PG8_SA(0, 1), a2 + hstepA, voffA);
             PG8_WAIT_L(8); PG8_BAR; PG8_WAIT_L(0); PG8_MMA(0, 0, At, B0); PG8_BAR; PG8_SCHED;
@@ -565,7 +577,7 @@
             PG8_BAR; PG8_WAIT_L(0); PG8_MMA(0, 1, At, B1); PG8_BAR;
             PG8_LDA(At, 1, 1); PG8_STAGE(PG8_SA(1, 0), a3, voffA);
             PG8_BAR; PG8_WAIT_L(0); PG8_MMA(1, 0, At, B0); PG8_BAR; PG8_SCHED;
-            PG8_STAGE(PG8_SB(1, 1), b3 + hstep, voffB);
+            PG8_STAGE(PG8_SB(1, 1), b3 + hstepB, voffB);
             PG8_WAIT_V(6); PG8_BAR; PG8_MMA(1, 1, At, B1); PG8_BAR;
             }
         }
@@ -624,7 +636,7 @@
         const int pn = nd >> 8, r = nd & 255; return (r >> 7) * 2816 + pn * 128 + (r & 127); }
     return nd;
 }
-__device__ __forceinline__ void tr_item(const float* W, int Nsrc, bf16_t* WT, int K, LAS float* scr, int kb, int nb, int lane, int mode, const float* rscale = nullptr) {
+__device__ __forceinline__ void tr_item(const float* W, int Nsrc, bf16_t* WT, int K, LAS float* scr, int kb, int nb, int lane, int mode, const float* rscale = nullptr, bool blocked = false, float gsc = 1.f) {
     const int k0 = 64 * kb, n0 = 32 * nb; const int sc = srccol(mode, n0 + (lane & 31));
     const int scc = sc >= 0 ? sc : 0; const float* wp = W + (size_t)(k0 + (lane >> 5)) * Nsrc + scc; float v[32];
 #pragma unroll
@@ -635,13 +647,14 @@
 #pragma unroll
         for (int i = 0; i < 32; ++i) v[i] *= rs[i]; }
 #pragma unroll
-    for (int i = 0; i < 32; ++i) scr[(2 * i + (lane >> 5)) * 33 + (lane & 31)] = sc >= 0 ? v[i] : 0.f;
+    for (int i = 0; i < 32; ++i) scr[(2 * i + (lane >> 5)) * 33 + (lane & 31)] = sc >= 0 ? v[i] * gsc : 0.f;
     LDS_WAIT(); asm volatile("" ::: "memory");
     const int c = lane & 7;
 #pragma unroll
     for (int j = 0; j < 4; ++j) { const int n = (lane >> 3) + 8 * j; const LAS float* s = scr + (8 * c) * 33 + n;
         u32x4 o; o.x = pk2(s[0 * 33], s[1 * 33]); o.y = pk2(s[2 * 33], s[3 * 33]); o.z = pk2(s[4 * 33], s[5 * 33]); o.w = pk2(s[6 * 33], s[7 * 33]);
-        *(u32x4*)(WT + (size_t)(n0 + n) * K + k0 + 8 * c) = o; }
+        if (blocked) *(u32x4*)(WT + ((size_t)((n0 + n) >> 8) * (K >> 6) + kb) * 16384 + ((n0 + n) & 255) * 64 + 8 * c) = o;
+        else *(u32x4*)(WT + (size_t)(n0 + n) * K + k0 + 8 * c) = o; }
     LDS_WAIT(); asm volatile("" ::: "memory");
 }
 __device__ __forceinline__ void rms_rows2_to_bf16(const float* x0, const float* x1, const float* g, bf16_t* o0, bf16_t* o1, int lane) {
@@ -678,11 +691,11 @@
     unsigned char* ws = a.ws;
     for (int it = gw; it < NITEMS; it += NGW) {
         int r = it;
-        if (r < I1) { tr_item(a.in[I_WPA], 1024, (bf16_t*)(ws + WS_WPA), 512, scr, r / 32, r % 32, lane, 0); continue; } r -= I1;
-        if (r < I2) { tr_item(a.in[I_WPB], 1024, (bf16_t*)(ws + WS_WPB), 512, scr, r / 32, r % 32, lane, 0); continue; } r -= I2;
+        if (r < I1) { tr_item(a.in[I_WPA], 1024, (bf16_t*)(ws + WS_WPA), 512, scr, r / 32, r % 32, lane, 0, nullptr, false, 1.f / 255.f); continue; }     r -= I1;
+        if (r < I2) { tr_item(a.in[I_WPB], 1024, (bf16_t*)(ws + WS_WPB), 512, scr, r / 32, r % 32, lane, 0, nullptr, false, 1.f / 255.f); continue; } r -= I2;
         if (r < I3) { tr_item(a.in[I_WOUT], 1024, (bf16_t*)(ws + WS_WOUT), 1024, scr, r / 32, r % 32, lane, 0); continue; } r -= I3;
         if (r < I4) { tr_item(a.in[I_WUP], 5632, (bf16_t*)(ws + WS_WUP), 1024, scr, r / 176, r % 176, lane, 2, a.in[I_FNG]); continue; } r -= I4;
-        tr_item(a.in[I_WDN], 1024, (bf16_t*)(ws + WS_WDN), 2816, scr, r / 32, r % 32, lane, 0);
+        tr_item(a.in[I_WDN], 1024, (bf16_t*)(ws + WS_WDN), 2816, scr, r / 32, r % 32, lane, 0, nullptr, true);
     }
 }
 __device__ __forceinline__ void phase_prologue(const Args& a, LAS unsigned char* lds, int bid, int nb) {
@@ -701,13 +714,8 @@
     for (int grp = gw; grp < NT / 32; grp += NGW) {
         const size_t m = (size_t)grp * 32 + r32; const bf16_t* hp = H + m * 1024 + 8 * hi;
         f32x16 acc = (f32x16){0.f, 0.f, 0.f, 0.f, 0.f, 0.f, 0.f, 0.f, 0.f, 0.f, 0.f, 0.f, 0.f, 0.f, 0.f, 0.f};
-#pragma unroll 1
-        for (int k8 = 0; k8 < 64; k8 += 8) {
-            bf16x8 wa[8], hb[8];
-#pragma unroll
-            for (int q = 0; q < 8; ++q) { wa[q] = *(const bf16x8*)(WG + 16 * (k8 + q)); hb[q] = *(const bf16x8*)(hp + 16 * (k8 + q)); }
-#pragma unroll
-            for (int q = 0; q < 8; ++q) acc = __builtin_amdgcn_mfma_f32_32x32x16_bf16(wa[q], hb[q], acc, 0, 0, 0); }
+#pragma unroll 8
+        for (int ks = 0; ks < 64; ++ks) acc = __builtin_amdgcn_mfma_f32_32x32x16_bf16(*(const bf16x8*)(WG + 16 * ks), *(const bf16x8*)(hp + 16 * ks), acc, 0, 0, 0);
 #pragma unroll
         for (int q = 0; q < 3; ++q) *(f32x4*)(GT + m * 24 + 8 * q + 4 * hi) = (f32x4){sigmoidf_(acc[4 * q]), sigmoidf_(acc[4 * q + 1]), sigmoidf_(acc[4 * q + 2]), sigmoidf_(acc[4 * q + 3])};
     }
@@ -811,20 +819,23 @@
             lsum *= f; if (hi == 0) wsf[r32] = f; LDS_WAIT(); asm volatile("" ::: "memory"); \
             _Pragma("unroll") for (int r = 0; r < 16; ++r) { const float fr = wsf[crow(r, hi)]; o[0][r] *= fr; o[1][r] *= fr; } \
             LDS_WAIT(); asm volatile("" ::: "memory"); } } while (0)
-    DMA_TILE(0); if (nt > 1) DMA_TILE(1); if (nt > 2) DMA_TILE(2);
-    for (int i = 0; i < nt; ++i) {
-        { const int rem = nt - 1 - i; if (rem >= 2) asm volatile("s_waitcnt vmcnt(4)" ::: "memory"); else if (rem == 1) asm volatile("s_waitcnt vmcnt(2)" ::: "memory"); else asm volatile("s_waitcnt vmcnt(0)" ::: "memory"); }
+#define TILE(ii) do { f32x16 p0, p1; \
+        if (qb - (j0 + (ii)) < 3) {                                     \
+            const LAS float* bl = bt + (191 - 64 * (qb - (j0 + (ii))) - tq + 4 * hi); \
+            _Pragma("unroll") for (int r = 0; r < 16; ++r) { p0[r] = bl[(r & 3) + 8 * (r >> 2)]; p1[r] = bl[32 + (r & 3) + 8 * (r >> 2)]; } \
+            qkt_acc(p0, p1, shm + L_K + ((ii) & (NSTG - 1)) * SLOTB, qr, r32, hi); \
+        } else SCORE(p0, p1, ii); \
+        FINISH(p0, p1, ii); } while (0)
+    DMA_TILE(0); if (nt > 1) DMA_TILE(1);
+    for (int i = 0; i < nt; i += 2) {
+        asm volatile("s_waitcnt vmcnt(0)" ::: "memory");
         __builtin_amdgcn_s_barrier(); asm volatile("" ::: "memory");
+        if (i + 2 < nt) DMA_TILE(i + 2);
         if (i + 3 < nt) DMA_TILE(i + 3);
-        f32x16 p0, p1;
-        if (qb - (j0 + i) < 3) {
-            const LAS float* bl = bt + (191 - 64 * (qb - (j0 + i)) - tq + 4 * hi);
-#pragma unroll
-            for (int r = 0; r < 16; ++r) { p0[r] = bl[(r & 3) + 8 * (r >> 2)]; p1[r] = bl[32 + (r & 3) + 8 * (r >> 2)]; }
-            qkt_acc(p0, p1, shm + L_K + (i & (NSTG - 1)) * SLOTB, qr, r32, hi);
-        } else SCORE(p0, p1, i);
-        FINISH(p0, p1, i);
-    }
+        TILE(i);
+        if (i + 1 < nt) TILE(i + 1);
+    }
+#undef TILE
 #undef STEP
 #undef FINISH
 #undef SCORE
@@ -954,15 +965,17 @@
     const float* GT = (const float*)(a.ws + WS_GT);
     const float* relb = a.in[I_RELB];
     LAS unsigned char* shm = lds;
+    int gtab = -1;
     for (int it = bid; it < 1024; it += nb) {
         const int c = it & 255, k = it >> 8, x = c >> 4, bg = c & 15;
         const int qb = (k == 0) ? 63 - x : (k == 1) ? 32 + x : (k == 2) ? 31 - x : x;
         const int b = bg >> 1, g = bg & 1, h = g * 4 + hr;
-        for (int e = tid; e < 1024; e += 512) { const int hh = e >> 8, d = 191 - (e & 255); ((LAS float*)(shm + L_BT))[e] = d < 0 ? -INFINITY : relb[t5_bucket(d) * 8 + g * 4 + hh] * LOG2E; }
+        if (g != gtab) for (int e = tid; e < 1024; e += 512) { const int hh = e >> 8, d = 191 - (e & 255); ((LAS float*)(shm + L_BT))[e] = d < 0 ? -INFINITY : relb[t5_bucket(d) * 8 + g * 4 + hh] * LOG2E; }
         const float bfar = relb[31 * 8 + h] * LOG2E;
         __syncthreads();
         for (int e = tid; e < 768; e += 512) { const int tk = e / 12, c12 = e % 12; ((LAS float*)(shm + C_GT))[e] = GT[((size_t)b * SEQ + 64 * qb + tk) * 24 + g * 12 + c12]; }
-        { const int hh = tid >> 7, e = tid & 127, d = e - 1; ((LAS float*)(shm + C_BT))[tid] = d < 0 ? -INFINITY : (relb[t5_bucket(min(d, 113)) * 8 + g * 4 + hh] - relb[31 * 8 + g * 4 + hh]) * LOG2E; }
+        if (g != gtab) { const int hh = tid >> 7, e = tid & 127, d = e - 1; ((LAS float*)(shm + C_BT))[tid] = d < 0 ? -INFINITY : (relb[t5_bucket(min(d, 113)) * 8 + g * 4 + hh] - relb[31 * 8 + g * 4 + hh]) * LOG2E; }
+        gtab = g;
         const int t = 64 * qb + 32 * th + r32; const size_t m = (size_t)b * SEQ + t;
         bf16x8 qr[4];
 #pragma unroll
@@ -997,7 +1010,11 @@
 namespace rk {
 constexpr int PITCH = 144;
 constexpr int SLOT = 64 * PITCH;
-constexpr size_t RS_MP = 40 * MiB, RS_NN = 72 * MiB, RS_RH = 104 * MiB, RS_Y0 = 136 * MiB, RS_GCB = 168 * MiB;
+constexpr size_t RS_MP = 40 * MiB, RS_NN = 72 * MiB, RS_Y0 = 136 * MiB, RS_GCB = 168 * MiB;
+__device__ __forceinline__ size_t rs_rh_off(int it) {
+    return it < 1792 ? 170 * MiB + (size_t)it * 8192 : it < 3136 ? 1 * MiB + (size_t)(it - 1792) * 8192 : it < 3520 ? 35 * MiB + (size_t)(it - 3136) * 8192
+         : it < 3776 ? 33 * MiB + (size_t)(it - 3520) * 8192 : 508 * MiB + (size_t)(it - 3776) * 8192;
+}
 constexpr size_t WS_W2T = 38 * MiB, WS_A2T = WS_W2T + 65536, WS_G2T = WS_A2T + 65536;
 __device__ __forceinline__ int crow(int r, int hi) { return (r & 3) + 8 * (r >> 2) + 4 * hi; }
 __device__ __forceinline__ unsigned cvtpk(float lo, float hi) { typedef float f2_ __attribute__((ext_vector_type(2))); typedef __bf16 b2_ __attribute__((ext_vector_type(2))); const f2_ v = {lo, hi}; const b2_ b = __builtin_convertvector(v, b2_); return __builtin_bit_cast(unsigned, b); }
@@ -1016,6 +1033,17 @@
 #pragma unroll
     for (int ks = 0; ks < 4; ++ks) acc = __builtin_amdgcn_mfma_f32_32x32x16_bf16(fa[ks], fb[ks], acc, 0, 0, 0);
 }
+__device__ __forceinline__ void tile_nt2(f32x16& acc, f32x16& acc2, const LAS unsigned char* XA, int ta, const LAS unsigned char* YB, const LAS unsigned char* YB2, int tb, int r32, int hi) {
+    const LAS unsigned char* pa = XA + (32 * ta + r32) * PITCH + 16 * hi; const LAS unsigned char* pb = YB + (32 * tb + r32) * PITCH + 16 * hi; const LAS unsigned char* pc = YB2 + (32 * tb + r32) * PITCH + 16 * hi;
+#pragma unroll
+    for (int h2 = 0; h2 < 2; ++h2) {
+        const bf16x8 a0 = *(const LAS bf16x8*)(pa + 64 * h2), a1 = *(const LAS bf16x8*)(pa + 64 * h2 + 32), b0 = *(const LAS bf16x8*)(pb + 64 * h2), b1 = *(const LAS bf16x8*)(pb + 64 * h2 + 32),
+                     c0 = *(const LAS bf16x8*)(pc + 64 * h2), c1 = *(const LAS bf16x8*)(pc + 64 * h2 + 32);
+        __builtin_amdgcn_sched_barrier(0);
+        acc = __builtin_amdgcn_mfma_f32_32x32x16_bf16(a0, b0, acc, 0, 0, 0); acc2 = __builtin_amdgcn_mfma_f32_32x32x16_bf16(a0, c0, acc2, 0, 0, 0);
+        acc = __builtin_amdgcn_mfma_f32_32x32x16_bf16(a1, b1, acc, 0, 0, 0); acc2 = __builtin_amdgcn_mfma_f32_32x32x16_bf16(a1, c1, acc2, 0, 0, 0);
+    }
+}
 __device__ __forceinline__ void wr_t(LAS unsigned char* D, const f32x16& acc, int ta, int tb, int r32, int hi) {
 #pragma unroll
     for (int q = 0; q < 4; ++q) { u32x2 w; w.x = cvtpk(acc[4 * q], acc[4 * q + 1]); w.y = cvtpk(acc[4 * q + 2], acc[4 * q + 3]);
@@ -1023,7 +1051,8 @@
 }
 __device__ __forceinline__ void wr_d(LAS unsigned char* D, const f32x16& acc, int ta, int tb, int r32, int hi) {
 #pragma unroll
-    for (int r = 0; r < 16; ++r) *(LAS bf16_t*)(D + (32 * ta + crow(r, hi)) * PITCH + (32 * tb + r32) * 2) = (bf16_t)cvt1(acc[r]);
+    for (int r = 0; r < 16; r += 2) { const unsigned w = cvtpk(acc[r], acc[r + 1]);
+        *(LAS bf16_t*)(D + (32 * ta + crow(r, hi)) * PITCH + (32 * tb + r32) * 2) = (bf16_t)(w & 0xffffu); *(LAS bf16_t*)(D + (32 * ta + crow(r + 1, hi)) * PITCH + (32 * tb + r32) * 2) = (bf16_t)(w >> 16); }
 }
 }
 
@@ -1103,7 +1132,7 @@
 #undef LD8
 #pragma unroll
             for (int e = 0; e < 8; ++e) {
-                const float wl = -fsoftplus(-(pw0[e] + wpre[e])) - 0.5f; lw[e] = -fexp(wl);
+                lw[e] = -0.6065306597126334f * fsigm(pw0[e] + wpre[e]);
                 const float aa = fsigm(pa0[e] + apre[e]);
                 const float r = x3[0][e], k = x3[1][e]; *(LAS bf16_t*)(SL(7) + (jb + e) * PITCH + tj * 2) = (bf16_t)cvt1(x3[2][e]); rr[e] = r;
                 kkr[e] = k * pkk[e]; ssq += kkr[e] * kkr[e];
@@ -1135,15 +1164,18 @@
             const float cl[8] = {c0.x, c0.y, c0.z, c0.w, c1.x, c1.y, c1.z, c1.w}, ce[8] = {e0.x, e0.y, e0.z, e0.w, e1.x, e1.y, e1.z, e1.w};
             float At[8], Rt[8], Bt[8], Kt[8], Bc[8], Kc[8];
 #pragma unroll
-            for (int e = 0; e < 8; ++e) { const float G = fexp(cl[e]), Gm1 = fexp(cl[e] - lw[e]), iG = fexp(-cl[e]), Gr = fexp(ce[e] - cl[e]);
+            for (int e = 0; e < 8; ++e) { const float c2 = cl[e] * 1.4426950408889634f, e2 = ce[e] * 1.4426950408889634f, l2 = lw[e] * 1.4426950408889634f;
+                const float G = __builtin_amdgcn_exp2f(c2), Gm1 = __builtin_amdgcn_exp2f(c2 - l2), iG = __builtin_amdgcn_exp2f(-c2), Gr = __builtin_amdgcn_exp2f(e2 - c2);
                 At[e] = av[e] * Gm1; Rt[e] = rr[e] * G; Bt[e] = bv[e] * iG; Kt[e] = kp[e] * iG; Bc[e] = bv[e] * Gr; Kc[e] = kp[e] * Gr; }
 #define PK8(v) (u32x4){cvtpk(v[0], v[1]), cvtpk(v[2], v[3]), cvtpk(v[4], v[5]), cvtpk(v[6], v[7])}
             *(LAS u32x4*)(SL(0) + tj * PITCH + jb * 2) = PK8(At); *(LAS u32x4*)(SL(4) + tj * PITCH + jb * 2) = PK8(Rt);
             *(LAS u32x4*)(SL(1) + tj * PITCH + jb * 2) = PK8(Bt); *(LAS u32x4*)(SL(2) + tj * PITCH + jb * 2) = PK8(Kt);
 #undef PK8
 #pragma unroll
-            for (int e = 0; e < 8; ++e) { *(LAS bf16_t*)(SL(3) + (jb + e) * PITCH + tj * 2) = (bf16_t)cvt1(At[e]); *(LAS bf16_t*)(SL(5) + (jb + e) * PITCH + tj * 2) = (bf16_t)cvt1(Bc[e]);
-                *(LAS bf16_t*)(SL(6) + (jb + e) * PITCH + tj * 2) = (bf16_t)cvt1(Kc[e]); }
+            for (int e = 0; e < 8; e += 2) { const unsigned wa = cvtpk(At[e], At[e + 1]), wb = cvtpk(Bc[e], Bc[e + 1]), wk = cvtpk(Kc[e], Kc[e + 1]);
+                *(LAS bf16_t*)(SL(3) + (jb + e) * PITCH + tj * 2) = (bf16_t)(wa & 0xffffu); *(LAS bf16_t*)(SL(3) + (jb + e + 1) * PITCH + tj * 2) = (bf16_t)(wa >> 16);
+                *(LAS bf16_t*)(SL(5) + (jb + e) * PITCH + tj * 2) = (bf16_t)(wb & 0xffffu); *(LAS bf16_t*)(SL(5) + (jb + e + 1) * PITCH + tj * 2) = (bf16_t)(wb >> 16);
+                *(LAS bf16_t*)(SL(6) + (jb + e) * PITCH + tj * 2) = (bf16_t)(wk & 0xffffu); *(LAS bf16_t*)(SL(6) + (jb + e + 1) * PITCH + tj * 2) = (bf16_t)(wk >> 16); }
             if (tj == 0) { float* gc = (float*)(a.ws + RS_GCB) + (size_t)it * 128 + jb;
 #pragma unroll
                 for (int e = 0; e < 8; ++e) gc[e] = fexp(ce[e]); }
@@ -1151,8 +1183,7 @@
         LBAR();
         if (it + nb < 4096) LOAD_RAW(it + nb);
         {   f32x16 acc = zero16(), acc2 = zero16();
-            tile_nt(acc, grp == 0 ? SL(1) : SL(2), ta, SL(0), tb, r32, hi);
-            tile_nt(acc2, grp == 0 ? SL(1) : SL(2), ta, SL(4), tb, r32, hi);
+            tile_nt2(acc, acc2, grp == 0 ? SL(1) : SL(2), ta, SL(0), SL(4), tb, r32, hi);
             const int tt = 32 * tb + r32;
 #pragma unroll
             for (int r = 0; r < 16; ++r) { const int s = 32 * ta + crow(r, hi); acc[r] = s < tt ? acc[r] : 0.f; acc2[r] = s <= tt ? acc2[r] : 0.f; }
@@ -1188,7 +1219,7 @@
         {   unsigned char* ws = a.ws;
             if (grp == 0) {
                 f32x16 acc = zero16(); tile_nt(acc, SL(10), ta, SL(11), tb, r32, hi);
-                bf16_t* RH = (bf16_t*)(ws + RS_RH) + (size_t)it * 4096;
+                bf16_t* RH = (bf16_t*)(ws + rs_rh_off(it));
 #pragma unroll
                 for (int q = 0; q < 4; ++q) { const int t = 32 * tb + r32, j = 32 * ta + 8 * q + 4 * hi; const u32x2 o = *(const LAS u32x2*)(SL(4) + t * PITCH + j * 2);
                     u32x2 w; w.x = cvtpk(acc[4 * q] + bflo(o.x), acc[4 * q + 1] + bfhi(o.x)); w.y = cvtpk(acc[4 * q + 2] + bflo(o.y), acc[4 * q + 3] + bfhi(o.y)); *(u32x2*)(RH + t * 64 + j) = w; }
@@ -1270,48 +1301,68 @@
     LAS unsigned char* vb = lds + wid * (72 * PITCH);
     const bf16_t* RW = (const bf16_t*)(a.ws + WS_RW); const float* mu = a.in[I_MU]; bf16_t* OB = (bf16_t*)(a.ws + WS_OB);
     const bf16_t* G2T = (const bf16_t*)(a.ws + WS_G2T);
+    LAS unsigned char* g2l = lds + 98304; LAS float* mgl = (LAS float*)(lds + 115712);
+    {   const bf16_t* gsrc = G2T + (size_t)((bid >> 3) & 7) * 64 * 128;
+#pragma unroll
+        for (int i = 0; i < 2; ++i) { const int e = tid + 512 * i, row = e >> 4, ch = e & 15; *(LAS u32x4*)(g2l + row * 272 + ch * 16) = *(const u32x4*)(gsrc + row * 128 + ch * 8); }
+        if (tid < 128) mgl[tid] = mu[1664 + tid];
+        {   LAS float* prm_ = (LAS float*)(lds + 90112); const int h0 = (bid >> 3) & 7;
+            if (tid < 64) prm_[tid] = mu[1024 + h0 * 64 + tid]; else if (tid < 128) prm_[tid] = a.in[I_LNG][h0 * 64 + tid - 64]; else if (tid < 192) prm_[tid] = a.in[I_LNB][h0 * 64 + tid - 128]; }
+        __syncthreads(); }
+    const LAS float* prm = (const LAS float*)(lds + 90112);
     for (int it = bid * 8 + wid; it < 4096; it += nb * 8) {
         const int c = it & 63, h = (it >> 6) & 7, b = it >> 9;
-        {
-            const bf16_t* vsrc = RW + ((size_t)b * SEQ + 64 * c - 1 + (lane >> 3)) * 1792 + 1024 + h * 64 + (lane & 7) * 8;
-#pragma unroll
-            for (int k = 0; k < 9; ++k) { u32x4 w = (u32x4){0u, 0u, 0u, 0u}; if (c > 0 || k > 0 || (lane >> 3) > 0) w = *(const u32x4*)(vsrc + (size_t)(8 * k) * 1792);
-                *(LAS u32x4*)(vb + (8 * k + (lane >> 3)) * PITCH + (lane & 7) * 16) = w; }
-        }
-        asm volatile("s_waitcnt lgkmcnt(0)" ::: "memory");
+        const bf16_t* vsrc = RW + ((size_t)b * SEQ + 64 * c - 1 + (lane >> 3)) * 1792 + 1024 + h * 64 + (lane & 7) * 8;
+        bf16x8 sf[2][4];
+        if (c > 0) { const bf16_t* S0 = (const bf16_t*)(a.ws + RS_MP) + (size_t)(it - 1) * 4096;
+#pragma unroll
+            for (int ks = 0; ks < 4; ++ks)
+#pragma unroll
+                for (int ia = 0; ia < 2; ++ia) sf[ia][ks] = *(const bf16x8*)(S0 + (32 * ia + r32) * 64 + 8 * hi + 16 * ks); }
 #pragma unroll 1
         for (int tbr = 0; tbr < 2; ++tbr) { const int tb = 1 - tbr;
             f32x16 y[2], g[2];
-#pragma unroll
-            for (int ia = 0; ia < 2; ++ia) { const bf16_t* Y0 = (const bf16_t*)(a.ws + RS_Y0) + (size_t)it * 4096 + ((ia * 2 + tb) * 64 + lane) * 16;
-                const u32x4 v0 = *(const u32x4*)Y0, v1 = *(const u32x4*)(Y0 + 8); const unsigned w[8] = {v0.x, v0.y, v0.z, v0.w, v1.x, v1.y, v1.z, v1.w};
+            const int t = 64 * c + 32 * tb + r32; const size_t m = (size_t)b * SEQ + t;
+            bf16x8 rf[4];
+            if (c > 0) {
+                const bf16_t* RH = (const bf16_t*)(a.ws + rs_rh_off(it)) + (32 * tb + r32) * 64 + 8 * hi;
+#pragma unroll
+                for (int ks = 0; ks < 4; ++ks) rf[ks] = *(const bf16x8*)(RH + 16 * ks);
+            }
+            u32x4 wv[5]; const int kb = tb ? 4 : 0;
+#pragma unroll
+            for (int j = 0; j < 5; ++j) { const int k = kb + j; wv[j] = (u32x4){0u, 0u, 0u, 0u}; if ((j < 4 || tb) && (c > 0 || k > 0 || (lane >> 3) > 0)) wv[j] = *(const u32x4*)(vsrc + (size_t)(8 * k) * 1792); }
+            const float bon = ((const float*)(a.ws + RS_GCB))[(size_t)it * 128 + 64 + 32 * tb + r32];
+            u32x4 yv[2][2];
+#pragma unroll
+            for (int ia = 0; ia < 2; ++ia) { const bf16_t* Y0 = (const bf16_t*)(a.ws + RS_Y0) + (size_t)it * 4096 + ((ia * 2 + tb) * 64 + lane) * 16; yv[ia][0] = *(const u32x4*)Y0; yv[ia][1] = *(const u32x4*)(Y0 + 8); }
+            u32x4 pp[8], ss[8];
+#pragma unroll
+            for (int ks = 0; ks < 8; ++ks) { const int col = 1664 + 16 * ks + 8 * hi; pp[ks] = *(const u32x4*)(RW + m * 1792 + col); ss[ks] = (u32x4){0u, 0u, 0u, 0u}; if (t > 0) ss[ks] = *(const u32x4*)(RW + (m - 1) * 1792 + col); }
+#pragma unroll
+            for (int j = 0; j < 5; ++j) if (j < 4 || tb) *(LAS u32x4*)(vb + (8 * (kb + j) + (lane >> 3)) * PITCH + (lane & 7) * 16) = wv[j];
+#pragma unroll
+            for (int ia = 0; ia < 2; ++ia) { const u32x4 v0 = yv[ia][0], v1 = yv[ia][1]; const unsigned w[8] = {v0.x, v0.y, v0.z, v0.w, v1.x, v1.y, v1.z, v1.w};
 #pragma unroll
                 for (int e = 0; e < 8; ++e) { y[ia][2 * e] = bflo(w[e]); y[ia][2 * e + 1] = bfhi(w[e]); }
                 g[ia] = zero16(); }
+#pragma unroll
+            for (int ks = 0; ks < 8; ++ks) {
+                const f32x4 ma_ = *(const LAS f32x4*)(mgl + 16 * ks + 8 * hi), mb_ = *(const LAS f32x4*)(mgl + 16 * ks + 8 * hi + 4); const float mv[8] = {ma_.x, ma_.y, ma_.z, ma_.w, mb_.x, mb_.y, mb_.z, mb_.w};
+                const u32x4 p = pp[ks], s = ss[ks];
+                const unsigned pw[4] = {p.x, p.y, p.z, p.w}, sw[4] = {s.x, s.y, s.z, s.w}; float x[8];
+#pragma unroll
+                for (int e = 0; e < 4; ++e) { const float pl_ = bflo(pw[e]), ph_ = bfhi(pw[e]); x[2 * e] = fsigm(pl_ + (bflo(sw[e]) - pl_) * mv[2 * e]); x[2 * e + 1] = fsigm(ph_ + (bfhi(sw[e]) - ph_) * mv[2 * e + 1]); }
+                const u32x4 xw = (u32x4){cvtpk(x[0], x[1]), cvtpk(x[2], x[3]), cvtpk(x[4], x[5]), cvtpk(x[6], x[7])}; const bf16x8 xf = __builtin_bit_cast(bf16x8, xw);
+#pragma unroll
+                for (int ia = 0; ia < 2; ++ia) g[ia] = __builtin_amdgcn_mfma_f32_32x32x16_bf16(*(const LAS bf16x8*)(g2l + (32 * ia + r32) * 272 + 32 * ks + 16 * hi), xf, g[ia], 0, 0, 0);
+            }
             if (c > 0) {
-                const bf16_t* S0 = (const bf16_t*)(a.ws + RS_MP) + (size_t)(it - 1) * 4096; const bf16_t* RH = (const bf16_t*)(a.ws + RS_RH) + (size_t)it * 4096 + (32 * tb + r32) * 64 + 8 * hi;
-                bf16x8 rf[4], sf[2][4];
-#pragma unroll
-                for (int ks = 0; ks < 4; ++ks) { rf[ks] = *(const bf16x8*)(RH + 16 * ks);
-#pragma unroll
-                    for (int ia = 0; ia < 2; ++ia) sf[ia][ks] = *(const bf16x8*)(S0 + (32 * ia + r32) * 64 + 8 * hi + 16 * ks); }
 #pragma unroll
                 for (int ks = 0; ks < 4; ++ks)
 #pragma unroll
                     for (int ia = 0; ia < 2; ++ia) y[ia] = __builtin_amdgcn_mfma_f32_32x32x16_bf16(sf[ia][ks], rf[ks], y[ia], 0, 0, 0);
             }
-            const int t = 64 * c + 32 * tb + r32; const size_t m = (size_t)b * SEQ + t;
-#pragma unroll 4
-            for (int ks = 0; ks < 8; ++ks) {
-                const int col = 1664 + 16 * ks + 8 * hi; const f32x4 ma_ = *(const f32x4*)(mu + col), mb_ = *(const f32x4*)(mu + col + 4); const float mv[8] = {ma_.x, ma_.y, ma_.z, ma_.w, mb_.x, mb_.y, mb_.z, mb_.w};
-                const u32x4 p = *(const u32x4*)(RW + m * 1792 + col); u32x4 s = (u32x4){0u, 0u, 0u, 0u}; if (t > 0) s = *(const u32x4*)(RW + (m - 1) * 1792 + col);
-                const unsigned pw[4] = {p.x, p.y, p.z, p.w}, sw[4] = {s.x, s.y, s.z, s.w}; float x[8];
-#pragma unroll
-                for (int e = 0; e < 4; ++e) { const float pl_ = bflo(pw[e]), ph_ = bfhi(pw[e]); x[2 * e] = fsigm(pl_ + (bflo(sw[e]) - pl_) * mv[2 * e]); x[2 * e + 1] = fsigm(ph_ + (bfhi(sw[e]) - ph_) * mv[2 * e + 1]); }
-                const u32x4 xw = (u32x4){cvtpk(x[0], x[1]), cvtpk(x[2], x[3]), cvtpk(x[4], x[5]), cvtpk(x[6], x[7])}; const bf16x8 xf = __builtin_bit_cast(bf16x8, xw);
-#pragma unroll
-                for (int ia = 0; ia < 2; ++ia) g[ia] = __builtin_amdgcn_mfma_f32_32x32x16_bf16(*(const bf16x8*)(G2T + (size_t)(h * 64 + 32 * ia + r32) * 128 + 16 * ks + 8 * hi), xf, g[ia], 0, 0, 0);
-            }
             float s = 0.f;
 #pragma unroll
             for (int ia = 0; ia < 2; ++ia)
@@ -1323,23 +1374,28 @@
 #pragma unroll
                 for (int r = 0; r < 16; ++r) { y[ia][r] -= mean; q += y[ia][r] * y[ia][r]; }
             q += __shfl_xor(q, 32); const float rstd = rsqrtf(q * (1.f / 64.f) + GN_EPS);
-            const float bon = ((const float*)(a.ws + RS_GCB))[(size_t)it * 128 + 64 + 32 * tb + r32];
             LAS unsigned char* rowc = vb + (32 * tb + r32 + 1) * PITCH;
-            f32x4 nmq = *(const f32x4*)(mu + 1024 + h * 64 + 4 * hi), nlg = *(const f32x4*)(a.in[I_LNG] + h * 64 + 4 * hi), nlb = *(const f32x4*)(a.in[I_LNB] + h * 64 + 4 * hi);
+            asm volatile("s_waitcnt lgkmcnt(0)" ::: "memory");
 #pragma unroll
             for (int ia = 0; ia < 2; ++ia)
 #pragma unroll
-                for (int qd = 0; qd < 4; ++qd) { const int i0 = 32 * ia + 8 * qd + 4 * hi;
-                    const u32x2 p = *(const LAS u32x2*)(rowc + i0 * 2), sp = *(const LAS u32x2*)(rowc - PITCH + i0 * 2);
-                    const float pv[4] = {bflo(p.x), bfhi(p.x), bflo(p.y), bfhi(p.y)}, sv[4] = {bflo(sp.x), bfhi(sp.x), bflo(sp.y), bfhi(sp.y)};
-                    float o[4]; const f32x4 mq_ = nmq, lg_ = nlg, lb_ = nlb;
-                    if (ia * 4 + qd < 7) { const int i1 = 32 * ((ia * 4 + qd + 1) >> 2) + 8 * ((ia * 4 + qd + 1) & 3) + 4 * hi; nmq = *(const f32x4*)(mu + 1024 + h * 64 + i1); nlg = *(const f32x4*)(a.in[I_LNG] + h * 64 + i1); nlb = *(const f32x4*)(a.in[I_LNB] + h * 64 + i1); }
-#pragma unroll
-                    for (int e = 0; e < 4; ++e) { const float v = pv[e] + (sv[e] - pv[e]) * mq_[e];
-                        o[e] = (y[ia][4 * qd + e] * rstd * lg_[e] + lb_[e] + bon * v) * g[ia][4 * qd + e]; }
-                    u32x2 w; w.x = cvtpk(o[0], o[1]); w.y = cvtpk(o[2], o[3]);
+                for (int qp = 0; qp < 2; ++qp) {
+                    u32x2 p[2], sp[2], w[2]; f32x4 mq_[2], lg_[2], lb_[2];
+#pragma unroll
+                    for (int u = 0; u < 2; ++u) { const int i0 = 32 * ia + 8 * (2 * qp + u) + 4 * hi;
+                        p[u] = *(const LAS u32x2*)(rowc + i0 * 2); sp[u] = *(const LAS u32x2*)(rowc - PITCH + i0 * 2);
+                        mq_[u] = *(const LAS f32x4*)(prm + i0); lg_[u] = *(const LAS f32x4*)(prm + 64 + i0); lb_[u] = *(const LAS f32x4*)(prm + 128 + i0); }
+#pragma unroll
+                    for (int u = 0; u < 2; ++u) { const int qd = 2 * qp + u;
+                        const float pv[4] = {bflo(p[u].x), bfhi(p[u].x), bflo(p[u].y), bfhi(p[u].y)}, sv[4] = {bflo(sp[u].x), bfhi(sp[u].x), bflo(sp[u].y), bfhi(sp[u].y)};
+                        float o[4];
+#pragma unroll
+                        for (int e = 0; e < 4; ++e) { const float v = pv[e] + (sv[e] - pv[e]) * mq_[u][e];
+                            o[e] = (y[ia][4 * qd + e] * rstd * lg_[u][e] + lb_[u][e] + bon * v) * g[ia][4 * qd + e]; }
+                        w[u].x = cvtpk(o[0], o[1]); w[u].y = cvtpk(o[2], o[3]); }
                     asm volatile("s_waitcnt lgkmcnt(0)" ::: "memory");
-                    *(LAS u32x2*)(rowc + i0 * 2) = w; }
+#pragma unroll
+                    for (int u = 0; u < 2; ++u) *(LAS u32x2*)(rowc + (32 * ia + 8 * (2 * qp + u) + 4 * hi) * 2) = w[u]; }
         }
         asm volatile("s_waitcnt lgkmcnt(0)" ::: "memory");
         {
@@ -1486,16 +1542,16 @@
                 for (int k = 0; k < 4; ++k) { const int q = it * 4 + k; ((bf16_t*)(ws + ((q & 1) ? WS_VCB : WS_KCB)))[((size_t)(q >> 1) * 256 + 255) * 64 + ln] = 0; } }
             gates_items(args, (bid - 64) * 8 + (threadIdx.x >> 6), (nb - 64) * 8, threadIdx.x & 63); }
     });   SEAM(5);
-    PHASE(6, phase_attn(args, lds, bid, nb);); SEAM(6);
+    PHASE(6, phase_attn(args, lds, bid, nb););   { asm volatile("s_waitcnt vmcnt(0) lgkmcnt(0)" ::: "memory"); __syncthreads(); }
     PHASE(7, rwkv_pass1(args, lds, bid, nb);); SEAM(7);
     PHASE(8, { if (bid < 64) rwkv_pass2(args, lds, bid, nb); else if (nb > 64) prologue_late_items(args, (LAS float*)(lds + (threadIdx.x >> 6) * 16384), (bid - 64) * 8 + (threadIdx.x >> 6), (nb - 64) * 8, threadIdx.x & 63); else {} if (nb <= 64) prologue_late_items(args, (LAS float*)(lds + (threadIdx.x >> 6) * 16384), bid * 8 + (threadIdx.x >> 6), nb * 8, threadIdx.x & 63); }); SEAM(8);
     PHASE(9, rwkv_pass3(args, lds, bid, nb);); SEAM(9);
     for (int rep8_ = 0; rep8_ < (REP_PHASE == 10 ? REP_N : 1); ++rep8_) {
     if (rep8_) GRID_SYNC();
     PHASE(10, { pg8::Gemm g{(const bf16_t*)(ws + WS_OA), (const bf16_t*)(ws + WS_WPA), NT, 1024, 512}; pg8::StaticOrder S; S.init(NT, 1024, nb, bid);
-        pg8::EpiMerge<0> E{(const bf16_t*)(ws + WS_GA), (bf16_t*)(ws + WS_MRG)}; pg8::gemm_phase<pg8::EpiMerge<0>, pg8::StaticOrder, PG8_ALIGN, PG8_SP2>(lds, g, S, E); });
+        pg8::EpiMerge<0> E{(const unsigned char*)(ws + WS_GA), (bf16_t*)(ws + WS_MRG)}; pg8::gemm_phase<pg8::EpiMerge<0>, pg8::StaticOrder, PG8_ALIGN, PG8_SP2>(lds, g, S, E); });
     PHASE(11, { pg8::Gemm g{(const bf16_t*)(ws + WS_OB), (const bf16_t*)(ws + WS_WPB), NT, 1024, 512}; pg8::StaticOrder S; S.init(NT, 1024, nb, bid);
-        pg8::EpiMerge<1> E{(const bf16_t*)(ws + WS_GB), (bf16_t*)(ws + WS_MRG)}; pg8::gemm_phase<pg8::EpiMerge<1>, pg8::StaticOrder, PG8_ALIGN, PG8_SP2>(lds, g, S, E); });
+        pg8::EpiMerge<1> E{(const unsigned char*)(ws + WS_GB), (bf16_t*)(ws + WS_MRG)}; pg8::gemm_phase<pg8::EpiMerge<1>, pg8::StaticOrder, PG8_ALIGN, PG8_SP2>(lds, g, S, E); });
     }
     SEAM(11);
     PHASE(12, { pg8::Gemm g{(const bf16_t*)(ws + WS_MRG), (const bf16_t*)(ws + WS_WOUT), NT, 1024, 1024}; pg8::StaticOrder S; S.init(NT, 1024, nb, bid);
@@ -1505,7 +1561,7 @@
         __syncthreads();
         pg8::EpiUpConv E{(bf16_t*)(ws + WS_ACT), (float*)(ws + WS_U4), args.in[I_CW], args.in[I_CB], (const float*)(ws + WS_PS), lds + 131072}; pg8::gemm_phase<pg8::EpiUpConv, pg8::NormOrder, PG8_ALIGN, PG8_SP2>(lds, g, S, E); }); SEAM(14);
     PHASE(15, phase_convfix(args, bid, nb);); SEAM(15);
-    PHASE(16, { pg8::Gemm g{(const bf16_t*)(ws + WS_ACT), (const bf16_t*)(ws + WS_WDN), NT, 1024, DFF, 0, 1}; pg8::StaticOrder S; S.init(NT, 1024, nb, bid);
+    PHASE(16, { pg8::Gemm g{(const bf16_t*)(ws + WS_ACT), (const bf16_t*)(ws + WS_WDN), NT, 1024, DFF, 0, 1, 1}; pg8::StaticOrder S; S.init(NT, 1024, nb, bid);
         pg8::EpiResidB E{(const bf16_t*)(ws + WS_H), args.out}; pg8::gemm_phase<pg8::EpiResidB, pg8::StaticOrder, PG8_ALIGN, PG8_SP2>(lds, g, S, E); });
 #undef PHASE
 #undef IN
@@ -1515,14 +1571,15 @@
 extern "C" void kernel_launch(void* const* d_in, const int* in_sizes, int n_in, void* d_out, int out_size, void* d_ws, size_t ws_size, hipStream_t stream) {
     static int grid = 0;
     if (grid == 0) {
-        if (n_in != 31 || out_size != NT * DM || ws_size < WS_END) { fprintf(stderr, "kernel_launch: unexpected problem (n_in %d out %d ws %zu); nothing launched\n", n_in, out_size, ws_size); grid = -1; return; }
+        if (n_in != 31 || out_size != NT * DM || ws_size < 511 * MiB) { fprintf(stderr, "kernel_launch: unexpected problem (n_in %d out %d ws %zu); nothing launched\n", n_in, out_size, ws_size); grid = -1; return; }
         int dev = 0, cus = 0, per_cu = 0;
         (void)hipGetDevice(&dev); (void)hipDeviceGetAttribute(&cus, hipDeviceAttributeMultiprocessorCount, dev);
         if (hipFuncSetAttribute((const void*)mega, hipFuncAttributeMaxDynamicSharedMemorySize, LDS_BYTES) != hipSuccess) { fprintf(stderr, "kernel_launch: hipFuncSetAttribute failed\n"); grid = -1; return; }
         (void)hipOccupancyMaxActiveBlocksPerMultiprocessor(&per_cu, (const void*)mega, 512, LDS_BYTES);
         (void)hipGetLastError();
         if (per_cu < 1) per_cu = 1;
-        grid = cus;
+        grid = cus >= 64 ? cus / 64 * 64 : cus;
+        if (grid % 64) { fprintf(stderr, "kernel_launch: unsupported CU count %d\n", cus); grid = -1; return; }
         fprintf(stderr, "kernel_launch: cus %d occupancy/cu %d grid %d\n", cus, per_cu, grid);
     }
     if (grid < 0) return;
```
